# Performance work log

Measured on AMD Instinct MI355X. Metric: run time of the kernel, lower is better.

The kernel has to match this reference:

```python
"""Hybrid diffusion-backbone trunk over latent tokens with a context prefix.

Each of DEPTH layers: adaLN modulation (shift/scale/gate from SiLU(c) for latent
tokens, SiLU(c_ctx) for context tokens) -> RMSNorm -> ONE combined input projection
whose columns are partitioned among three parallel head groups
  A: 2-D neighbourhood attention (8 x 16 clamped grid window, relative position bias)
  B: windowed grouped-query attention (+-128 tokens, sink logit, 2-D axial rotary)
  C: bidirectional gated linear attention (low-rank forget gates, chunked)
-> head outputs concatenated -> ONE output projection -> gated residual;
then RMSNorm -> modulation -> ConvGLU channel mixer (centred depthwise conv, width 3)
-> gated residual. Context tokens share all weights, read only context tokens;
latent tokens read their latent neighbourhood/window/scan plus all context tokens.

Inputs:  x (BATCH, SEQ, D_MODEL), c (BATCH, D_MODEL), ctx (BATCH, CTX_LEN, D_MODEL),
         c_ctx (D_MODEL,), per-layer parameters stacked on a leading DEPTH axis.
Output:  (BATCH, SEQ, D_MODEL) latent stream after the final RMSNorm.
"""
import jax
import jax.numpy as jnp
from jax import lax

D_MODEL = 1024
BATCH = 8
SEQ = 2048
DEPTH = 2

CTX_LEN = 256
GRID_W = 64

NA_HEADS = 4
NA_HEAD_DIM = 64
NA_WIN_R = 8
NA_WIN_C = 16

WA_HEADS = 4
WA_KV_HEADS = 2
WA_HEAD_DIM = 64
WA_WINDOW = 128
WA_BLOCK = 128

GLA_HEADS = 4
GLA_DK = 64
GLA_DV = 128
GLA_GATE_RANK = 16
GLA_GATE_TAU = 16.0
GLA_CHUNK = 64

NA_WIDTH = NA_HEADS * NA_HEAD_DIM
WA_Q_WIDTH = WA_HEADS * WA_HEAD_DIM
WA_KV_WIDTH = WA_KV_HEADS * WA_HEAD_DIM
GLA_QK_WIDTH = GLA_HEADS * GLA_DK
GLA_V_WIDTH = GLA_HEADS * GLA_DV
MIX_WIDTH = NA_WIDTH + WA_Q_WIDTH + GLA_V_WIDTH
IN_WIDTH = 3 * NA_WIDTH + WA_Q_WIDTH + 2 * WA_KV_WIDTH + 2 * GLA_QK_WIDTH + 2 * GLA_V_WIDTH + 2 * GLA_GATE_RANK

FF_DIM = 2816
FF_CONV = 3

ROPE_THETA = 10000.0
EPS = 1e-6


def rms_norm(x, g):
    xf = x.astype(jnp.float32)
    y = xf * lax.rsqrt(jnp.mean(xf * xf, axis=-1, keepdims=True) + EPS)
    return (y * g.astype(jnp.float32)).astype(x.dtype)


def modulate(x, g, shift, scale):
    return rms_norm(x, g) * (1 + scale) + shift


def split_heads(a, n_heads):
    return a.reshape(a.shape[0], a.shape[1], n_heads, a.shape[2] // n_heads)


def in_split_points():
    widths = (NA_WIDTH, NA_WIDTH, NA_WIDTH, WA_Q_WIDTH, WA_KV_WIDTH, WA_KV_WIDTH,
              GLA_QK_WIDTH, GLA_QK_WIDTH, GLA_V_WIDTH, GLA_V_WIDTH, GLA_GATE_RANK)
    points, acc = [], 0
    for w in widths:
        acc += w
        points.append(acc)
    return points


def mixer_inputs(h, w_in, gate_w, gate_b):
    '''Single combined input projection, columns partitioned among the head groups.'''
    (na_q, na_k, na_v, wa_q, wa_k, wa_v, g_q, g_k, g_v, g_out, lr_f, lr_b) = jnp.split(
        h @ w_in, in_split_points(), axis=-1)

    def log_decay(lr, d):
        logit = (lr @ gate_w[d] + gate_b[d]).astype(jnp.float32)
        return split_heads(jax.nn.log_sigmoid(logit) / GLA_GATE_TAU, GLA_HEADS)

    return dict(
        na_q=split_heads(na_q, NA_HEADS), na_k=split_heads(na_k, NA_HEADS), na_v=split_heads(na_v, NA_HEADS),
        wa_q=split_heads(wa_q, WA_HEADS), wa_k=split_heads(wa_k, WA_KV_HEADS), wa_v=split_heads(wa_v, WA_KV_HEADS),
        g_q=split_heads(g_q, GLA_HEADS) * GLA_DK ** -0.5, g_k=split_heads(g_k, GLA_HEADS),
        g_v=split_heads(g_v, GLA_HEADS), g_out=g_out,
        la_f=log_decay(lr_f, 0), la_b=log_decay(lr_b, 1))


def axial_rope(n_tokens, head_dim):
    t = jnp.arange(n_tokens)
    row = (t // GRID_W).astype(jnp.float32)
    col = (t % GRID_W).astype(jnp.float32)
    n_freq = head_dim // 4
    inv = ROPE_THETA ** (-jnp.arange(n_freq, dtype=jnp.float32) / n_freq)
    ang = jnp.concatenate([row[:, None] * inv, col[:, None] * inv], axis=-1)
    return jnp.cos(ang), jnp.sin(ang)


def apply_rope(x, cos, sin):
    x1, x2 = jnp.split(x.astype(jnp.float32), 2, axis=-1)
    c, s = cos[:, None, :], sin[:, None, :]
    return jnp.concatenate([x1 * c - x2 * s, x1 * s + x2 * c], axis=-1).astype(x.dtype)


def context_attention(q, k, v, sink=None):
    '''Context queries over all context keys (no position), optional sink logit.'''
    B, L, H, Dh = q.shape
    Lk, Hkv = k.shape[1], k.shape[2]
    G = H // Hkv
    qg = q.reshape(B, L, Hkv, G, Dh)
    s = jnp.einsum('bqkgd,blkd->bkgql', qg, k).astype(jnp.float32) * Dh ** -0.5
    if sink is not None:
        s_sink = jnp.broadcast_to(sink.astype(jnp.float32).reshape(1, Hkv, G, 1, 1), s.shape[:-1] + (1,))
        s = jnp.concatenate([s, s_sink], axis=-1)
    p = jax.nn.softmax(s, axis=-1)[..., :Lk].astype(v.dtype)
    return jnp.einsum('bkgql,blkd->bqkgd', p, v).reshape(B, L, H, Dh)


def neighbourhood_attention(q, k, v, k_ctx, v_ctx, rpb):
    '''2-D neighbourhood attention over the latent grid plus all context keys.
    q, k, v: (B, S, H, Dh); k_ctx, v_ctx: (B, L, H, Dh); rpb: (H, 2*NA_WIN_R-1, 2*NA_WIN_C-1).'''
    B, S, H, Dh = q.shape
    rows = S // GRID_W
    win_r = min(NA_WIN_R, rows)
    scale = Dh ** -0.5
    qg = q.reshape(B, rows, GRID_W, H, Dh)
    kg = k.reshape(B, rows, GRID_W, H, Dh)
    vg = v.reshape(B, rows, GRID_W, H, Dh)
    col = jnp.arange(GRID_W)
    col_start = jnp.clip(col - NA_WIN_C // 2, 0, GRID_W - NA_WIN_C)
    col_idx = col_start[:, None] + jnp.arange(NA_WIN_C)[None, :]
    col_off = col_idx - col[:, None] + (NA_WIN_C - 1)
    n_nb = win_r * NA_WIN_C

    def one_row(r):
        rs = jnp.clip(r - win_r // 2, 0, rows - win_r)
        kn = lax.dynamic_slice_in_dim(kg, rs, win_r, axis=1)[:, :, col_idx]
        vn = lax.dynamic_slice_in_dim(vg, rs, win_r, axis=1)[:, :, col_idx]
        qr = lax.dynamic_index_in_dim(qg, r, axis=1, keepdims=False)
        row_off = rs + jnp.arange(win_r) - r + (NA_WIN_R - 1)
        bias = rpb[:, row_off][:, :, col_off].transpose(0, 2, 1, 3).astype(jnp.float32)
        s_nb = jnp.einsum('bqhd,brqjhd->bhqrj', qr, kn).astype(jnp.float32) * scale + bias[None]
        s_ctx = jnp.einsum('bqhd,blhd->bhql', qr, k_ctx).astype(jnp.float32) * scale
        s = jnp.concatenate([s_nb.reshape(B, H, GRID_W, n_nb), s_ctx], axis=-1)
        p = jax.nn.softmax(s, axis=-1).astype(v.dtype)
        p_nb = p[..., :n_nb].reshape(B, H, GRID_W, win_r, NA_WIN_C)
        return (jnp.einsum('bhqrj,brqjhd->bqhd', p_nb, vn)
                + jnp.einsum('bhql,blhd->bqhd', p[..., n_nb:], v_ctx))

    out = lax.map(one_row, jnp.arange(rows))
    return out.transpose(1, 0, 2, 3, 4).reshape(B, S, H, Dh)


def window_attention(q, k, v, k_ctx, v_ctx, sink):
    '''Banded-block windowed GQA (|t - s| <= WA_WINDOW) plus all context keys and a sink logit.
    q: (B, S, H, Dh); k, v: (B, S, Hkv, Dh); k_ctx, v_ctx: (B, L, Hkv, Dh); sink: (H,).'''
    B, S, H, Dh = q.shape
    Hkv = k.shape[2]
    G = H // Hkv
    nb = S // WA_BLOCK
    n_loc = 3 * WA_BLOCK
    L = k_ctx.shape[1]
    scale = Dh ** -0.5

    def band(a):
        ap = jnp.pad(a, ((0, 0), (WA_BLOCK, WA_BLOCK), (0, 0), (0, 0))).reshape(B, nb + 2, WA_BLOCK, Hkv, Dh)
        return jnp.concatenate([ap[:, :-2], ap[:, 1:-1], ap[:, 2:]], axis=2)

    kb, vb = band(k), band(v)
    qb = q.reshape(B, nb, WA_BLOCK, Hkv, G, Dh)
    s_loc = jnp.einsum('bnqkgd,bnskd->bnkgqs', qb, kb).astype(jnp.float32) * scale
    q_pos = jnp.arange(nb)[:, None] * WA_BLOCK + jnp.arange(WA_BLOCK)[None, :]
    k_pos = jnp.arange(nb)[:, None] * WA_BLOCK - WA_BLOCK + jnp.arange(n_loc)[None, :]
    valid = ((jnp.abs(q_pos[:, :, None] - k_pos[:, None, :]) <= WA_WINDOW)
             & (k_pos[:, None, :] >= 0) & (k_pos[:, None, :] < S))
    s_loc = jnp.where(valid[None, :, None, None], s_loc, -jnp.inf)
    s_ctx = jnp.einsum('bnqkgd,blkd->bnkgql', qb, k_ctx).astype(jnp.float32) * scale
    s_sink = jnp.broadcast_to(sink.astype(jnp.float32).reshape(1, 1, Hkv, G, 1, 1), s_loc.shape[:-1] + (1,))
    p = jax.nn.softmax(jnp.concatenate([s_loc, s_ctx, s_sink], axis=-1), axis=-1).astype(v.dtype)
    o = (jnp.einsum('bnkgqs,bnskd->bnqkgd', p[..., :n_loc], vb)
         + jnp.einsum('bnkgql,blkd->bnqkgd', p[..., n_loc:n_loc + L], v_ctx))
    return o.reshape(B, S, H, Dh)


def gla_chunk_scan(q, k, v, log_a, state0):
    '''Chunked gated linear attention in scan order.
    S_t = diag(alpha_t) S_{t-1} + k_t^T v_t,  o_t = q_t S_t.
    q, k, log_a: (B, T, H, Dk); v: (B, T, H, Dv); state0: (B, H, Dk, Dv) float32.'''
    B, T, H, Dk = q.shape
    Dv = v.shape[-1]
    n = T // GLA_CHUNK

    def to_chunks(a):
        return a.astype(jnp.float32).reshape(B, n, GLA_CHUNK, H, a.shape[-1]).transpose(1, 0, 3, 2, 4)

    lower_tri = jnp.tril(jnp.ones((GLA_CHUNK, GLA_CHUNK), dtype=bool))[:, :, None]

    def step(state, inp):
        qc, kc, vc, gc = inp
        b = jnp.cumsum(gc, axis=2)
        b_last = b[:, :, -1:, :]
        o_inter = jnp.einsum('bhck,bhkv->bhcv', qc * jnp.exp(b), state)
        rel = jnp.exp(jnp.where(lower_tri, b[:, :, :, None, :] - b[:, :, None, :, :], -jnp.inf))
        att = jnp.einsum('bhtk,bhsk,bhtsk->bhts', qc, kc, rel)
        o_intra = jnp.einsum('bhts,bhsv->bhtv', att, vc)
        new_state = (jnp.exp(b_last[:, :, 0, :])[..., None] * state
                     + jnp.einsum('bhsk,bhsv->bhkv', kc * jnp.exp(b_last - b), vc))
        return new_state, o_inter + o_intra

    state, o = lax.scan(step, state0, (to_chunks(q), to_chunks(k), to_chunks(v), to_chunks(log_a)))
    o = o.transpose(1, 0, 3, 2, 4).reshape(B, T, H, Dv)
    return o.astype(v.dtype), state


def gla_final_state(k, v, log_a):
    '''Final GLA state of a scan from zero over the whole sequence.'''
    b = jnp.cumsum(log_a.astype(jnp.float32), axis=1)
    w = jnp.exp(b[:, -1:] - b)
    return jnp.einsum('bthk,bthv->bhkv', k.astype(jnp.float32) * w, v.astype(jnp.float32))


def bidirectional_gla(q, k, v, la_f, la_b, q_c, k_c, v_c, la_f_c, la_b_c, need_ctx_out):
    '''One scan per direction (separate gates); each latent scan starts from that
    direction's final context state. Returns (latent output, context output or None).'''
    B = k_c.shape[0]
    zero = jnp.zeros((B, GLA_HEADS, GLA_DK, GLA_DV), jnp.float32)
    rev = lambda a: jnp.flip(a, axis=1)
    if need_ctx_out:
        oc_f, s_f = gla_chunk_scan(q_c, k_c, v_c, la_f_c, zero)
        oc_b, s_b = gla_chunk_scan(rev(q_c), rev(k_c), rev(v_c), rev(la_b_c), zero)
        o_ctx = oc_f + rev(oc_b)
    else:
        s_f = gla_final_state(k_c, v_c, la_f_c)
        s_b = gla_final_state(rev(k_c), rev(v_c), rev(la_b_c))
        o_ctx = None
    o_f, _ = gla_chunk_scan(q, k, v, la_f, s_f)
    o_b, _ = gla_chunk_scan(rev(q), rev(k), rev(v), rev(la_b), s_b)
    return o_f + rev(o_b), o_ctx


def merge_groups(o_na, o_wa, o_gla, g_out, gla_norm_g, w_out):
    '''Per-head norm and SiLU output gate for GLA, concat all head groups, one output projection.'''
    B, T = o_na.shape[:2]
    o_gla = rms_norm(o_gla, gla_norm_g).reshape(B, T, GLA_V_WIDTH) * jax.nn.silu(g_out)
    y = jnp.concatenate([o_na.reshape(B, T, NA_WIDTH), o_wa.reshape(B, T, WA_Q_WIDTH), o_gla], axis=-1)
    return y @ w_out


def conv_ffn(h, w_up, conv_w, conv_b, w_down):
    '''ConvGLU: up-projection, centred depthwise conv (width 3) on the gate branch, GELU gate.'''
    value, gate = jnp.split(h @ w_up, 2, axis=-1)
    gate = lax.conv_general_dilated(
        gate, conv_w[:, None, :].astype(gate.dtype), window_strides=(1,),
        padding=((FF_CONV // 2, FF_CONV // 2),), dimension_numbers=('NWC', 'WIO', 'NWC'),
        feature_group_count=FF_DIM) + conv_b
    return (jax.nn.gelu(gate, approximate=False) * value) @ w_down


def setup_inputs(seed: int = 0) -> dict:
    key = jax.random.key(seed)
    ks = jax.random.split(key, 20)

    def nrm(k, shape, scale):
        return jax.random.normal(k, shape, jnp.float32) * scale

    return {
        'x': nrm(ks[0], (BATCH, SEQ, D_MODEL), 1.0),
        'c': nrm(ks[1], (BATCH, D_MODEL), 1.0),
        'ctx': nrm(ks[2], (BATCH, CTX_LEN, D_MODEL), 1.0),
        'c_ctx': nrm(ks[3], (D_MODEL,), 1.0),
        'w_mod': nrm(ks[4], (DEPTH, D_MODEL, 6 * D_MODEL), 0.5 * D_MODEL ** -0.5),
        'b_mod': nrm(ks[5], (DEPTH, 6 * D_MODEL), 0.02),
        'norm1_g': 1.0 + nrm(ks[6], (DEPTH, D_MODEL), 0.05),
        'norm2_g': 1.0 + nrm(ks[7], (DEPTH, D_MODEL), 0.05),
        'w_in': nrm(ks[8], (DEPTH, D_MODEL, IN_WIDTH), D_MODEL ** -0.5),
        'na_rpb': nrm(ks[9], (DEPTH, NA_HEADS, 2 * NA_WIN_R - 1, 2 * NA_WIN_C - 1), 0.1),
        'wa_sink': nrm(ks[10], (DEPTH, WA_HEADS), 0.5),
        'gla_gate_w': nrm(ks[11], (DEPTH, 2, GLA_GATE_RANK, GLA_QK_WIDTH), GLA_GATE_RANK ** -0.5),
        'gla_gate_b': nrm(ks[12], (DEPTH, 2, GLA_QK_WIDTH), 0.1),
        'gla_norm_g': 1.0 + nrm(ks[13], (DEPTH, GLA_DV), 0.05),
        'w_out': nrm(ks[14], (DEPTH, MIX_WIDTH, D_MODEL), MIX_WIDTH ** -0.5),
        'ffn_w_up': nrm(ks[15], (DEPTH, D_MODEL, 2 * FF_DIM), D_MODEL ** -0.5),
        'ffn_conv_w': nrm(ks[16], (DEPTH, FF_CONV, FF_DIM), FF_CONV ** -0.5),
        'ffn_conv_b': nrm(ks[17], (DEPTH, FF_DIM), 0.02),
        'ffn_w_down': nrm(ks[18], (DEPTH, FF_DIM, D_MODEL), FF_DIM ** -0.5),
        'final_norm_g': 1.0 + nrm(ks[19], (D_MODEL,), 0.05),
    }


def reference(x, c, ctx, c_ctx, w_mod, b_mod, norm1_g, norm2_g, w_in, na_rpb, wa_sink,
              gla_gate_w, gla_gate_b, gla_norm_g, w_out, ffn_w_up, ffn_conv_w, ffn_conv_b,
              ffn_w_down, final_norm_g):
    S = x.shape[1]
    cos, sin = axial_rope(S, WA_HEAD_DIM)
    xc = ctx
    silu_c = jax.nn.silu(c)
    silu_cc = jax.nn.silu(c_ctx)
    for i in range(DEPTH):
        last = i == DEPTH - 1
        sh1, sc1, gt1, sh2, sc2, gt2 = jnp.split((silu_c @ w_mod[i] + b_mod[i])[:, None, :], 6, axis=-1)
        csh1, csc1, cgt1, csh2, csc2, cgt2 = jnp.split(silu_cc @ w_mod[i] + b_mod[i], 6, axis=-1)

        lat = mixer_inputs(modulate(x, norm1_g[i], sh1, sc1), w_in[i], gla_gate_w[i], gla_gate_b[i])
        cx = mixer_inputs(modulate(xc, norm1_g[i], csh1, csc1), w_in[i], gla_gate_w[i], gla_gate_b[i])

        o_na = neighbourhood_attention(lat['na_q'], lat['na_k'], lat['na_v'], cx['na_k'], cx['na_v'], na_rpb[i])
        o_wa = window_attention(apply_rope(lat['wa_q'], cos, sin), apply_rope(lat['wa_k'], cos, sin),
                                lat['wa_v'], cx['wa_k'], cx['wa_v'], wa_sink[i])
        o_gla, oc_gla = bidirectional_gla(lat['g_q'], lat['g_k'], lat['g_v'], lat['la_f'], lat['la_b'],
                                          cx['g_q'], cx['g_k'], cx['g_v'], cx['la_f'], cx['la_b'],
                                          not last)
        x = x + gt1 * merge_groups(o_na, o_wa, o_gla, lat['g_out'], gla_norm_g[i], w_out[i])

        x = x + gt2 * conv_ffn(modulate(x, norm2_g[i], sh2, sc2), ffn_w_up[i], ffn_conv_w[i], ffn_conv_b[i], ffn_w_down[i])

        if not last:
            oc_na = context_attention(cx['na_q'], cx['na_k'], cx['na_v'])
            oc_wa = context_attention(cx['wa_q'], cx['wa_k'], cx['wa_v'], wa_sink[i])
            xc = xc + cgt1 * merge_groups(oc_na, oc_wa, oc_gla, cx['g_out'], gla_norm_g[i], w_out[i])
            xc = xc + cgt2 * conv_ffn(modulate(xc, norm2_g[i], csh2, csc2), ffn_w_up[i], ffn_conv_w[i],
                                      ffn_conv_b[i], ffn_w_down[i])
    return rms_norm(x, final_norm_g)
```

## Files before the change

### kernel.hip

```cpp
#include <hip/hip_runtime.h>
#include <cstdio>
#include <cstdint>
__device__ __forceinline__ float lxor(float v, int lane, int X) { return __builtin_bit_cast(float, __builtin_amdgcn_ds_bpermute((lane ^ X) << 2, __builtin_bit_cast(int, v))); }
__device__ __forceinline__ float xmax_16_32(float v) {
    unsigned a = __builtin_bit_cast(unsigned, v), b = a;
    asm("s_nop 1\n\tv_permlane16_swap_b32 %0, %1\n\ts_nop 1" : "+v"(a), "+v"(b));
    const float m = fmaxf(__builtin_bit_cast(float, a), __builtin_bit_cast(float, b));
    a = __builtin_bit_cast(unsigned, m); b = a;
    asm("s_nop 1\n\tv_permlane32_swap_b32 %0, %1\n\ts_nop 1" : "+v"(a), "+v"(b));
    return fmaxf(__builtin_bit_cast(float, a), __builtin_bit_cast(float, b));
}
__device__ __forceinline__ float xsum_16_32(float v) {
    unsigned a = __builtin_bit_cast(unsigned, v), b = a;
    asm("s_nop 1\n\tv_permlane16_swap_b32 %0, %1\n\ts_nop 1" : "+v"(a), "+v"(b));
    const float m = __builtin_bit_cast(float, a) + __builtin_bit_cast(float, b);
    a = __builtin_bit_cast(unsigned, m); b = a;
    asm("s_nop 1\n\tv_permlane32_swap_b32 %0, %1\n\ts_nop 1" : "+v"(a), "+v"(b));
    return __builtin_bit_cast(float, a) + __builtin_bit_cast(float, b);
}
namespace pg8 {
#define PG8_LAS __attribute__((address_space(3)))
typedef unsigned short bf16_t;
typedef short bf16x8 __attribute__((ext_vector_type(8)));
typedef float f32x4 __attribute__((ext_vector_type(4)));
typedef unsigned u32x4 __attribute__((ext_vector_type(4)));
constexpr int BM = 256, BK = 64, HALF = 128, HTB = HALF * BK * 2  , STAGE_BYTES = 8 * HTB, NXCD = 8, WGM = 8;

__host__ __device__ __forceinline__ int lds_byte(int r, int c) { const int st = (r >> 4) * 2 + (c >> 5), rr = r & 15, cc = c & 31, ob = rr * 64 + cc * 2; return st * 1024 + (ob ^ (((ob >> 9) & 1) << 5)); }
__host__ __device__ __forceinline__ void stage_rc(int b, int& R, int& C) { const int st = b / 1024, sb = b % 1024, swz = sb ^ (((sb >> 9) & 1) << 5); R = (st >> 1) * 16 + swz / 64; C = (st & 1) * 32 + (swz % 64) / 2; }
__host__ __device__ __forceinline__ int perm32(int rho) { const int n = rho >> 4, i = rho & 15; return 8 * (i >> 2) + 4 * n + (i & 3); }

struct Unit { int pm, pn; };
struct Gemm { const bf16_t* A; const bf16_t* Bt; int M, N, K, Mstep, Nstep; };

struct StaticOrder {
    int nM, nN, nwg, G, c;
    __host__ __device__ void init(int M, int N, int G_, int c_) { nM = M / BM; nN = N / BM; nwg = nM * nN; G = G_; c = c_; }
    __host__ __device__ bool next(int i, Unit& u) const {
        const long L = (long)i * G + c; if (L >= nwg) return false;
        int wgid = (int)L; { const int q = nwg / NXCD, r = nwg % NXCD, xcd = wgid % NXCD, off = wgid / NXCD; wgid = (xcd < r ? xcd * (q + 1) : r * (q + 1) + (xcd - r) * q) + off; }
        const int nig = WGM * nN, gid = wgid / nig, fm = gid * WGM, gsz = (nM - fm) < WGM ? (nM - fm) : WGM;
        u.pm = fm + ((wgid % nig) % gsz); u.pn = (wgid % nig) / gsz; return true;
    }
    __device__ __forceinline__ void a_ready(const Unit&) const {}
    __device__ __forceinline__ void done(const Unit&) const {}
};

struct UpOrderH {
    StaticOrder a; int nA, nN, nTot, G, c;
    __host__ __device__ void init(int nMA, int nN_, int nHalfRows, int G_, int c_) { nN = nN_; nA = nMA * nN; nTot = nA + nHalfRows * nN; G = G_; c = c_; a.nM = nMA; a.nN = nN; a.nwg = nA; a.G = G_; a.c = c_; }
    __host__ __device__ bool next(int i, Unit& u) const {
        const int L = i * G + c; if (L >= nTot) return false;
        if (L < nA) return a.next(i, u);
        const int r = L - nA; u.pm = 1000 + r / nN; u.pn = r % nN; return true;
    }
};
__device__ __forceinline__ unsigned cvt_pk_bf16(float lo, float hi) { unsigned r; asm volatile("v_cvt_pk_bf16_f32 %0, %1, %2" : "=v"(r) : "v"(lo), "v"(hi)); return r; }
typedef float f32x2 __attribute__((ext_vector_type(2)));
__device__ __forceinline__ f32x2 gelu_pk(f32x2 v) {
    const f32x2 av = __builtin_elementwise_abs(v), d = av * 0.2316418882f + 1.0f;
    f32x2 t; t.x = __builtin_amdgcn_rcpf(d.x); t.y = __builtin_amdgcn_rcpf(d.y);
    f32x2 q = t * 0.5307027145f + (-0.7265760135f); q = q * t + 0.7107068705f; q = q * t + (-0.142248368f); q = q * t + 0.127414796f; q = q * t;
    const f32x2 s = (v * v) * (-0.72134752044f);
    f32x2 e; e.x = __builtin_amdgcn_exp2f(s.x); e.y = __builtin_amdgcn_exp2f(s.y);
    const f32x2 m = av * (q * e);
    f32x2 r; r.x = fmaxf(v.x, 0.f); r.y = fmaxf(v.y, 0.f); return r - m;
}
typedef unsigned u32x2 __attribute__((ext_vector_type(2)));
constexpr int MLAT = 16384, MCTX = 2048, MTOT = 18432, DMODEL = 1024, NZ = 3328, NUP = 5632, FFD = 2816, MODW = 6144;
__device__ __forceinline__ int seg_of(int grow) { return grow < MLAT ? (grow >> 11) : 8; }
__device__ __forceinline__ float row_rinv(const float* ssq, int grow) { return 1.0f / sqrtf(ssq[grow] * (1.0f / 1024.0f) + 1e-6f); }
__device__ __forceinline__ float logsig16(float x) {
    const float t = __builtin_amdgcn_exp2f(-fabsf(x) * 1.4426950408889634f); return (fminf(x, 0.f) * 1.4426950408889634f - __builtin_amdgcn_logf(1.0f + t)) * (1.0f / 16.0f); }

template <bool HM> struct EpiInT {
    static constexpr bool PERM = true, AFTER_DRAIN = false;
    bf16_t* Z; const float* ssq; const float* bias; const float* cosT; int row_base;
    __device__ __forceinline__ void operator()(const f32x4 (&acc)[2][2][4][2], const Unit& u, int wr, int wc, int fr, int fq) const {
        asm volatile("; epilogue: per-lane indices re-derived here, not hoisted above the K-loop" : "+v"(fr), "+v"(fq));
        const int grow0 = row_base + u.pm * (HM ? HALF : BM), seg = seg_of(grow0);
        const int col0 = u.pn * BM + wc * 32 + 8 * fq;
        const float* bs = bias + (size_t)seg * NZ;
        const bool gate = u.pn >= 11;
        const bool lat = grow0 < MLAT;
        const int a4 = 4 * (4 * (wc & 1) + fq);
        float riv[2][4];
#pragma unroll
        for (int ai = 0; ai < (HM ? 1 : 2); ++ai)
#pragma unroll
            for (int m = 0; m < 4; ++m) riv[ai][m] = ssq[grow0 + ai * HALF + wr * 64 + m * 16 + fr];
#pragma unroll
        for (int ai = 0; ai < (HM ? 1 : 2); ++ai)
#pragma unroll
            for (int m = 0; m < 4; ++m) riv[ai][m] = 1.0f / sqrtf(riv[ai][m] * (1.0f / 1024.0f) + 1e-6f);
#pragma unroll
        for (int bj = 0; bj < 2; ++bj) {
            const bool rot = (u.pn == 3) || (u.pn == 4 && bj == 0);
            const int hb = u.pn * BM + bj * HALF + (wc >> 1) * 64;
            const int cA = rot ? hb + a4 : col0 + bj * HALF, cB = rot ? hb + 32 + a4 : col0 + bj * HALF + 4;
            const f32x4 b0 = *(const f32x4*)(bs + cA), b1 = *(const f32x4*)(bs + cB);
#pragma unroll
            for (int ai = 0; ai < (HM ? 1 : 2); ++ai)
#pragma unroll
                for (int m = 0; m < 4; ++m) {
                    const int grow = grow0 + ai * HALF + wr * 64 + m * 16 + fr;
                    const float ri = riv[ai][m];
                    f32x4 v0 = acc[ai][bj][m][0] * ri + b0, v1 = acc[ai][bj][m][1] * ri + b1;
                    if (gate) {
#pragma unroll
                        for (int j = 0; j < 4; ++j) { v0[j] = logsig16(v0[j]); v1[j] = logsig16(v1[j]); }
                    }
                    if (rot && lat) { const int t = grow & 2047; const f32x4 cs = *(const f32x4*)(cosT + t * 32 + a4), sn = *(const f32x4*)(cosT + 2048 * 32 + t * 32 + a4);
                        const f32x4 o1 = v0 * cs - v1 * sn, o2 = v0 * sn + v1 * cs; v0 = o1; v1 = o2; }
                    u32x2 w0, w1; w0.x = cvt_pk_bf16(v0[0], v0[1]); w0.y = cvt_pk_bf16(v0[2], v0[3]); w1.x = cvt_pk_bf16(v1[0], v1[1]); w1.y = cvt_pk_bf16(v1[2], v1[3]);
                    if (rot) { *(u32x2*)(Z + (size_t)grow * NZ + cA) = w0; *(u32x2*)(Z + (size_t)grow * NZ + cB) = w1; }
                    else *(u32x4*)(Z + (size_t)grow * NZ + cA) = (u32x4){w0.x, w0.y, w1.x, w1.y};
                }
        }
    }
};
using EpiIn = EpiInT<false>;
template <bool HM> struct EpiUpConvT {
    static constexpr bool PERM = true, AFTER_DRAIN = true;
    bf16_t* H; const float* ssq; const float* bias; const float* cw; const float* cb; int mvalid; int rbase;
    __device__ __forceinline__ void fused(f32x4 (&a)[2][2][4][2], const Unit& u, int wr, int wc, int fr, int fq, PG8_LAS unsigned char* lds, int wid, int lane) const {
        PG8_LAS float* rinvL = (PG8_LAS float*)lds; PG8_LAS int* segL = (PG8_LAS int*)(lds + 1024); PG8_LAS unsigned char* gt = lds + 2048;
        constexpr int NR = HM ? 128 : 256;
        const int row0 = HM ? rbase + u.pm * 126 - 1 : u.pm * 254 - 1;
        const int f0 = u.pn * 128 + wc * 32 + 8 * fq;
        { const int t = wid * 64 + lane; if (t < NR) { const int grow = row0 + t; const int gc = grow < 0 ? 0 : (grow > MTOT - 1 ? MTOT - 1 : grow); rinvL[t] = row_rinv(ssq, gc); segL[t] = seg_of(gc); } }
        asm volatile("s_waitcnt vmcnt(0) lgkmcnt(0)" ::: "memory"); __builtin_amdgcn_s_barrier(); asm volatile("" ::: "memory");
        const int segA = segL[0], segB = segL[NR - 1];
        f32x4 bvA[2][2], bvB[2][2];
#pragma unroll
        for (int n = 0; n < 2; ++n) { bvA[0][n] = *(const f32x4*)(bias + (size_t)segA * NUP + f0 + 4 * n); bvA[1][n] = *(const f32x4*)(bias + (size_t)segA * NUP + FFD + f0 + 4 * n);
            bvB[0][n] = *(const f32x4*)(bias + (size_t)segB * NUP + f0 + 4 * n); bvB[1][n] = *(const f32x4*)(bias + (size_t)segB * NUP + FFD + f0 + 4 * n); }
#pragma unroll
        for (int ai = 0; ai < (HM ? 1 : 2); ++ai)
#pragma unroll
            for (int m = 0; m < 4; ++m) {
                const int lrow = ai * HALF + wr * 64 + m * 16 + fr;
                const float ri = rinvL[lrow];
                const bool isA = segL[lrow] == segA;
#pragma unroll
                for (int n = 0; n < 2; ++n) { a[ai][0][m][n] = a[ai][0][m][n] * ri + (isA ? bvA[0][n] : bvB[0][n]); a[ai][1][m][n] = a[ai][1][m][n] * ri + (isA ? bvA[1][n] : bvB[1][n]); }
                u32x4 w; w.x = cvt_pk_bf16(a[ai][1][m][0][0], a[ai][1][m][0][1]); w.y = cvt_pk_bf16(a[ai][1][m][0][2], a[ai][1][m][0][3]); w.z = cvt_pk_bf16(a[ai][1][m][1][0], a[ai][1][m][1][1]); w.w = cvt_pk_bf16(a[ai][1][m][1][2], a[ai][1][m][1][3]);
                *(PG8_LAS u32x4*)(gt + lrow * 272 + (wc * 32 + 8 * fq) * 2) = w;
            }
        asm volatile("s_waitcnt lgkmcnt(0)" ::: "memory"); __builtin_amdgcn_s_barrier(); asm volatile("" ::: "memory");
        unsigned keep[2][4][2];
#pragma unroll
        for (int n = 0; n < 2; ++n) {
            const f32x4 w0 = *(const f32x4*)(cw + f0 + 4 * n), w1 = *(const f32x4*)(cw + FFD + f0 + 4 * n), w2 = *(const f32x4*)(cw + 2 * FFD + f0 + 4 * n), cbv = *(const f32x4*)(cb + f0 + 4 * n);
#pragma unroll
            for (int ai = 0; ai < (HM ? 1 : 2); ++ai)
#pragma unroll
                for (int m = 0; m < 4; ++m) {
                    const int lrow = ai * HALF + wr * 64 + m * 16 + fr, grow = row0 + lrow;
                    int pos, len; if (grow < MLAT) { pos = grow & 2047; len = 2048; } else { pos = (grow - MLAT) & 255; len = 256; }
                    const bool hasup = (lrow > 0) && (pos > 0), hasdn = (lrow < NR - 1) && (pos < len - 1);
                    const int rup = hasup ? lrow - 1 : 475, rdn = hasdn ? lrow + 1 : 475;
                    const u32x2 gu = *(const PG8_LAS u32x2*)(gt + rup * 272 + (wc * 32 + 8 * fq + 4 * n) * 2), gd = *(const PG8_LAS u32x2*)(gt + rdn * 272 + (wc * 32 + 8 * fq + 4 * n) * 2);
                    const unsigned guw[2] = {gu.x, gu.y}, gdw[2] = {gd.x, gd.y};
                    unsigned ow[2];
#pragma unroll
                    for (int q = 0; q < 2; ++q) {
                        const f32x2 u2 = {__builtin_bit_cast(float, guw[q] << 16), __builtin_bit_cast(float, guw[q] & 0xffff0000u)};
                        const f32x2 d2 = {__builtin_bit_cast(float, gdw[q] << 16), __builtin_bit_cast(float, gdw[q] & 0xffff0000u)};
                        const f32x2 own2 = {a[ai][1][m][n][2 * q], a[ai][1][m][n][2 * q + 1]}, val2 = {a[ai][0][m][n][2 * q], a[ai][0][m][n][2 * q + 1]};
                        const f32x2 w0p = {w0[2 * q], w0[2 * q + 1]}, w1p = {w1[2 * q], w1[2 * q + 1]}, w2p = {w2[2 * q], w2[2 * q + 1]}, cbp = {cbv[2 * q], cbv[2 * q + 1]};
                        f32x2 x2 = w0p * u2 + cbp; x2 = w1p * own2 + x2; x2 = w2p * d2 + x2;
                        const f32x2 o2 = gelu_pk(x2) * val2;
                        ow[q] = cvt_pk_bf16(o2.x, o2.y);
                    }
                    if (n == 0) { keep[ai][m][0] = ow[0]; keep[ai][m][1] = ow[1]; }
                    else if (lrow >= 1 && lrow <= NR - 2 && grow < mvalid) *(u32x4*)(H + (size_t)grow * FFD + f0) = (u32x4){keep[ai][m][0], keep[ai][m][1], ow[0], ow[1]};
                    asm volatile("" ::: "memory");
                }
        }
        asm volatile("s_waitcnt lgkmcnt(0)" ::: "memory"); __builtin_amdgcn_s_barrier(); asm volatile("" ::: "memory");
    }
};
using EpiUpConv = EpiUpConvT<false>;
struct OneUnit {
    Unit u;
    __device__ __forceinline__ bool next(int i, Unit& o) const { if (i != 0) return false; o = u; return true; }
    __device__ __forceinline__ void a_ready(const Unit&) const {}
    __device__ __forceinline__ void done(const Unit&) const {}
};
template <bool INF32, bool HM = false, bool HN = false> struct EpiResT {
    static constexpr bool PERM = true, AFTER_DRAIN = false;
    const float* xin_lat; const float* xin_ctx; const bf16_t* xbin; bf16_t* xbout;
    const float* gt; const float* gn; const float* scn; bf16_t* XM; float* ssq; int row_base;
    __device__ __forceinline__ void operator()(const f32x4 (&acc)[2][2][4][2], const Unit& u, int wr, int wc, int fr, int fq) const {
        asm volatile("; epilogue: per-lane indices re-derived here, not hoisted above the K-loop" : "+v"(fr), "+v"(fq));
        const int grow0 = row_base + u.pm * (HM ? HALF : BM), seg = seg_of(grow0);
        const bool lat = grow0 < MLAT;
        const float* xin = INF32 ? (lat ? xin_lat + (size_t)grow0 * DMODEL : xin_ctx + (size_t)(grow0 - MLAT) * DMODEL) : nullptr;
        const bf16_t* xbi = INF32 ? nullptr : xbin + (size_t)grow0 * DMODEL;
        bf16_t* xbo = xbout + (size_t)grow0 * DMODEL;
        const int col0 = u.pn * (HN ? HALF : BM) + wc * 32 + 8 * fq;
        float ss[2][4];
#pragma unroll
        for (int ai = 0; ai < 2; ++ai)
#pragma unroll
            for (int m = 0; m < 4; ++m) ss[ai][m] = 0.f;
        f32x4 xa[2][2], xb[2][2];
        bf16_t* xmb = XM + (size_t)grow0 * DMODEL;
#define ER_LOAD(dst, bj_, ai_, mp_) do { _Pragma("unroll") for (int mm = 0; mm < 2; ++mm) { const unsigned off = (unsigned)(((ai_) * HALF + wr * 64 + (2 * (mp_) + mm) * 16 + fr) * DMODEL + col0 + (bj_) * HALF); \
        if constexpr (INF32) { dst[mm][0] = *(const f32x4*)(xin + off); dst[mm][1] = *(const f32x4*)(xin + off + 4); } \
        else { const u32x4 q_ = *(const u32x4*)(xbi + off); dst[mm][0] = __builtin_bit_cast(f32x4, q_); } } } while (0)
#define ER_DO(src, bj_, ai_, mp_) do { const int c = col0 + (bj_) * HALF; \
        _Pragma("unroll") for (int mm = 0; mm < 2; ++mm) { const int m = 2 * (mp_) + mm; const int lrow = (ai_) * HALF + wr * 64 + m * 16 + fr; const unsigned off = (unsigned)(lrow * DMODEL + c); \
            f32x4 xo0, xo1; \
            if constexpr (INF32) { xo0 = src[mm][0]; xo1 = src[mm][1]; } \
            else { const u32x4 q_ = __builtin_bit_cast(u32x4, src[mm][0]); \
                xo0 = (f32x4){__builtin_bit_cast(float, q_.x << 16), __builtin_bit_cast(float, q_.x & 0xffff0000u), __builtin_bit_cast(float, q_.y << 16), __builtin_bit_cast(float, q_.y & 0xffff0000u)}; \
                xo1 = (f32x4){__builtin_bit_cast(float, q_.z << 16), __builtin_bit_cast(float, q_.z & 0xffff0000u), __builtin_bit_cast(float, q_.w << 16), __builtin_bit_cast(float, q_.w & 0xffff0000u)}; } \
            const f32x4 xn0 = xo0 + gtv[bj_][0] * acc[ai_][bj_][m][0], xn1 = xo1 + gtv[bj_][1] * acc[ai_][bj_][m][1]; \
            { u32x4 w; w.x = cvt_pk_bf16(xn0[0], xn0[1]); w.y = cvt_pk_bf16(xn0[2], xn0[3]); w.z = cvt_pk_bf16(xn1[0], xn1[1]); w.w = cvt_pk_bf16(xn1[2], xn1[3]); *(u32x4*)(xbo + off) = w; } \
            ss[ai_][m] += ((xn0[0] * xn0[0] + xn0[1] * xn0[1]) + (xn0[2] * xn0[2] + xn0[3] * xn0[3])) + ((xn1[0] * xn1[0] + xn1[1] * xn1[1]) + (xn1[2] * xn1[2] + xn1[3] * xn1[3])); \
            if (gn) { const f32x4 xm0 = xn0 * gmv[bj_][0], xm1 = xn1 * gmv[bj_][1]; u32x4 w; w.x = cvt_pk_bf16(xm0[0], xm0[1]); w.y = cvt_pk_bf16(xm0[2], xm0[3]); w.z = cvt_pk_bf16(xm1[0], xm1[1]); w.w = cvt_pk_bf16(xm1[2], xm1[3]); \
                *(u32x4*)(xmb + off) = w; } } } while (0)
        f32x4 gtv[2][2], gmv[2][2];
#define ER_MODV(bj_) do { _Pragma("unroll") for (int n = 0; n < 2; ++n) { const int c = col0 + (bj_) * HALF + 4 * n; gtv[bj_][n] = *(const f32x4*)(gt + (size_t)seg * MODW + c); \
        gmv[bj_][n] = gn ? *(const f32x4*)(gn + c) * (*(const f32x4*)(scn + (size_t)seg * MODW + c) + 1.0f) : (f32x4){0.f, 0.f, 0.f, 0.f}; } } while (0)
        ER_MODV(0);
        ER_LOAD(xa, 0, 0, 0);
#define ER_STEP(cur, nxt, bj_, ai_, mp_, nbj_, nai_, nmp_) do { ER_LOAD(nxt, nbj_, nai_, nmp_); asm volatile("" ::: "memory"); ER_DO(cur, bj_, ai_, mp_); asm volatile("" ::: "memory"); } while (0)
        if constexpr (HM && HN) {
            ER_STEP(xa, xb, 0, 0, 0, 0, 0, 1);
            ER_DO(xb, 0, 0, 1);
        } else if constexpr (HM) {
            ER_STEP(xa, xb, 0, 0, 0, 0, 0, 1);
            ER_MODV(1);
            ER_STEP(xb, xa, 0, 0, 1, 1, 0, 0);
            ER_STEP(xa, xb, 1, 0, 0, 1, 0, 1);
            ER_DO(xb, 1, 0, 1);
        } else {
        ER_STEP(xa, xb, 0, 0, 0, 0, 0, 1);
        ER_STEP(xb, xa, 0, 0, 1, 0, 1, 0);
        ER_STEP(xa, xb, 0, 1, 0, 0, 1, 1);
        ER_MODV(1);
        ER_STEP(xb, xa, 0, 1, 1, 1, 0, 0);
        ER_STEP(xa, xb, 1, 0, 0, 1, 0, 1);
        ER_STEP(xb, xa, 1, 0, 1, 1, 1, 0);
        ER_STEP(xa, xb, 1, 1, 0, 1, 1, 1);
        ER_DO(xb, 1, 1, 1);
        }
#undef ER_STEP
#undef ER_MODV
#undef ER_LOAD
#undef ER_DO
#pragma unroll
        for (int ai = 0; ai < (HM ? 1 : 2); ++ai)
#pragma unroll
            for (int m = 0; m < 4; ++m) {
                const int lrow = ai * HALF + wr * 64 + m * 16 + fr;
                const float s = xsum_16_32(ss[ai][m]);
                if (fq == 0) __hip_atomic_fetch_add(ssq + (grow0 + lrow), s, __ATOMIC_RELAXED, __HIP_MEMORY_SCOPE_AGENT);
            }
    }
};
template <class Epi, class Sched, bool ALIGN_EPI = false, bool SP2 = false, bool HALFM = false, bool HALFN = false>
__device__ __forceinline__ void gemm_phase(PG8_LAS unsigned char* lds, const Gemm g, const Sched& S, const Epi& E, const int tid) {
    const int wid = __builtin_amdgcn_readfirstlane(tid >> 6), lane = tid & 63, wr = wid >> 2, wc = wid & 3, fr = lane & 15, fq = lane >> 4;
    const int K = g.K, nt = K / BK;
    unsigned voffA[2], voffB[2];
#pragma unroll
    for (int i = 0; i < 2; ++i) { int R, C; stage_rc(tid * 16 + i * 8192, R, C); const int Rb = Epi::PERM ? ((R & ~31) + perm32(R & 31)) : R;
        voffA[i] = (unsigned)(R * K + C) * 2u; voffB[i] = (unsigned)(Rb * K + C) * 2u; }
    const size_t kstep = (size_t)(BK * 2);
    const size_t hstep = (size_t)HALF * K * 2;
    const size_t tstep = g.Nstep ? (size_t)g.Nstep * K * 2 : 2 * hstep, tstepA = (size_t)g.Mstep * K * 2;
    const unsigned ldsw = (unsigned)wid * 1024u;
    const int aoff = lds_byte(wr * 64 + fr, fq * 8), boff = lds_byte(wc * 32 + fr, fq * 8);
#define PG8_SA(b, h) (((b) * 2 + (h)) * HTB)
#define PG8_SB(b, h) ((4 + (b) * 2 + (h)) * HTB)
#define PG8_STAGE(bufoff, gbase, voff) do { _Pragma("unroll") for (int _i = 0; _i < 2; ++_i) \
        __builtin_amdgcn_global_load_lds((const unsigned*)((const char*)(gbase) + (voff)[_i]), (PG8_LAS unsigned*)(lds + (bufoff) + ldsw + _i * 8192), 16, 0, 0); } while (0)
#define PG8_LDA(dst, b, h) do { _Pragma("unroll") for (int m = 0; m < 4; ++m) _Pragma("unroll") for (int k = 0; k < 2; ++k) dst[m][k] = *(const PG8_LAS bf16x8*)(lds + PG8_SA(b, h) + aoff + m * 2048 + k * 1024); } while (0)
#define PG8_LDB(dst, b, h) do { _Pragma("unroll") for (int n = 0; n < 2; ++n) _Pragma("unroll") for (int k = 0; k < 2; ++k) dst[n][k] = *(const PG8_LAS bf16x8*)(lds + PG8_SB(b, h) + boff + n * 2048 + k * 1024); } while (0)
#define PG8_MMA(ai, bj, At, Bt) do { __builtin_amdgcn_s_setprio(1); _Pragma("unroll") for (int m = 0; m < 4; ++m) _Pragma("unroll") for (int n = 0; n < 2; ++n) _Pragma("unroll") for (int k = 0; k < 2; ++k) \
        acc[ai][bj][m][n] = __builtin_amdgcn_mfma_f32_16x16x32_bf16(Bt[n][k], At[m][k], acc[ai][bj][m][n], 0, 0, 0); __builtin_amdgcn_s_setprio(0); } while (0)
#define PG8_WAIT_V(n) asm volatile("s_waitcnt vmcnt(" #n ")" ::: "memory")
#define PG8_WAIT_L(n) asm volatile("s_waitcnt lgkmcnt(" #n ")" ::: "memory")
#define PG8_BAR __builtin_amdgcn_s_barrier()
#define PG8_SCHED __builtin_amdgcn_sched_barrier(0)
    Unit cur, nxt; int ui = 0;
    if (!S.next(0, cur)) return;
    f32x4 acc[2][2][4][2];
#pragma unroll
    for (int a = 0; a < 2; ++a)
#pragma unroll
        for (int b = 0; b < 2; ++b)
#pragma unroll
            for (int m = 0; m < 4; ++m)
#pragma unroll
                for (int n = 0; n < 2; ++n) acc[a][b][m][n] = (f32x4){0.f, 0.f, 0.f, 0.f};
    bf16x8 At[4][2], B0[2][2], B1[2][2];
    const char* cA = (const char*)g.A + (size_t)cur.pm * tstepA; const char* cB = (const char*)g.Bt + (size_t)cur.pn * tstep;
    S.a_ready(cur);
    if constexpr (SP2) {
        PG8_STAGE(PG8_SB(0, 0), cB, voffB); PG8_STAGE(PG8_SB(0, 1), cB + hstep, voffB); PG8_STAGE(PG8_SA(0, 0), cA, voffA); PG8_STAGE(PG8_SA(0, 1), cA + hstep, voffA);
        if (wr == 1) PG8_BAR;
        PG8_WAIT_V(2); PG8_BAR;
        PG8_STAGE(PG8_SB(1, 0), cB + kstep, voffB); PG8_STAGE(PG8_SA(1, 0), cA + kstep, voffA); PG8_STAGE(PG8_SB(1, 1), cB + hstep + kstep, voffB);
        PG8_WAIT_V(6); PG8_BAR;
    } else {
        PG8_STAGE(PG8_SB(0, 0), cB, voffB); PG8_STAGE(PG8_SA(0, 0), cA, voffA); PG8_STAGE(PG8_SB(0, 1), cB + hstep, voffB); PG8_STAGE(PG8_SA(0, 1), cA + hstep, voffA);
        if (wr == 1) PG8_BAR;
        PG8_WAIT_V(4); PG8_BAR;
        PG8_STAGE(PG8_SB(1, 0), cB + kstep, voffB); PG8_STAGE(PG8_SA(1, 0), cA + kstep, voffA); PG8_STAGE(PG8_SB(1, 1), cB + hstep + kstep, voffB);
        PG8_WAIT_V(6); PG8_BAR;
    }
    for (;;) {
        const bool has_next = S.next(ui + 1, nxt);
        const char* nA = has_next ? (const char*)g.A + (size_t)nxt.pm * tstepA : cA; const char* nB = has_next ? (const char*)g.Bt + (size_t)nxt.pn * tstep : cB;
        for (int t = 0; t < nt; t += 2) {
            const bool last = (t == nt - 2);
            const char* a1 = cA + (size_t)(t + 1) * kstep;
            const char* a2 = last ? nA : cA + (size_t)(t + 2) * kstep; const char* b2 = last ? nB : cB + (size_t)(t + 2) * kstep;
            const char* a3 = a2 + kstep; const char* b3 = b2 + kstep;
            if (last && has_next) S.a_ready(nxt);
            if constexpr (SP2) {
            PG8_LDB(B0, 0, 0); if constexpr (!HALFN) PG8_LDB(B1, 0, 1); PG8_SCHED; PG8_LDA(At, 0, 0); PG8_STAGE(PG8_SA(1, 1), a1 + hstep, voffA);
            PG8_WAIT_V(8); PG8_WAIT_L(0); PG8_BAR; PG8_MMA(0, 0, At, B0); if constexpr (!HALFN) PG8_MMA(0, 1, At, B1); PG8_BAR; PG8_SCHED;
            if constexpr (!HALFM) PG8_LDA(At, 0, 1); PG8_STAGE(PG8_SB(0, 0), b2, voffB); PG8_STAGE(PG8_SB(0, 1), b2 + hstep, voffB); PG8_STAGE(PG8_SA(0, 0), a2, voffA);
            PG8_WAIT_V(8); PG8_WAIT_L(0); PG8_BAR; if constexpr (!HALFM) { PG8_MMA(1, 0, At, B0); PG8_MMA(1, 1, At, B1); } PG8_BAR; PG8_SCHED;
            PG8_LDB(B0, 1, 0); if constexpr (!HALFN) PG8_LDB(B1, 1, 1); PG8_SCHED; PG8_LDA(At, 1, 0); PG8_STAGE(PG8_SA(0, 1), a2 + hstep, voffA);
            PG8_WAIT_V(8); PG8_WAIT_L(0); PG8_BAR; PG8_MMA(0, 0, At, B0); if constexpr (!HALFN) PG8_MMA(0, 1, At, B1); PG8_BAR; PG8_SCHED;
            if constexpr (!HALFM) PG8_LDA(At, 1, 1); PG8_STAGE(PG8_SB(1, 0), b3, voffB); PG8_STAGE(PG8_SB(1, 1), b3 + hstep, voffB); PG8_STAGE(PG8_SA(1, 0), a3, voffA);
            PG8_WAIT_V(8); PG8_WAIT_L(0); PG8_BAR; if constexpr (!HALFM) { PG8_MMA(1, 0, At, B0); PG8_MMA(1, 1, At, B1); } PG8_BAR; PG8_SCHED;
            } else {
            PG8_LDB(B0, 0, 0); PG8_SCHED; PG8_LDA(At, 0, 0); PG8_STAGE(PG8_SA(1, 1), a1 + hstep, voffA);
            PG8_WAIT_L(8); PG8_BAR; PG8_WAIT_L(0); PG8_MMA(0, 0, At, B0); PG8_BAR; PG8_SCHED;
            PG8_LDB(B1, 0, 1); PG8_STAGE(PG8_SB(0, 0), b2, voffB);
            PG8_BAR; PG8_WAIT_L(0); PG8_MMA(0, 1, At, B1); PG8_BAR;
            PG8_LDA(At, 0, 1); PG8_STAGE(PG8_SA(0, 0), a2, voffA);
            PG8_BAR; PG8_WAIT_L(0); PG8_MMA(1, 0, At, B0); PG8_BAR; PG8_SCHED;
            PG8_STAGE(PG8_SB(0, 1), b2 + hstep, voffB);
            PG8_WAIT_V(6); PG8_BAR; PG8_MMA(1, 1, At, B1); PG8_BAR;
            PG8_LDB(B0, 1, 0); PG8_SCHED; PG8_LDA(At, 1, 0); PG8_STAGE(PG8_SA(0, 1), a2 + hstep, voffA);
            PG8_WAIT_L(8); PG8_BAR; PG8_WAIT_L(0); PG8_MMA(0, 0, At, B0); PG8_BAR; PG8_SCHED;
            PG8_LDB(B1, 1, 1); PG8_STAGE(PG8_SB(1, 0), b3, voffB);
            PG8_BAR; PG8_WAIT_L(0); PG8_MMA(0, 1, At, B1); PG8_BAR;
            PG8_LDA(At, 1, 1); PG8_STAGE(PG8_SA(1, 0), a3, voffA);
            PG8_BAR; PG8_WAIT_L(0); PG8_MMA(1, 0, At, B0); PG8_BAR; PG8_SCHED;
            PG8_STAGE(PG8_SB(1, 1), b3 + hstep, voffB);
            PG8_WAIT_V(6); PG8_BAR; PG8_MMA(1, 1, At, B1); PG8_BAR;
            }
        }
        if constexpr (ALIGN_EPI) { if (wr == 0) PG8_BAR; }
        if constexpr (!Epi::AFTER_DRAIN) { E(acc, cur, wr, wc, fr, fq); S.done(cur); }
        if (!has_next) break;
#pragma unroll
        for (int a = 0; a < 2; ++a)
#pragma unroll
            for (int b = 0; b < 2; ++b)
#pragma unroll
                for (int m = 0; m < 4; ++m)
#pragma unroll
                    for (int n = 0; n < 2; ++n) acc[a][b][m][n] = (f32x4){0.f, 0.f, 0.f, 0.f};
        cur = nxt; cA = nA; cB = nB; ++ui;
        if constexpr (ALIGN_EPI) { if (wr == 1) PG8_BAR; }
    }
    PG8_WAIT_V(0);
    if constexpr (!ALIGN_EPI) { if (wr == 0) PG8_BAR; }
    PG8_BAR;
    if constexpr (Epi::AFTER_DRAIN) { E.fused(acc, cur, wr, wc, fr, fq, lds, wid, lane); S.done(cur); }
#undef PG8_SA
#undef PG8_SB
#undef PG8_STAGE
#undef PG8_LDA
#undef PG8_LDB
#undef PG8_MMA
#undef PG8_WAIT_V
#undef PG8_WAIT_L
#undef PG8_BAR
#undef PG8_SCHED
}
}
using pg8::MLAT; using pg8::MCTX; using pg8::MTOT; using pg8::DMODEL; using pg8::NZ; using pg8::NUP; using pg8::FFD; using pg8::MODW;
constexpr int NWAVES = 8, NTHREADS = 512, DEPTH = 2, NSEG = 9, NINSRC = 2848;
constexpr int LDS_BYTES = 147456;
constexpr int RING_BYTES = 131072;
constexpr int MISC_OFF = LDS_BYTES - 256;
#ifndef MK_ONE_LAUNCH
#define MK_ONE_LAUNCH 0
#endif
constexpr int ZC_NAQ = 0, ZC_NAK = 256, ZC_NAV = 512, ZC_WAQ = 768, ZC_WAK = 1024, ZC_WAV = 1152, ZC_GQ = 1280, ZC_GK = 1536, ZC_GV = 1792, ZC_GO = 2304, ZC_GF = 2816, ZC_GB = 3072;
constexpr size_t MiB = 1u << 20, KiB = 1u << 10;
constexpr size_t WS_CTL = 0, CTL_ZERO_BYTES = 1 * MiB;
constexpr size_t WS_MOD = 1 * MiB;
constexpr size_t WS_BIN = 1536 * KiB;
constexpr size_t WS_BUP = 1792 * KiB;
constexpr size_t WS_SSQA = 64 * KiB, WS_SSQB = 160 * KiB;
constexpr size_t WS_ROPE = 3456 * KiB;
constexpr size_t WS_WIN = 4 * MiB;
constexpr size_t WS_WOUT = 17 * MiB;
constexpr size_t WS_WUP = 21 * MiB;
constexpr size_t WS_WDN = 43 * MiB;
constexpr size_t WS_XC = 54 * MiB;
constexpr size_t WS_XM = 62 * MiB;
constexpr size_t WS_Y = 98 * MiB;
constexpr size_t WS_Z = 134 * MiB;
constexpr size_t WS_END = 251 * MiB;
constexpr int CW_BAR = 4096;
constexpr int CW_UPC = 12288;
constexpr int CW_QUEUE = 8192;

#define GAS __attribute__((address_space(1)))
#define LAS __attribute__((address_space(3)))
typedef unsigned short bf16;
typedef unsigned v4u __attribute__((ext_vector_type(4)));
typedef unsigned v2u __attribute__((ext_vector_type(2)));
typedef float f32x4 __attribute__((ext_vector_type(4)));
#define LDS_WAIT() asm volatile("s_waitcnt lgkmcnt(0)" ::: "memory")
__device__ __forceinline__ unsigned f2bf(float f) { unsigned u = __builtin_bit_cast(unsigned, f); return (u + 0x7fffu + ((u >> 16) & 1u)) >> 16; }
__device__ __forceinline__ unsigned pk2(float lo, float hi) { return f2bf(lo) | (f2bf(hi) << 16); }
__device__ __forceinline__ float bflo(unsigned w) { return __builtin_bit_cast(float, w << 16); }
__device__ __forceinline__ float bfhi(unsigned w) { return __builtin_bit_cast(float, w & 0xffff0000u); }
__device__ __forceinline__ float bf1(bf16 b) { return __builtin_bit_cast(float, (unsigned)b << 16); }
__device__ __forceinline__ float dpp_add(float v, int ctrl_sel) {
    const int x = __builtin_bit_cast(int, v); int y;
    if (ctrl_sel == 0) y = __builtin_amdgcn_update_dpp(x, x, 0xB1, 0xF, 0xF, true);
    else if (ctrl_sel == 1) y = __builtin_amdgcn_update_dpp(x, x, 0x4E, 0xF, 0xF, true);
    else if (ctrl_sel == 2) y = __builtin_amdgcn_update_dpp(x, x, 0x141, 0xF, 0xF, true);
    else y = __builtin_amdgcn_update_dpp(x, x, 0x140, 0xF, 0xF, true);
    return v + __builtin_bit_cast(float, y);
}
__device__ __forceinline__ float wave_sum(float v, int lane) {
    (void)lane;
    v = dpp_add(v, 0); v = dpp_add(v, 1); v = dpp_add(v, 2); v = dpp_add(v, 3);
    return xsum_16_32(v);
}
__device__ __forceinline__ float wave_max(float v, int lane) {
#pragma unroll
    for (int o = 1; o < 64; o <<= 1) v = fmaxf(v, lxor(v, lane, o));
    return v;
}
#define XB_TMO      128
#define XB_XCNT(j)  (256  + 64 * (j))
#define XB_XSUB(j)  (1280 + 64 * (j))
#define XB_XGEN(j)  (2304 + 64 * (j))
#define XB_TOP      3328
#define XB_TOPGEN   3392
#define XCD_BAR_WORDS 3456
#define XB_SPIN_CAP (1u << 18)

__device__ __forceinline__ unsigned xb_ld(unsigned* p)              { return __hip_atomic_load(p, __ATOMIC_RELAXED, __HIP_MEMORY_SCOPE_AGENT); }
__device__ __forceinline__ unsigned xb_add(unsigned* p, unsigned v) { return __hip_atomic_fetch_add(p, v, __ATOMIC_RELAXED, __HIP_MEMORY_SCOPE_AGENT); }
__device__ __forceinline__ unsigned xb_xcc_id() { return (unsigned)__builtin_amdgcn_s_getreg((3 << 11) | 20) & 0xFu; }
#define XB_SPIN(cond, bar) do { unsigned _sp = 0; while (cond) { __builtin_amdgcn_s_sleep(1); \
    if ((++_sp & 255u) == 0u) { if (xb_ld(&(bar)[XB_TMO])) break; if (_sp > XB_SPIN_CAP) { atomicAdd(&(bar)[XB_TMO], 1u); break; } } } } while (0)

struct XcdBarrier {
    unsigned* bar; unsigned x;
    volatile LAS unsigned* st;
};

__device__ __forceinline__ XcdBarrier xcd_barrier_post(unsigned* bar, volatile LAS unsigned* st) {
    XcdBarrier b; b.bar = bar; b.x = xb_xcc_id(); b.st = st;
    if (threadIdx.x == 0) (void)xb_add(&bar[XB_XCNT(b.x)], 1u);
    return b;
}
__device__ __forceinline__ void xcd_barrier_complete(unsigned* bar, unsigned x, unsigned& nloc, unsigned& nx) {
    const unsigned G = gridDim.x * gridDim.y * gridDim.z;
    unsigned sum, cnt, mine, sp = 0u;
    for (;;) {
        sum = 0u; cnt = 0u; mine = 0u;
#pragma unroll
        for (unsigned j = 0; j < 16; ++j) { const unsigned c = xb_ld(&bar[XB_XCNT(j)]); sum += c; cnt += (c > 0u) ? 1u : 0u; mine = (j == x) ? c : mine; }
        if (sum == G) break;
        __builtin_amdgcn_s_sleep(1);
        if ((++sp & 255u) == 0u) { if (xb_ld(&bar[XB_TMO])) break; if (sp > XB_SPIN_CAP) { atomicAdd(&bar[XB_TMO], 1u); break; } }
    }
    nloc = mine > 0u ? mine : 1u; nx = cnt > 0u ? cnt : 1u;
}

__device__ __forceinline__ void xcd_barrier(const XcdBarrier& b, int wave_id) {
    int ln_; asm volatile("v_mbcnt_lo_u32_b32 %0, -1, 0\n\tv_mbcnt_hi_u32_b32 %0, -1, %0" : "=v"(ln_));
    const bool leader_thread = (wave_id == 0) && (ln_ == 0);
    asm volatile("s_waitcnt vmcnt(0)" ::: "memory");
    __syncthreads();
    if (leader_thread) {
        unsigned* bar = b.bar; unsigned bx_ = b.x; asm volatile("; barrier roots re-derived at every call (no per-lane address registers live across phases)" : "+s"(bar), "+s"(bx_));
        __builtin_amdgcn_s_waitcnt(0);
        unsigned nloc = b.st[0], nx = b.st[1];
        if (nloc == 0u) { xcd_barrier_complete(bar, bx_, nloc, nx); b.st[0] = nloc; b.st[1] = nx; }
        const unsigned old = xb_add(&bar[XB_XSUB(bx_)], 1u);
        const unsigned gen = old / nloc;
        if (old + 1u == (gen + 1u) * nloc) {
            __builtin_amdgcn_fence(__ATOMIC_RELEASE, "agent");
            asm volatile("buffer_inv sc1" ::: "memory");
            asm volatile("s_waitcnt vmcnt(0)" ::: "memory");
            const unsigned og = xb_add(&bar[XB_TOP], 1u);
            const unsigned tg = og / nx;
            if (og + 1u == (tg + 1u) * nx) xb_add(&bar[XB_TOPGEN], 1u);
            else XB_SPIN(xb_ld(&bar[XB_TOPGEN]) == tg, bar);
            xb_add(&bar[XB_XGEN(bx_)], 1u);
            __builtin_amdgcn_fence(__ATOMIC_ACQUIRE, "workgroup");
        } else {
            asm volatile("s_waitcnt vmcnt(0)\n\tbuffer_inv sc1" ::: "memory");
            XB_SPIN(xb_ld(&bar[XB_XGEN(bx_)]) == gen, bar);
            asm volatile("s_waitcnt vmcnt(0)" ::: "memory");
            __builtin_amdgcn_fence(__ATOMIC_ACQUIRE, "workgroup");
        }
    }
    __syncthreads();
}

__device__ __forceinline__ void cnt_signal(unsigned* cnt, int tid) {
    asm volatile("s_waitcnt vmcnt(0)" ::: "memory");
    __syncthreads();
    if (tid == 0) {
        __builtin_amdgcn_fence(__ATOMIC_RELEASE, "agent");
        asm volatile("s_waitcnt vmcnt(0)" ::: "memory");
        (void)xb_add(cnt, 1u);
    }
}
__device__ __forceinline__ void cnt_wait(unsigned* cnt, unsigned target, int tid) {
    if (tid == 0) {
        unsigned sp = 0u;
        while (xb_ld(cnt) < target && ++sp < (1u << 24)) __builtin_amdgcn_s_sleep(2);
        __builtin_amdgcn_fence(__ATOMIC_ACQUIRE, "agent");
        asm volatile("s_waitcnt vmcnt(0)" ::: "memory");
    }
    __syncthreads();
}

typedef short bf16x8 __attribute__((ext_vector_type(8)));
typedef short s16x4 __attribute__((ext_vector_type(4)));
typedef short v4i16_t __attribute__((ext_vector_type(4)));
constexpr int VS_STRIDE = 160;
constexpr int VS_BYTES = 64 * VS_STRIDE;
constexpr float LOG2E = 1.4426950408889634f;
__device__ __forceinline__ float ex2(float x) { return __builtin_amdgcn_exp2f(x); }
__device__ __forceinline__ unsigned cvtpk(float lo, float hi) { typedef float f2 __attribute__((ext_vector_type(2))); typedef __bf16 b2 __attribute__((ext_vector_type(2))); f2 v = {lo, hi}; b2 b = __builtin_convertvector(v, b2); return __builtin_bit_cast(unsigned, b); }
__device__ __forceinline__ __amdgpu_buffer_rsrc_t z_rsrc(const bf16* Z) { return __builtin_amdgcn_make_buffer_rsrc((void*)Z, 0, (int)((size_t)MTOT * NZ * 2), 0x00020000); }
__device__ __forceinline__ void load_k(const bf16* Z, const int (&krow)[4], int kcol, int lane, bf16x8 (&kf)[8]) {
    const __amdgpu_buffer_rsrc_t rs = z_rsrc(Z); const int vo = (lane & 15) * (NZ * 2) + (lane >> 4) * 16;
#pragma unroll
    for (int T = 0; T < 4; ++T) { const int so = krow[T] * (NZ * 2) + kcol * 2;
        kf[2 * T] = __builtin_bit_cast(bf16x8, __builtin_amdgcn_raw_buffer_load_b128(rs, vo, so, 0)); kf[2 * T + 1] = __builtin_bit_cast(bf16x8, __builtin_amdgcn_raw_buffer_load_b128(rs, vo, so + 64, 0)); }
}
__device__ __forceinline__ void load_v(const bf16* Z, const int (&krow)[4], int vcol, int lane, v4u (&vr)[8]) {
    const __amdgpu_buffer_rsrc_t rs = z_rsrc(Z); const int vo = (lane >> 3) * (NZ * 2) + (lane & 7) * 16;
#pragma unroll
    for (int T = 0; T < 4; ++T)
#pragma unroll
        for (int i = 0; i < 2; ++i) vr[2 * T + i] = __builtin_amdgcn_raw_buffer_load_b128(rs, vo, (krow[T] + 8 * i) * (NZ * 2) + vcol * 2, 0);
}
__device__ __forceinline__ void stage_v(LAS unsigned char* vs, int lane, const v4u (&vr)[8]) {
#pragma unroll
    for (int T = 0; T < 4; ++T)
#pragma unroll
        for (int i = 0; i < 2; ++i) *(LAS v4u*)(vs + (16 * T + 8 * i + (lane >> 3)) * VS_STRIDE + (lane & 7) * 16) = vr[2 * T + i];
}
template <bool RAW> __device__ __forceinline__ void softmax_pv(LAS unsigned char* vs, int lane, f32x4 (&s)[4], f32x4 (&o)[4], float& m, float& l, float csc) {
    float mx = fmaxf(fmaxf(fmaxf(s[0][0], s[0][1]), fmaxf(s[0][2], s[0][3])), fmaxf(fmaxf(s[1][0], s[1][1]), fmaxf(s[1][2], s[1][3])));
    mx = fmaxf(mx, fmaxf(fmaxf(fmaxf(s[2][0], s[2][1]), fmaxf(s[2][2], s[2][3])), fmaxf(fmaxf(s[3][0], s[3][1]), fmaxf(s[3][2], s[3][3]))));
    mx = xmax_16_32(mx);
    if (RAW) mx *= csc;
    const float mn = fmaxf(m, mx), alpha = ex2(m - mn); m = mn;
    float ls = 0.f;
#pragma unroll
    for (int T = 0; T < 4; ++T)
#pragma unroll
        for (int r = 0; r < 4; ++r) { s[T][r] = RAW ? ex2(__builtin_fmaf(s[T][r], csc, -mn)) : ex2(s[T][r] - mn); ls += s[T][r]; }
    l = l * alpha + ls;
#pragma unroll
    for (int dt = 0; dt < 4; ++dt) o[dt] = o[dt] * alpha;
    v4u pw[2];
#pragma unroll
    for (int ks = 0; ks < 2; ++ks) { pw[ks].x = cvtpk(s[2 * ks][0], s[2 * ks][1]); pw[ks].y = cvtpk(s[2 * ks][2], s[2 * ks][3]); pw[ks].z = cvtpk(s[2 * ks + 1][0], s[2 * ks + 1][1]); pw[ks].w = cvtpk(s[2 * ks + 1][2], s[2 * ks + 1][3]); }
    const int g = lane >> 4, qq = (lane & 15) >> 2, p = lane & 3;
    const LAS unsigned char* vb = vs + (4 * g + qq) * VS_STRIDE + 8 * p;
#pragma unroll
    for (int dt = 0; dt < 4; ++dt)
#pragma unroll
        for (int ks = 0; ks < 2; ++ks) {
            const s16x4 lo = __builtin_bit_cast(s16x4, __builtin_amdgcn_ds_read_tr16_b64_v4i16((LAS v4i16_t*)(vb + (32 * ks) * VS_STRIDE + 32 * dt)));
            const s16x4 hi = __builtin_bit_cast(s16x4, __builtin_amdgcn_ds_read_tr16_b64_v4i16((LAS v4i16_t*)(vb + (32 * ks + 16) * VS_STRIDE + 32 * dt)));
            const bf16x8 va = (bf16x8){lo[0], lo[1], lo[2], lo[3], hi[0], hi[1], hi[2], hi[3]};
            o[dt] = __builtin_amdgcn_mfma_f32_16x16x32_bf16(va, __builtin_bit_cast(bf16x8, pw[ks]), o[dt], 0, 0, 0);
        }
}
__device__ __forceinline__ void qk4(const bf16x8 (&kf)[8], const bf16x8 (&qf)[2], f32x4 (&s)[4]) {
#pragma unroll
    for (int T = 0; T < 4; ++T) { f32x4 z = (f32x4){0.f, 0.f, 0.f, 0.f};
        z = __builtin_amdgcn_mfma_f32_16x16x32_bf16(kf[2 * T], qf[0], z, 0, 0, 0);
        s[T] = __builtin_amdgcn_mfma_f32_16x16x32_bf16(kf[2 * T + 1], qf[1], z, 0, 0, 0); }
}
__device__ __forceinline__ void attn_store(bf16* Y, int row0, int ycol, int lane, const f32x4 (&o)[4], float l) {
    l = xsum_16_32(l);
    const float rl = 1.0f / l; const int q = lane & 15, g = lane >> 4;
#pragma unroll
    for (int dt = 0; dt < 4; ++dt) { v2u w; w.x = cvtpk(o[dt][0] * rl, o[dt][1] * rl); w.y = cvtpk(o[dt][2] * rl, o[dt][3] * rl);
        *(v2u*)(Y + (size_t)(row0 + q) * 1024 + ycol + 16 * dt + 4 * g) = w; }
}
__device__ __forceinline__ void load_q(const bf16* Z, int row0, int qcol, int lane, bf16x8 (&qf)[2]) {
    const bf16* p = Z + (size_t)(row0 + (lane & 15)) * NZ + qcol + 8 * (lane >> 4);
    qf[0] = *(const bf16x8*)p; qf[1] = *(const bf16x8*)(p + 32);
}
__device__ __forceinline__ void na_unit(const bf16* Z, bf16* Y, const LAS float* rpbL, LAS unsigned char* vs, int lane, int unit, int h) {
    const bool lat = unit < MLAT / 16;
    const int row0 = unit * 16;
    int b, r = 0, c0 = 0; if (lat) { b = row0 >> 11; const int t0 = row0 & 2047; r = t0 >> 6; c0 = t0 & 63; } else b = (row0 - MLAT) >> 8;
    const int rs = min(max(r - 4, 0), 24), u0 = min(max(c0 - 8, 0), 32);
    const int q = lane & 15, g = lane >> 4, c = c0 + q, cs = min(max(c - 8, 0), 48);
    const float csc = 0.125f * LOG2E;
    bf16x8 qf[2]; load_q(Z, row0, ZC_NAQ + h * 64, lane, qf);
    int coff[2][4];
#pragma unroll
    for (int hf = 0; hf < 2; ++hf)
#pragma unroll
        for (int rg = 0; rg < 4; ++rg) { const int kc = u0 + 16 * hf + 4 * g + rg; coff[hf][rg] = ((kc >= cs) && (kc < cs + 16)) ? kc - c + 15 : 31; }
    f32x4 o[4]; float m = -1e30f, l = 0.f;
#pragma unroll
    for (int dt = 0; dt < 4; ++dt) o[dt] = (f32x4){0.f, 0.f, 0.f, 0.f};
    const int nch = lat ? 8 : 4, nloc = lat ? 4 : 0;
    int krow[4]; bf16x8 kA[8], kB[8]; v4u vA[8], vB[8];
#define NA_KROW(ch) do { if ((ch) < nloc) { _Pragma("unroll") for (int T = 0; T < 4; ++T) krow[T] = b * 2048 + (rs + 2 * (ch) + (T >> 1)) * 64 + u0 + 16 * (T & 1); } \
                         else { _Pragma("unroll") for (int T = 0; T < 4; ++T) krow[T] = MLAT + b * 256 + 64 * ((ch) - nloc) + 16 * T; } } while (0)
#define NA_STEP(ch_, kX, vX) do { const int ch = (ch_); f32x4 s[4]; qk4(kX, qf, s); \
        if (ch + 2 < nch) { NA_KROW(ch + 2); load_k(Z, krow, ZC_NAK + h * 64, lane, kX); } \
        if (ch < nloc) { _Pragma("unroll") for (int T = 0; T < 4; ++T) { const int wrow = rs + 2 * ch + (T >> 1); const LAS float* bp = rpbL + (h * 15 + (wrow - r + 7)) * 32; \
                _Pragma("unroll") for (int rg = 0; rg < 4; ++rg) s[T][rg] = __builtin_fmaf(s[T][rg], csc, bp[coff[T & 1][rg]]); } } \
        stage_v(vs, lane, vX); \
        if (ch + 2 < nch) load_v(Z, krow, ZC_NAV + h * 64, lane, vX); \
        if (ch < nloc) softmax_pv<false>(vs, lane, s, o, m, l, csc); else softmax_pv<true>(vs, lane, s, o, m, l, csc); } while (0)
    NA_KROW(0); load_k(Z, krow, ZC_NAK + h * 64, lane, kA); load_v(Z, krow, ZC_NAV + h * 64, lane, vA);
    NA_KROW(1); load_k(Z, krow, ZC_NAK + h * 64, lane, kB); load_v(Z, krow, ZC_NAV + h * 64, lane, vB);
    for (int c2 = 0; c2 < nch; c2 += 2) { NA_STEP(c2, kA, vA); NA_STEP(c2 + 1, kB, vB); }
#undef NA_STEP
#undef NA_KROW
    attn_store(Y, row0, h * 64, lane, o, l);
}
__device__ __forceinline__ void wa_unit(const bf16* Z, bf16* Y, const float* sink, LAS unsigned char* vs, int lane, int unit, int kvh) {
    const bool lat = unit < MLAT / 16;
    const int row0 = unit * 16;
    int b, t0 = 0; if (lat) { b = row0 >> 11; t0 = row0 & 2047; } else b = (row0 - MLAT) >> 8;
    const int q = lane & 15, g = lane >> 4, t = t0 + q;
    const float csc = 0.125f * LOG2E;
    bf16x8 qf0[2], qf1[2]; load_q(Z, row0, ZC_WAQ + (2 * kvh) * 64, lane, qf0); load_q(Z, row0, ZC_WAQ + (2 * kvh + 1) * 64, lane, qf1);
    f32x4 o0[4], o1[4];
    float m0 = sink[2 * kvh] * LOG2E, m1 = sink[2 * kvh + 1] * LOG2E, l0 = (g == 0) ? 1.f : 0.f, l1 = l0;
#pragma unroll
    for (int dt = 0; dt < 4; ++dt) { o0[dt] = (f32x4){0.f, 0.f, 0.f, 0.f}; o1[dt] = (f32x4){0.f, 0.f, 0.f, 0.f}; }
    const int nch = lat ? 9 : 4, nloc = lat ? 17 : 0, nreal = lat ? 33 : 16;
    int krow[4]; bf16x8 kf[8]; v4u vr[8];
#define WA_KROW(ch) do { _Pragma("unroll") for (int T = 0; T < 4; ++T) { const int j = 4 * (ch) + T; int kr; \
        if (j < nloc) { const int s0 = t0 - 128 + 16 * j; kr = b * 2048 + min(max(s0, 0), 2032); } else { const int jc = min(j - nloc, 15); kr = MLAT + b * 256 + 16 * jc; } krow[T] = kr; } } while (0)
    WA_KROW(0); load_k(Z, krow, ZC_WAK + kvh * 64, lane, kf); load_v(Z, krow, ZC_WAV + kvh * 64, lane, vr);
    for (int ch = 0; ch < nch; ++ch) {
        f32x4 sa[4], sb[4]; qk4(kf, qf0, sa); qk4(kf, qf1, sb);
        if (ch + 1 < nch) { WA_KROW(ch + 1); load_k(Z, krow, ZC_WAK + kvh * 64, lane, kf); }
#pragma unroll
        for (int T = 0; T < 4; ++T) { const int j = 4 * ch + T;
            bool tv;
            if (j < nloc) { const int s0 = t0 - 128 + 16 * j; tv = (s0 >= 0) && (s0 < 2048); } else tv = j < nreal;
            if (!tv) { sa[T] = (f32x4){-INFINITY, -INFINITY, -INFINITY, -INFINITY}; sb[T] = sa[T]; }
            else if (lat && (j == 0 || j == 16)) {
#pragma unroll
                for (int rg = 0; rg < 4; ++rg) { const bool ok = (j == 0) ? (4 * g + rg >= q) : (4 * g + rg <= q); sa[T][rg] = ok ? sa[T][rg] : -INFINITY; sb[T][rg] = ok ? sb[T][rg] : -INFINITY; }
            }
        }
        stage_v(vs, lane, vr);
        if (ch + 1 < nch) load_v(Z, krow, ZC_WAV + kvh * 64, lane, vr);
        softmax_pv<true>(vs, lane, sa, o0, m0, l0, csc);
        softmax_pv<true>(vs, lane, sb, o1, m1, l1, csc);
    }
#undef WA_KROW
    attn_store(Y, row0, 256 + (2 * kvh) * 64, lane, o0, l0);
    attn_store(Y, row0, 256 + (2 * kvh + 1) * 64, lane, o1, l1);
}

constexpr int AT_NS = 5, AT_STAGE = 16384, AT_RING = AT_NS * AT_STAGE;
__device__ __forceinline__ void at_dma(const bf16* Z, LAS unsigned char* stage, int wave, int lane, int tokrow, int kcol, int vcol) {
    const __amdgpu_buffer_rsrc_t rs = z_rsrc(Z); const int vo = (lane >> 3) * (NZ * 2) + (((lane & 7) ^ (lane >> 3)) << 4);
    __builtin_amdgcn_raw_ptr_buffer_load_lds(rs, (LAS unsigned*)(stage + wave * 1024), 16, vo, tokrow * (NZ * 2) + kcol * 2, 0, 0);
    __builtin_amdgcn_raw_ptr_buffer_load_lds(rs, (LAS unsigned*)(stage + 8192 + wave * 1024), 16, vo, tokrow * (NZ * 2) + vcol * 2, 0, 0);
}
#define AT_WAITV(n) asm volatile("s_waitcnt vmcnt(" #n ")" ::: "memory")
__device__ __forceinline__ void at_kfrag(const LAS unsigned char* const (&sk)[4], const int (&kb)[4], int lane, bf16x8 (&kf)[8]) {
    const int key = lane & 15, g = lane >> 4;
#pragma unroll
    for (int T = 0; T < 4; ++T) { const LAS unsigned char* p = sk[T] + (kb[T] + key) * 128;
        kf[2 * T] = *(const LAS bf16x8*)(p + ((g ^ (key & 7)) << 4)); kf[2 * T + 1] = *(const LAS bf16x8*)(p + (((g + 4) ^ (key & 7)) << 4)); }
}
template <bool RAW> __device__ __forceinline__ void softmax1(int lane, f32x4 (&s)[4], f32x4 (&o)[4], float& m, float& l, float csc, v4u (&pw)[2]) {
    float mx = fmaxf(fmaxf(fmaxf(s[0][0], s[0][1]), fmaxf(s[0][2], s[0][3])), fmaxf(fmaxf(s[1][0], s[1][1]), fmaxf(s[1][2], s[1][3])));
    mx = fmaxf(mx, fmaxf(fmaxf(fmaxf(s[2][0], s[2][1]), fmaxf(s[2][2], s[2][3])), fmaxf(fmaxf(s[3][0], s[3][1]), fmaxf(s[3][2], s[3][3]))));
    mx = xmax_16_32(mx);
    if (RAW) mx *= csc;
    const float mn = fmaxf(m, mx), alpha = ex2(m - mn); m = mn;
    float ls = 0.f;
#pragma unroll
    for (int T = 0; T < 4; ++T)
#pragma unroll
        for (int r = 0; r < 4; ++r) { s[T][r] = RAW ? ex2(__builtin_fmaf(s[T][r], csc, -mn)) : ex2(s[T][r] - mn); ls += s[T][r]; }
    l = l * alpha + ls;
#pragma unroll
    for (int dt = 0; dt < 4; ++dt) o[dt] = o[dt] * alpha;
#pragma unroll
    for (int ks = 0; ks < 2; ++ks) { pw[ks].x = cvtpk(s[2 * ks][0], s[2 * ks][1]); pw[ks].y = cvtpk(s[2 * ks][2], s[2 * ks][3]); pw[ks].z = cvtpk(s[2 * ks + 1][0], s[2 * ks + 1][1]); pw[ks].w = cvtpk(s[2 * ks + 1][2], s[2 * ks + 1][3]); }
}
__device__ __forceinline__ void at_pv(const LAS unsigned char* sv0, const LAS unsigned char* sv1, int v00, int v01, int lane, const v4u (&pw)[2], f32x4 (&o)[4]) {
    const int g = lane >> 4, qq = (lane & 15) >> 2, p = lane & 3, r7 = (4 * g + qq) & 7;
    const LAS unsigned char* vb0 = sv0 + (v00 + 4 * g + qq) * 128 + (p & 1) * 8; const LAS unsigned char* vb1 = sv1 + (v01 + 4 * g + qq) * 128 + (p & 1) * 8;
#pragma unroll
    for (int dt = 0; dt < 4; ++dt) {
        const int sw = (((p >> 1) + 2 * dt) ^ r7) << 4;
#pragma unroll
        for (int ks = 0; ks < 2; ++ks) { const LAS unsigned char* vb = ks ? vb1 : vb0;
            const s16x4 lo = __builtin_bit_cast(s16x4, __builtin_amdgcn_ds_read_tr16_b64_v4i16((LAS v4i16_t*)(vb + sw)));
            const s16x4 hi = __builtin_bit_cast(s16x4, __builtin_amdgcn_ds_read_tr16_b64_v4i16((LAS v4i16_t*)(vb + 16 * 128 + sw)));
            const bf16x8 va = (bf16x8){lo[0], lo[1], lo[2], lo[3], hi[0], hi[1], hi[2], hi[3]};
            o[dt] = __builtin_amdgcn_mfma_f32_16x16x32_bf16(va, __builtin_bit_cast(bf16x8, pw[ks]), o[dt], 0, 0, 0);
        }
    }
}
__device__ __forceinline__ void wa_block(const bf16* Z, bf16* Y, const float* sink, LAS unsigned char* ring, int lane, int wave, int b, int blk, int kvh) {
    const bool lat = blk < 16; const int t0b = 128 * blk, t0 = t0b + 16 * wave;
    const int row0 = lat ? b * 2048 + t0 : MLAT + b * 256 + 128 * (blk - 16) + 16 * wave;
    const int q = lane & 15, g = lane >> 4;
    const float csc = 0.125f * LOG2E;
    bf16x8 qf0[2], qf1[2]; load_q(Z, row0, ZC_WAQ + (2 * kvh) * 64, lane, qf0); load_q(Z, row0, ZC_WAQ + (2 * kvh + 1) * 64, lane, qf1);
    asm volatile("" ::: "memory");
    f32x4 o0[4], o1[4]; int g0_ = g; asm volatile("; per-unit" : "+v"(g0_));
    float m0 = sink[2 * kvh] * LOG2E, m1 = sink[2 * kvh + 1] * LOG2E, l0 = (g0_ == 0) ? 1.f : 0.f, l1 = l0;
#pragma unroll
    for (int dt = 0; dt < 4; ++dt) { o0[dt] = (f32x4){0.f, 0.f, 0.f, 0.f}; o1[dt] = (f32x4){0.f, 0.f, 0.f, 0.f}; }
    const int nloc = lat ? 6 : 0, nch = nloc + 4;
    const int kcol = ZC_WAK + kvh * 64, vcol = ZC_WAV + kvh * 64;
#define WB_TOK(c) ((c) < nloc ? b * 2048 + min(max(t0b - 128 + 64 * (c) + 16 * (wave >> 1), 0), 2032) + 8 * (wave & 1) : MLAT + b * 256 + 64 * ((c) - nloc) + 8 * wave)
    at_dma(Z, ring, wave, lane, WB_TOK(0), kcol, vcol); at_dma(Z, ring + AT_STAGE, wave, lane, WB_TOK(1), kcol, vcol);
    int st = 0, st2 = 2;
    for (int i = 0; i < nch; ++i) {
        if (i + 2 < nch) { at_dma(Z, ring + st2 * AT_STAGE, wave, lane, WB_TOK(i + 2), kcol, vcol); AT_WAITV(4); } else if (i + 1 < nch) AT_WAITV(2); else AT_WAITV(0);
        __builtin_amdgcn_s_barrier(); asm volatile("" ::: "memory");
        bool tv[4]; bool any = false;
#pragma unroll
        for (int T = 0; T < 4; ++T) { const int j = 4 * i + T; if (i < nloc) { const int jr = j - wave, s0 = t0b - 128 + 16 * j; tv[T] = (jr >= 0) && (jr <= 16) && (s0 >= 0) && (s0 < 2048); } else tv[T] = true; any = any || tv[T]; }
        if (any) {
            const LAS unsigned char* sk = ring + st * AT_STAGE;
            const LAS unsigned char* const ska[4] = {sk, sk, sk, sk}; const int kb[4] = {0, 16, 32, 48};
            bf16x8 kf[8]; at_kfrag(ska, kb, lane, kf);
            f32x4 sa[4], sb[4]; v4u pa[2], pb[2]; qk4(kf, qf0, sa); qk4(kf, qf1, sb);
#pragma unroll
            for (int T = 0; T < 4; ++T) { const int jr = 4 * i + T - wave;
                if (!tv[T]) { sa[T] = (f32x4){-INFINITY, -INFINITY, -INFINITY, -INFINITY}; sb[T] = sa[T]; }
                else if (i < nloc && (jr == 0 || jr == 16)) {
#pragma unroll
                    for (int rg = 0; rg < 4; ++rg) { const bool ok = (jr == 0) ? (4 * g + rg >= q) : (4 * g + rg <= q); sa[T][rg] = ok ? sa[T][rg] : -INFINITY; sb[T][rg] = ok ? sb[T][rg] : -INFINITY; }
                }
            }
            softmax1<true>(lane, sa, o0, m0, l0, csc, pa); softmax1<true>(lane, sb, o1, m1, l1, csc, pb);
            at_pv(sk + 8192, sk + 8192, 0, 32, lane, pa, o0); at_pv(sk + 8192, sk + 8192, 0, 32, lane, pb, o1);
            asm volatile("s_waitcnt lgkmcnt(0)" ::: "memory");
        }
        st = (st == AT_NS - 1) ? 0 : st + 1; st2 = (st2 == AT_NS - 1) ? 0 : st2 + 1;
    }
#undef WB_TOK
    attn_store(Y, row0, 256 + (2 * kvh) * 64, lane, o0, l0);
    attn_store(Y, row0, 256 + (2 * kvh + 1) * 64, lane, o1, l1);
    asm volatile("s_waitcnt lgkmcnt(0)" ::: "memory"); __builtin_amdgcn_s_barrier(); asm volatile("" ::: "memory");
}
__device__ __forceinline__ void na_block(const bf16* Z, bf16* Y, const LAS float* rpbL, LAS unsigned char* ring, int lane, int wave, int b, int blk, int h) {
    const bool lat = blk < 16;
    const int r = lat ? 2 * blk + (wave >> 2) : 0, c0 = lat ? 16 * (wave & 3) : 0;
    const int row0 = lat ? b * 2048 + r * 64 + c0 : MLAT + b * 256 + 128 * (blk - 16) + 16 * wave;
    const int rsA = min(max(2 * blk - 4, 0), 24), rsB = min(max(2 * blk + 1 - 4, 0), 24);
    const int rs = min(max(r - 4, 0), 24), u0 = min(max(c0 - 8, 0), 32);
    const int nrow = lat ? rsB - rsA + 8 : 0, nch = nrow + 4, off = rs - rsA;
    const int q = lane & 15, g = lane >> 4, c = c0 + q, cs = min(max(c - 8, 0), 48);
    const float csc = 0.125f * LOG2E;
    bf16x8 qf[2]; load_q(Z, row0, ZC_NAQ + h * 64, lane, qf);
    asm volatile("" ::: "memory");
    int coff[2][4];
#pragma unroll
    for (int hf = 0; hf < 2; ++hf)
#pragma unroll
        for (int rg = 0; rg < 4; ++rg) { const int kc = u0 + 16 * hf + 4 * g + rg; coff[hf][rg] = ((kc >= cs) && (kc < cs + 16)) ? kc - c + 15 : 31; }
    f32x4 o[4]; float m = -1e30f, l = 0.f;
#pragma unroll
    for (int dt = 0; dt < 4; ++dt) o[dt] = (f32x4){0.f, 0.f, 0.f, 0.f};
    const int kcol = ZC_NAK + h * 64, vcol = ZC_NAV + h * 64;
#define NB_TOK(ci) ((ci) < nrow ? b * 2048 + (rsA + (ci)) * 64 + 8 * wave : MLAT + b * 256 + 64 * ((ci) - nrow) + 8 * wave)
    at_dma(Z, ring, wave, lane, NB_TOK(0), kcol, vcol); at_dma(Z, ring + AT_STAGE, wave, lane, NB_TOK(1), kcol, vcol);
    int st = 0, st2 = 2, stp = AT_NS - 1;
    for (int i = 0; i < nch; ++i) {
        if (i + 2 < nch) { at_dma(Z, ring + st2 * AT_STAGE, wave, lane, NB_TOK(i + 2), kcol, vcol); AT_WAITV(4); } else if (i + 1 < nch) AT_WAITV(2); else AT_WAITV(0);
        __builtin_amdgcn_s_barrier(); asm volatile("" ::: "memory");
        const LAS unsigned char* sc = ring + st * AT_STAGE; const LAS unsigned char* sp = ring + stp * AT_STAGE;
        if (i < nrow) {
            const int d = i - 1 - off;
            if (d >= 0 && d <= 6 && (d & 1) == 0) {
                const int k = d >> 1;
                const LAS unsigned char* const ska[4] = {sp, sp, sc, sc}; const int kb[4] = {u0, u0 + 16, u0, u0 + 16};
                bf16x8 kf[8]; at_kfrag(ska, kb, lane, kf);
                f32x4 s[4]; v4u pw[2]; qk4(kf, qf, s);
#pragma unroll
                for (int T = 0; T < 4; ++T) { const int wrow = rs + 2 * k + (T >> 1); const LAS float* bp = rpbL + (h * 15 + (wrow - r + 7)) * 32;
#pragma unroll
                    for (int rg = 0; rg < 4; ++rg) s[T][rg] = __builtin_fmaf(s[T][rg], csc, bp[coff[T & 1][rg]]); }
                softmax1<false>(lane, s, o, m, l, csc, pw);
                at_pv(sp + 8192, sc + 8192, u0, u0, lane, pw, o);
                asm volatile("s_waitcnt lgkmcnt(0)" ::: "memory");
            }
        } else {
            const LAS unsigned char* const ska[4] = {sc, sc, sc, sc}; const int kb[4] = {0, 16, 32, 48};
            bf16x8 kf[8]; at_kfrag(ska, kb, lane, kf);
            f32x4 s[4]; v4u pw[2]; qk4(kf, qf, s);
            softmax1<true>(lane, s, o, m, l, csc, pw);
            at_pv(sc + 8192, sc + 8192, 0, 32, lane, pw, o);
            asm volatile("s_waitcnt lgkmcnt(0)" ::: "memory");
        }
        stp = st; st = (st == AT_NS - 1) ? 0 : st + 1; st2 = (st2 == AT_NS - 1) ? 0 : st2 + 1;
    }
#undef NB_TOK
    attn_store(Y, row0, h * 64, lane, o, l);
    asm volatile("s_waitcnt lgkmcnt(0)" ::: "memory"); __builtin_amdgcn_s_barrier(); asm volatile("" ::: "memory");
}

typedef float f32x16 __attribute__((ext_vector_type(16)));
#define MFMA32(a, b, c) __builtin_amdgcn_mfma_f32_32x32x16_bf16((a), (b), (c), 0, 0, 0)
constexpr int GIM_STRIDE = 192;
constexpr int GL_GIM = 0, GL_QIM = 12288, GL_KRI = 21504, GL_EVP = 30720;
constexpr int GL_SB = 31232, GL_SBSZ = 35328;
constexpr int GL_QF = 0, GL_KF = 8192, GL_KIM = 16384, GL_EV = 28672, GL_XF = 29184;
constexpr int GL_VIM = GL_SB + 2 * GL_SBSZ;
constexpr int GL_FLAG = GL_VIM + 4 * 4096;
constexpr int GL_END = GL_FLAG + 256;
constexpr unsigned GL_SPIN_CAP = 1u << 22;
__device__ __forceinline__ s16x4 trr(const LAS unsigned char* p) { return __builtin_bit_cast(s16x4, __builtin_amdgcn_ds_read_tr16_b64_v4i16((LAS v4i16_t*)p)); }
__device__ __forceinline__ bf16x8 mk8(s16x4 lo, s16x4 hi) { return (bf16x8){lo[0], lo[1], lo[2], lo[3], hi[0], hi[1], hi[2], hi[3]}; }
__device__ __forceinline__ bf16x8 pack8(const f32x16& x, int s) {
    v4u w; w.x = cvtpk(x[8 * s], x[8 * s + 1]); w.y = cvtpk(x[8 * s + 2], x[8 * s + 3]); w.z = cvtpk(x[8 * s + 4], x[8 * s + 5]); w.w = cvtpk(x[8 * s + 6], x[8 * s + 7]);
    return __builtin_bit_cast(bf16x8, w);
}
__device__ __forceinline__ unsigned lds_ld(volatile LAS unsigned* p) { return *p; }
__device__ __forceinline__ void gla_chunk_rows(int c, int b, int dir, bool& isctx, int& rbase) {
    isctx = c < 4;
    const int ci = (dir == 0) ? (isctx ? c : c - 4) : (isctx ? 3 - c : 31 - (c - 4));
    const int base_row = isctx ? MLAT + b * 256 + ci * 64 : b * 2048 + ci * 64;
    rbase = dir ? base_row + 63 : base_row;
}
__device__ __forceinline__ void gla_prep(const bf16* Z, int b, int h, int dir, int it, LAS unsigned char* L, int lane) {
    LAS unsigned char* gim = L + it * 15616; LAS unsigned char* qim = gim + 6144; LAS unsigned char* kri = qim + 4608; LAS float* evp = (LAS float*)(kri + 4608);
    volatile LAS unsigned* flag = (volatile LAS unsigned*)(L + GL_FLAG);
    const int r = lane & 31, hh = lane >> 5, rh = (lane >> 4) & 1, qq = (lane & 15) >> 2, p4 = lane & 3;
    const int gcol = (dir ? ZC_GB : ZC_GF) + h * 64, qcol = ZC_GQ + h * 64, kcol = ZC_GK + h * 64;
    const int a_off = qq * GIM_STRIDE + (16 * rh + 4 * p4) * 2;
    const __amdgpu_buffer_rsrc_t zrs = __builtin_amdgcn_make_buffer_rsrc((void*)Z, 0, (int)((size_t)MTOT * NZ * 2), 0x00020000);
    const int vo8 = (dir ? 7 - (lane >> 3) : (lane >> 3)) * (NZ * 2) + (lane & 7) * 16;
    v4u gld[4], qld[4], kld[4];
#define GLA_LOAD_RAW(cc) do { bool ic_; int rb_; gla_chunk_rows((cc), b, dir, ic_, rb_); _Pragma("unroll") for (int i = 0; i < 4; ++i) { const int p0 = 32 * it + 8 * i; const int so = (dir ? rb_ - p0 - 7 : rb_ + p0) * (NZ * 2); \
        gld[i] = __builtin_amdgcn_raw_buffer_load_b128(zrs, vo8, so + gcol * 2, 0); qld[i] = __builtin_amdgcn_raw_buffer_load_b128(zrs, vo8, so + qcol * 2, 0); kld[i] = __builtin_amdgcn_raw_buffer_load_b128(zrs, vo8, so + kcol * 2, 0); } } while (0)
    GLA_LOAD_RAW(0);
    for (int c = 0; c < 36; ++c) {
#pragma unroll
        for (int i = 0; i < 4; ++i) { *(LAS v4u*)(gim + (8 * i + (lane >> 3)) * GIM_STRIDE + (lane & 7) * 16) = gld[i];
            *(LAS v4u*)(qim + (8 * i + (lane >> 3)) * 144 + (lane & 7) * 16) = qld[i]; *(LAS v4u*)(kri + (8 * i + (lane >> 3)) * 144 + (lane & 7) * 16) = kld[i]; }
        if (c + 1 < 36) GLA_LOAD_RAW(c + 1);
        bf16x8 mm[2], mr;
#pragma unroll
        for (int s = 0; s < 2; ++s)
#pragma unroll
            for (int jj = 0; jj < 8; ++jj) { const int j = 16 * s + 8 * hh + jj; mm[s][jj] = (it == 0) ? ((j > r) ? (short)0xBF80 : (short)0) : ((j <= r) ? (short)0x3F80 : (short)0); }
#pragma unroll
        for (int jj = 0; jj < 8; ++jj) mr[jj] = (r == 0) ? (short)0x3F80 : (short)0;
        bf16x8 qf[2][2], kf[2][2];
#pragma unroll
        for (int dt = 0; dt < 2; ++dt) {
            bf16x8 ga[2];
#pragma unroll
            for (int s = 0; s < 2; ++s) { const LAS unsigned char* p = gim + (16 * s + 8 * hh) * GIM_STRIDE + dt * 64 + a_off; ga[s] = mk8(trr(p), trr(p + 4 * GIM_STRIDE)); }
            f32x16 z16;
#pragma unroll
            for (int i = 0; i < 16; ++i) z16[i] = 0.f;
            f32x16 C = MFMA32(ga[0], mm[0], z16); C = MFMA32(ga[1], mm[1], C);
            if (it == 0) {
                f32x16 R = MFMA32(ga[0], mr, z16); R = MFMA32(ga[1], mr, R);
                if (r == 0) {
#pragma unroll
                    for (int g = 0; g < 4; ++g) *(LAS f32x4*)(evp + 32 * dt + 8 * g + 4 * hh) = (f32x4){ex2(R[4 * g]), ex2(R[4 * g + 1]), ex2(R[4 * g + 2]), ex2(R[4 * g + 3])};
                }
            } else if (r == 31) {
#pragma unroll
                for (int g = 0; g < 4; ++g) *(LAS f32x4*)(evp + 32 * dt + 8 * g + 4 * hh) = (f32x4){ex2(C[4 * g]), ex2(C[4 * g + 1]), ex2(C[4 * g + 2]), ex2(C[4 * g + 3])};
            }
            f32x16 qt, kt;
#pragma unroll
            for (int g = 0; g < 4; ++g) {
                const v2u qw = *(const LAS v2u*)(qim + r * 144 + (32 * dt + 8 * g + 4 * hh) * 2), kw = *(const LAS v2u*)(kri + r * 144 + (32 * dt + 8 * g + 4 * hh) * 2);
                const float qv[4] = {bflo(qw.x), bfhi(qw.x), bflo(qw.y), bfhi(qw.y)}, kv[4] = {bflo(kw.x), bfhi(kw.x), bflo(kw.y), bfhi(kw.y)};
#pragma unroll
                for (int e = 0; e < 4; ++e) { const float cc = C[4 * g + e]; const float eq = ex2(cc), ek = ex2(-cc);
                    qt[4 * g + e] = qv[e] * eq * 0.125f; kt[4 * g + e] = kv[e] * ek; }
            }
            qf[dt][0] = pack8(qt, 0); qf[dt][1] = pack8(qt, 1); kf[dt][0] = pack8(kt, 0); kf[dt][1] = pack8(kt, 1);
        }
        const int bsel = c & 1; LAS unsigned char* sb = L + GL_SB + bsel * GL_SBSZ;
        { unsigned spins = 0;
          for (;;) { const unsigned d0 = lds_ld(flag + 4 + 4 * bsel), d1 = lds_ld(flag + 5 + 4 * bsel), d2 = lds_ld(flag + 6 + 4 * bsel), d3 = lds_ld(flag + 7 + 4 * bsel);
              const unsigned need = (unsigned)(c > 1 ? c - 1 : 0);
              if ((d0 >= need && d1 >= need && d2 >= need && d3 >= need) || ++spins > GL_SPIN_CAP) break; __builtin_amdgcn_s_sleep(1); } }
        asm volatile("" ::: "memory");
#pragma unroll
        for (int dt = 0; dt < 2; ++dt)
#pragma unroll
            for (int s = 0; s < 2; ++s) {
                *(LAS bf16x8*)(sb + GL_QF + ((it * 2 + dt) * 2 + s) * 1024 + lane * 16) = qf[dt][s]; *(LAS bf16x8*)(sb + GL_KF + ((it * 2 + dt) * 2 + s) * 1024 + lane * 16) = kf[dt][s];
                const v4u w = __builtin_bit_cast(v4u, kf[dt][s]); LAS unsigned char* p = sb + GL_KIM + (r + 32 * it) * GIM_STRIDE + (32 * dt + 16 * s + 4 * hh) * 2;
                *(LAS v2u*)p = (v2u){w.x, w.y}; *(LAS v2u*)(p + 16) = (v2u){w.z, w.w}; }
        ((LAS float*)(sb + GL_EV))[64 * it + lane] = evp[lane];
        asm volatile("s_waitcnt lgkmcnt(0)" ::: "memory");
        if (lane == 0) flag[2 * bsel + it] = (unsigned)(c + 1);
        asm volatile("" ::: "memory");
    }
#undef GLA_LOAD_RAW
}
__device__ __forceinline__ void gla_scan(const bf16* Z, bf16* OG, int b, int h, int dir, int sl, bool last, LAS unsigned char* L, int lane) {
    LAS unsigned char* vim = L + GL_VIM + sl * 4096; volatile LAS unsigned* flag = (volatile LAS unsigned*)(L + GL_FLAG);
    const int r = lane & 31, hh = lane >> 5, rh = (lane >> 4) & 1, qq = (lane & 15) >> 2, p4 = lane & 3;
    const int vcol = ZC_GV + h * 128 + 32 * sl;
    const int a_off = qq * GIM_STRIDE + (16 * rh + 4 * p4) * 2;
    const int v_off = qq * 64 + (16 * rh + 4 * p4) * 2;
    const __amdgpu_buffer_rsrc_t zrs = __builtin_amdgcn_make_buffer_rsrc((void*)Z, 0, (int)((size_t)MTOT * NZ * 2), 0x00020000);
    const __amdgpu_buffer_rsrc_t ors = __builtin_amdgcn_make_buffer_rsrc((void*)(OG + (size_t)dir * MTOT * 512), 0, MTOT * 512 * 2, 0x00020000);
    const int vo16 = (dir ? 15 - (lane >> 2) : (lane >> 2)) * (NZ * 2) + (lane & 3) * 16;
    const int voo2 = (dir ? 31 - 16 * rh - (lane & 15) : 16 * rh + (lane & 15)) * 1024 + (h * 128 + 32 * sl + 16 * hh) * 2;
    f32x16 S[2];
#pragma unroll
    for (int i = 0; i < 16; ++i) { S[0][i] = 0.f; S[1][i] = 0.f; }
    v4u vld[4];
#define GLA_LOAD_V(cc) do { bool ic_; int rb_; gla_chunk_rows((cc), b, dir, ic_, rb_); _Pragma("unroll") for (int i = 0; i < 4; ++i) \
        vld[i] = __builtin_amdgcn_raw_buffer_load_b128(zrs, vo16, (dir ? rb_ - 16 * i - 15 : rb_ + 16 * i) * (NZ * 2) + vcol * 2, 0); } while (0)
    GLA_LOAD_V(0);
    for (int c = 0; c < 36; ++c) {
        bool isctx; int rbase; gla_chunk_rows(c, b, dir, isctx, rbase);
#pragma unroll
        for (int i = 0; i < 4; ++i) *(LAS v4u*)(vim + (16 * i + (lane >> 2)) * 64 + (lane & 3) * 16) = vld[i];
        if (c + 1 < 36) GLA_LOAD_V(c + 1);
        bf16x8 vf[2][2];
#pragma unroll
        for (int jt = 0; jt < 2; ++jt)
#pragma unroll
            for (int s = 0; s < 2; ++s) { const LAS unsigned char* p = vim + (32 * jt + 16 * s + 4 * hh) * 64 + v_off; vf[jt][s] = mk8(trr(p), trr(p + 8 * 64)); }
        const int bsel = c & 1; const LAS unsigned char* sb = L + GL_SB + bsel * GL_SBSZ;
        { unsigned spins = 0; while (lds_ld(flag + 12 + bsel) < (unsigned)(c + 1) && ++spins <= GL_SPIN_CAP) __builtin_amdgcn_s_sleep(1); }
        asm volatile("" ::: "memory");
        const LAS float* evec = (const LAS float*)(sb + GL_EV);
#pragma unroll
        for (int dt = 0; dt < 2; ++dt)
#pragma unroll
            for (int g = 0; g < 4; ++g) { const f32x4 e4 = *(const LAS f32x4*)(evec + 32 * dt + 8 * g + 4 * hh);
#pragma unroll
                for (int e = 0; e < 4; ++e) S[dt][4 * g + e] *= e4[e]; }
        bf16x8 sf[2][2];
#pragma unroll
        for (int dt = 0; dt < 2; ++dt) { sf[dt][0] = pack8(S[dt], 0); sf[dt][1] = pack8(S[dt], 1); }
#pragma unroll
        for (int it = 0; it < 2; ++it) {
            f32x16 acc;
#pragma unroll
            for (int i = 0; i < 16; ++i) acc[i] = 0.f;
#pragma unroll
            for (int dt = 0; dt < 2; ++dt)
#pragma unroll
                for (int s = 0; s < 2; ++s) acc = MFMA32(*(const LAS bf16x8*)(sb + GL_QF + ((it * 2 + dt) * 2 + s) * 1024 + lane * 16), sf[dt][s], acc);
#pragma unroll
            for (int jt = 0; jt <= it; ++jt) {
                const LAS unsigned char* xp = sb + GL_XF + (it + jt) * 2048 + lane * 16;
                acc = MFMA32(*(const LAS bf16x8*)xp, vf[jt][0], acc); acc = MFMA32(*(const LAS bf16x8*)(xp + 1024), vf[jt][1], acc);
            }
            if (!(isctx && last)) {
#pragma unroll
                for (int g = 0; g < 4; ++g) *(LAS v2u*)(vim + r * 64 + 8 * (2 * g + hh)) = (v2u){cvtpk(acc[4 * g], acc[4 * g + 1]), cvtpk(acc[4 * g + 2], acc[4 * g + 3])};
                const int ph = rh, dh = hh;
                v2u t4[4];
#pragma unroll
                for (int a = 0; a < 4; ++a) t4[a] = __builtin_bit_cast(v2u, trr(vim + (16 * dh + 4 * a + qq) * 64 + 32 * ph + 8 * p4));
                const int so = (dir ? rbase - 32 * it - 31 : rbase + 32 * it) * 1024;
                __builtin_amdgcn_raw_buffer_store_b128((v4u){t4[0].x, t4[0].y, t4[1].x, t4[1].y}, ors, voo2, so, 0);
                __builtin_amdgcn_raw_buffer_store_b128((v4u){t4[2].x, t4[2].y, t4[3].x, t4[3].y}, ors, voo2 + 16, so, 0);
            }
        }
#pragma unroll
        for (int dt = 0; dt < 2; ++dt) {
#pragma unroll
            for (int jt = 0; jt < 2; ++jt)
#pragma unroll
                for (int s = 0; s < 2; ++s) { const LAS unsigned char* p = sb + GL_KIM + (32 * jt + 16 * s + 4 * hh) * GIM_STRIDE + dt * 64 + a_off; S[dt] = MFMA32(mk8(trr(p), trr(p + 8 * GIM_STRIDE)), vf[jt][s], S[dt]); }
#pragma unroll
            for (int g = 0; g < 4; ++g) { const f32x4 e4 = *(const LAS f32x4*)(evec + 64 + 32 * dt + 8 * g + 4 * hh);
#pragma unroll
                for (int e = 0; e < 4; ++e) S[dt][4 * g + e] *= e4[e]; }
        }
        asm volatile("s_waitcnt lgkmcnt(0)" ::: "memory");
        if (lane == 0) flag[4 + 4 * bsel + sl] = (unsigned)(c + 1);
        asm volatile("" ::: "memory");
    }
#undef GLA_LOAD_V
}
__device__ __forceinline__ void gla_xwave(LAS unsigned char* L, int lane) {
    volatile LAS unsigned* flag = (volatile LAS unsigned*)(L + GL_FLAG);
    const int r = lane & 31, hh = lane >> 5;
    for (int c = 0; c < 36; ++c) {
        const int bsel = c & 1; LAS unsigned char* sb = L + GL_SB + bsel * GL_SBSZ;
        { unsigned spins = 0; while ((lds_ld(flag + 2 * bsel) < (unsigned)(c + 1) || lds_ld(flag + 2 * bsel + 1) < (unsigned)(c + 1)) && ++spins <= GL_SPIN_CAP) __builtin_amdgcn_s_sleep(1); }
        asm volatile("" ::: "memory");
#pragma unroll
        for (int t = 0; t < 3; ++t) {
            const int jt = t >> 1, it = (t + 1) >> 1;
            f32x16 x;
#pragma unroll
            for (int i = 0; i < 16; ++i) x[i] = 0.f;
#pragma unroll
            for (int dt = 0; dt < 2; ++dt)
#pragma unroll
                for (int s = 0; s < 2; ++s) x = MFMA32(*(const LAS bf16x8*)(sb + GL_KF + ((jt * 2 + dt) * 2 + s) * 1024 + lane * 16), *(const LAS bf16x8*)(sb + GL_QF + ((it * 2 + dt) * 2 + s) * 1024 + lane * 16), x);
            if (jt == it) {
#pragma unroll
                for (int i = 0; i < 16; ++i) { const int jrow = (i & 3) + 8 * (i >> 2) + 4 * hh; x[i] = (jrow <= r) ? x[i] : 0.f; }
            }
            *(LAS bf16x8*)(sb + GL_XF + t * 2048 + lane * 16) = pack8(x, 0); *(LAS bf16x8*)(sb + GL_XF + t * 2048 + 1024 + lane * 16) = pack8(x, 1);
        }
        asm volatile("s_waitcnt lgkmcnt(0)" ::: "memory");
        if (lane == 0) flag[12 + bsel] = (unsigned)(c + 1);
        asm volatile("" ::: "memory");
    }
}

typedef const float* __attribute__((address_space(4))) const* karg_tab_t;
#define KIN(i) (F.karg[(i)])
#define KOUT() ((float*)(F.karg[20]))
struct Frame {
    LAS unsigned char* lds;
    int tid, lane, wave, vcu, G, bx;
    unsigned char* ws; karg_tab_t karg;
};
enum { I_X = 0, I_C, I_CTX, I_CCTX, I_WMOD, I_BMOD, I_N1G, I_N2G, I_WIN, I_RPB, I_SINK, I_GATEW, I_GATEB, I_GNORM, I_WOUT, I_WUP, I_CONVW, I_CONVB, I_WDN, I_FNG };

__device__ __forceinline__ void gemv64_item(Frame& F, const float* vp, int vstride, const float* vp8, bool do_silu, const float* W, int ldw, int col0, float* out, int ostride, const float* addb) {
    LAS float* tab = (LAS float*)F.lds; LAS float* red = (LAS float*)(F.lds + 36864);
    __syncthreads();
#pragma unroll 1
    for (int hb = 0; hb < 2; ++hb) {
        float tv[9];
#pragma unroll
        for (int j = 0; j < 9; ++j) { const int i = F.tid + NTHREADS * (9 * hb + j), s = i >> 10, k = i & 1023; tv[j] = (s < 8) ? vp[(size_t)s * vstride + k] : vp8[k]; }
#pragma unroll
        for (int j = 0; j < 9; ++j) { float v = tv[j]; if (do_silu) v = v / (1.0f + expf(-v)); tab[F.tid + NTHREADS * (9 * hb + j)] = v; }
    }
    __syncthreads();
    const int rq = F.lane >> 4, cq = F.lane & 15;
    f32x4 acc[9];
#pragma unroll
    for (int s = 0; s < 9; ++s) acc[s] = (f32x4){0.f, 0.f, 0.f, 0.f};
    const float* wp = W + (size_t)(F.wave * 128 + rq) * ldw + col0 + 4 * cq;
    const LAS float* tp = tab + F.wave * 128 + rq;
#pragma unroll 1
    for (int k0 = 0; k0 < 128; k0 += 64) {
        f32x4 wv[16];
#pragma unroll
        for (int u = 0; u < 16; ++u) wv[u] = *(const f32x4*)(wp + (size_t)(k0 + 4 * u) * ldw);
#pragma unroll
        for (int u = 0; u < 16; ++u)
#pragma unroll
            for (int s = 0; s < 9; ++s) acc[s] += wv[u] * tp[s * 1024 + k0 + 4 * u]; }
#pragma unroll
    for (int s = 0; s < 9; ++s)
#pragma unroll
        for (int e = 0; e < 4; ++e) acc[s][e] = xsum_16_32(acc[s][e]);
    if (rq == 0) {
#pragma unroll
        for (int s = 0; s < 9; ++s) *(LAS f32x4*)(red + (F.wave * 9 + s) * 64 + 4 * cq) = acc[s];
    }
    __syncthreads();
    for (int i = F.tid; i < 576; i += NTHREADS) { const int s = i >> 6, n = i & 63; float t = 0.f;
#pragma unroll
        for (int w = 0; w < 8; ++w) t += red[(w * 9 + s) * 64 + n];
        if (addb) t += addb[col0 + n];
        out[(size_t)s * ostride + col0 + n] = t; }
}
__device__ __forceinline__ int in_rowmap(int c) { if (c < 768 || c >= 1152) return c; const int hb = c & ~63, d = c & 63; return hb + ((d & 31) >> 2) * 8 + ((d >> 5) << 2) + (d & 3); }
__device__ __forceinline__ int up_rowmap(int c) { const int gate = c >= FFD ? 1 : 0, f = c - gate * FFD; return ((f >> 7) << 8) + (gate << 7) + (f & 127); }
template <int MAP> __device__ __forceinline__ void transpose_item(const float* W, int ldw, int nblk, bf16* WT, int K, int row_off, LAS float* scr, int item, int lane) {
    const int kb = item / nblk, nb = item % nblk, k0 = 64 * kb, n0 = 32 * nb;
    f32x4 ld[8];
#pragma unroll
    for (int j = 0; j < 8; ++j) ld[j] = *(const f32x4*)(W + (size_t)(k0 + 8 * j + (lane >> 3)) * ldw + n0 + 4 * (lane & 7));
#pragma unroll
    for (int j = 0; j < 8; ++j) { LAS float* d = scr + (8 * j + (lane >> 3)) * 33 + 4 * (lane & 7); d[0] = ld[j][0]; d[1] = ld[j][1]; d[2] = ld[j][2]; d[3] = ld[j][3]; }
    LDS_WAIT(); asm volatile("" ::: "memory");
    const int c = lane & 7;
#pragma unroll
    for (int j = 0; j < 4; ++j) { const int n = (lane >> 3) + 8 * j; const LAS float* s = scr + (8 * c) * 33 + n;
        v4u o; o.x = pk2(s[0 * 33], s[1 * 33]); o.y = pk2(s[2 * 33], s[3 * 33]); o.z = pk2(s[4 * 33], s[5 * 33]); o.w = pk2(s[6 * 33], s[7 * 33]);
        *(v4u*)(WT + (size_t)(row_off + (MAP == 1 ? in_rowmap(n0 + n) : (MAP == 2 ? up_rowmap(n0 + n) : n0 + n))) * K + k0 + 8 * c) = o; }
    LDS_WAIT(); asm volatile("" ::: "memory");
}

constexpr int CV_IN = 16 * 88, CV_OUT = 16 * 32, CV_UP = 16 * 176, CV_DN = 44 * 32, CV_ALL = CV_IN + CV_OUT + CV_UP + CV_DN;
__device__ __forceinline__ void convert_range(Frame& F, int l, int lo, int hi, int gw, int ngw) {
    LAS float* scr = (LAS float*)(F.lds + 57344 + F.wave * 8448);
    for (int it = lo + gw; it < hi; it += ngw) {
        int r = it;
        if (r < CV_IN) { transpose_item<1>(KIN(I_WIN) + (size_t)l * 1024 * NINSRC, NINSRC, 88, (bf16*)(F.ws + WS_WIN) + (size_t)l * NZ * 1024, 1024, 0, scr, r, F.lane); continue; } r -= CV_IN;
        if (r < CV_OUT) { transpose_item<0>(KIN(I_WOUT) + (size_t)l * 1024 * 1024, 1024, 32, (bf16*)(F.ws + WS_WOUT) + (size_t)l * 1024 * 1024, 1024, 0, scr, r, F.lane); continue; } r -= CV_OUT;
        if (r < CV_UP) { transpose_item<2>(KIN(I_WUP) + (size_t)l * 1024 * NUP, NUP, 176, (bf16*)(F.ws + WS_WUP) + (size_t)l * NUP * 1024, 1024, 0, scr, r, F.lane); continue; } r -= CV_UP;
        transpose_item<0>(KIN(I_WDN) + (size_t)l * FFD * 1024, 1024, 32, (bf16*)(F.ws + WS_WDN) + (size_t)l * 1024 * FFD, FFD, 0, scr, r, F.lane);
    }
}
__device__ __forceinline__ void gate_fold(Frame& F, int l, int t0, int nt);
__device__ __forceinline__ void phase_p0a(Frame& F) {
    float* mod = (float*)(F.ws + WS_MOD);
    for (int it = F.vcu; it < 2 * 96; it += F.G) {
        const int l = it / 96, cg = it % 96;
        gemv64_item(F, KIN(I_C), 1024, KIN(I_CCTX), true, KIN(I_WMOD) + (size_t)l * 1024 * MODW, MODW, cg * 64, mod + (size_t)l * NSEG * MODW, MODW, KIN(I_BMOD) + (size_t)l * MODW);
    }
    __syncthreads();
    convert_range(F, 0, 0, CV_IN + CV_OUT, F.vcu * NWAVES + F.wave, F.G * NWAVES);
    { float* cosT = (float*)(F.ws + WS_ROPE); float* sinT = cosT + 2048 * 32;
      for (int idx = F.vcu * NTHREADS + F.tid; idx < 2048 * 32; idx += F.G * NTHREADS) { const int t = idx >> 5, d = idx & 31, f = d & 15; const float pos = (d < 16) ? (float)(t >> 6) : (float)(t & 63);
          const float inv = powf(10000.0f, -(float)f / 16.0f); const float ang = pos * inv; cosT[idx] = cosf(ang); sinT[idx] = sinf(ang); } }
    gate_fold(F, 0, F.vcu * NTHREADS + F.tid, F.G * NTHREADS);
}
__device__ __forceinline__ void gate_fold(Frame& F, int l, int t0, int nt) {
    for (int idx = t0; idx < 2 * 256 * 128; idx += nt) {
        const int n = idx & 255, kg = (idx >> 8) & 127, dir = (idx >> 15) & 1;
        const float* wi = KIN(I_WIN) + (size_t)l * 1024 * NINSRC + (size_t)(kg * 8) * NINSRC + 2816 + 16 * dir;
        const float* gw_ = KIN(I_GATEW) + (size_t)((l * 2 + dir) * 16) * 256 + n;
        float g[16];
#pragma unroll
        for (int j = 0; j < 16; ++j) g[j] = gw_[j * 256];
        float r[8];
#pragma unroll
        for (int kk = 0; kk < 8; ++kk) { const f32x4* wr4 = (const f32x4*)(wi + (size_t)kk * NINSRC); float a = 0.f;
#pragma unroll
            for (int q = 0; q < 4; ++q) { const f32x4 w4 = wr4[q]; a += w4[0] * g[4 * q] + w4[1] * g[4 * q + 1] + w4[2] * g[4 * q + 2] + w4[3] * g[4 * q + 3]; }
            r[kk] = a; }
        v4u o; o.x = pk2(r[0], r[1]); o.y = pk2(r[2], r[3]); o.z = pk2(r[4], r[5]); o.w = pk2(r[6], r[7]);
        *(v4u*)((bf16*)(F.ws + WS_WIN) + (size_t)l * NZ * 1024 + (size_t)(2816 + 256 * dir + n) * 1024 + kg * 8) = o;
    }
}

__device__ __forceinline__ void bias_items(Frame& F, int lo, int hi, int blk, int nblk) {
    const float* mod = (const float*)(F.ws + WS_MOD);
    float* bin = (float*)(F.ws + WS_BIN); float* bup = (float*)(F.ws + WS_BUP);
    for (int it = lo + blk; it < hi; it += nblk) {
        int l, r;
        if (it < 44) { l = 0; r = it; } else if (it < 46) { l = 0; r = 132 + (it - 44); } else if (it < 134) { l = 0; r = 44 + (it - 46); } else { l = 1; r = it - 134; }
        const float* modl = mod + (size_t)l * NSEG * MODW;
        if (r < 44) { gemv64_item(F, modl + 0, MODW, modl + 8 * MODW + 0, false, KIN(I_WIN) + (size_t)l * 1024 * NINSRC, NINSRC, r * 64, bin + (size_t)l * NSEG * NZ, NZ, nullptr); continue; } r -= 44;
        if (r < 88) { gemv64_item(F, modl + 3072, MODW, modl + 8 * MODW + 3072, false, KIN(I_WUP) + (size_t)l * 1024 * NUP, NUP, r * 64, bup + (size_t)l * NSEG * NUP, NUP, nullptr); continue; } r -= 88;
        {
            const int dir = r;
            LAS float* part = (LAS float*)F.lds;
            LAS float* T = (LAS float*)(F.lds + 4096);
            __syncthreads();
            {
                const int j = F.tid & 15, ks = F.tid >> 4;
                const float* wi = KIN(I_WIN) + (size_t)l * 1024 * NINSRC + (size_t)(ks * 32) * NINSRC + 2816 + 16 * dir + j;
                float wv[32];
#pragma unroll
                for (int u = 0; u < 32; ++u) wv[u] = wi[(size_t)u * NINSRC];
                float acc[9];
#pragma unroll
                for (int s = 0; s < 9; ++s) { const float* sh = modl + (size_t)s * MODW + ks * 32; float a = 0.f;
#pragma unroll
                    for (int u = 0; u < 32; ++u) a += sh[u] * wv[u];
                    acc[s] = a; }
                LAS float* part2 = (LAS float*)(F.lds + 8192);
#pragma unroll
                for (int s = 0; s < 9; ++s) part2[ks * 144 + s * 16 + j] = acc[s];
            }
            __syncthreads();
            if (F.tid < 144) { const LAS float* part2 = (const LAS float*)(F.lds + 8192); float t = 0.f;
#pragma unroll
                for (int ks = 0; ks < 32; ++ks) t += part2[ks * 144 + F.tid];
                T[F.tid] = t; }
            __syncthreads();
            for (int i = F.tid; i < 9 * 256; i += NTHREADS) { const int s = i >> 8, n = i & 255;
                const float* gw_ = KIN(I_GATEW) + (size_t)((l * 2 + dir) * 16) * 256 + n; float a = KIN(I_GATEB)[(l * 2 + dir) * 256 + n];
#pragma unroll
                for (int j = 0; j < 16; ++j) a += T[s * 16 + j] * gw_[j * 256];
                bin[(size_t)l * NSEG * NZ + (size_t)s * NZ + 2816 + 256 * dir + n] = a; }
        }
    }
}
__device__ __forceinline__ void phase_p0b(Frame& F) {
    const float* mod = (const float*)(F.ws + WS_MOD);
    bias_items(F, 0, 46, F.vcu, F.G);
    const int gw = F.vcu * NWAVES + F.wave, NGW = F.G * NWAVES;
    bf16* XM = (bf16*)(F.ws + WS_XM); float* ssq = (float*)(F.ws + WS_SSQB);
    const int ngrp = MTOT / 4, nfirst = 2 * NGW < ngrp ? 2 * NGW : ngrp; const int gw2 = (F.vcu - 46) * NWAVES + F.wave, NGW2 = (F.G - 46) * NWAVES;
    for (int it = 0; it < 3; ++it) {
        int grp; if (it < 2) grp = gw + it * NGW; else grp = (F.vcu >= 46) ? nfirst + gw2 : ngrp;
        if (it < 2 ? grp >= nfirst : grp >= ngrp) continue;
        const int row0 = grp * 4;
        const int seg = pg8::seg_of(row0);
        const float* sc1 = mod + (size_t)seg * MODW + 1024; const float* g1 = KIN(I_N1G);
        f32x4 xv[4][4];
#pragma unroll
        for (int u = 0; u < 4; ++u) { const int row = row0 + u; const float* src = row < MLAT ? KIN(I_X) + (size_t)row * 1024 : KIN(I_CTX) + (size_t)(row - MLAT) * 1024;
#pragma unroll
            for (int j = 0; j < 4; ++j) xv[u][j] = *(const f32x4*)(src + 8 * (F.lane + 64 * (j >> 1)) + 4 * (j & 1)); }
        f32x4 gm[4];
#pragma unroll
        for (int j = 0; j < 4; ++j) { const int k = 8 * (F.lane + 64 * (j >> 1)) + 4 * (j & 1); gm[j] = *(const f32x4*)(g1 + k) * (*(const f32x4*)(sc1 + k) + 1.0f); }
#pragma unroll
        for (int u = 0; u < 4; ++u) { const int row = row0 + u; float ss = 0.f;
#pragma unroll
            for (int jj = 0; jj < 2; ++jj) { const int k = 8 * (F.lane + 64 * jj); const f32x4 x0 = xv[u][2 * jj], x1 = xv[u][2 * jj + 1];
                ss += ((x0[0] * x0[0] + x0[1] * x0[1]) + (x0[2] * x0[2] + x0[3] * x0[3])) + ((x1[0] * x1[0] + x1[1] * x1[1]) + (x1[2] * x1[2] + x1[3] * x1[3]));
                const f32x4 m0 = x0 * gm[2 * jj], m1 = x1 * gm[2 * jj + 1];
                *(v4u*)(XM + (size_t)row * 1024 + k) = (v4u){pk2(m0[0], m0[1]), pk2(m0[2], m0[3]), pk2(m1[0], m1[1]), pk2(m1[2], m1[3])}; }
            ss = wave_sum(ss, F.lane);
            if (F.lane == 0) ssq[row] = ss; }
    }
}

__device__ __forceinline__ void phase_mixer(Frame& F, int l, bool last) {
    const bf16* Z = (const bf16*)(F.ws + WS_Z); bf16* Y = (bf16*)(F.ws + WS_Y); bf16* OG = (bf16*)(F.ws + WS_XM);
    constexpr int RPB_OFF = 136960;
    LAS float* rpbL = (LAS float*)(F.lds + RPB_OFF);
    { const float* rpb = KIN(I_RPB) + (size_t)l * 4 * 15 * 31; float rv[4];
#pragma unroll
      for (int j = 0; j < 4; ++j) { const int i = F.tid + NTHREADS * j, rw = i >> 5, cl = i & 31; rv[j] = (i < 4 * 15 * 32 && cl < 31) ? rpb[rw * 31 + cl] : 0.f; }
#pragma unroll
      for (int j = 0; j < 4; ++j) { const int i = F.tid + NTHREADS * j, cl = i & 31; if (i < 4 * 15 * 32) rpbL[i] = (cl < 31) ? rv[j] * LOG2E : -INFINITY; } }
    if (F.tid < 64) ((LAS unsigned*)(F.lds + GL_FLAG))[F.tid] = 0u;
    __syncthreads();
    const int xg = F.vcu >> 5, xl = F.vcu & 31;
    const bool glawg = xl < 8;
    if (glawg && F.wave < 7) {
        const int b = xg, h = xl >> 1, dir = xl & 1;
        if (F.wave < 4) { __builtin_amdgcn_s_setprio(3); gla_scan(Z, OG, b, h, dir, F.wave, last, F.lds, F.lane); }
        else if (F.wave == 6) { __builtin_amdgcn_s_setprio(2); gla_xwave(F.lds, F.lane); }
        else { __builtin_amdgcn_s_setprio(1); if (F.wave == 4) gla_prep(Z, b, h, dir, 0, F.lds, F.lane); else gla_prep(Z, b, h, dir, 1, F.lds, F.lane); }
        __builtin_amdgcn_s_setprio(0);
        return;
    }
    if (glawg) return;
    const float* sink = KIN(I_SINK) + l * 4;
    const int nblk = last ? 16 : 18;
    unsigned* qctr = (unsigned*)(F.ws + WS_CTL) + CW_QUEUE + (l * 8 + xg) * 64;
    volatile LAS int* itw = (volatile LAS int*)(F.lds + AT_RING);
    for (;;) {
        if (F.tid == 0) *itw = (int)__hip_atomic_fetch_add(qctr, 1u, __ATOMIC_RELAXED, __HIP_MEMORY_SCOPE_AGENT);
        asm volatile("s_waitcnt vmcnt(0) lgkmcnt(0)" ::: "memory"); __builtin_amdgcn_s_barrier(); asm volatile("" ::: "memory");
        const int it = __builtin_amdgcn_readfirstlane(*itw);
        if (it >= nblk * 6) break;
        if (it < nblk * 2) wa_block(Z, Y, sink, F.lds, F.lane, F.wave, xg, it >> 1, it & 1);
        else { const int k = it - nblk * 2; na_block(Z, Y, rpbL, F.lds, F.lane, F.wave, xg, k >> 2, k & 3); }
    }
}
__device__ __forceinline__ void phase_gla_finish(Frame& F, int l, bool last) {
    const bf16* Z = (const bf16*)(F.ws + WS_Z); bf16* Y = (bf16*)(F.ws + WS_Y); const bf16* OG = (const bf16*)(F.ws + WS_XM);
    const float* gnorm = KIN(I_GNORM) + l * 128;
    const int lane = F.lane; const float gn0 = gnorm[2 * lane], gn1 = gnorm[2 * lane + 1];
    const int nrows = last ? MLAT : MTOT, ngrp = nrows / 8 * 4;
    const int gw = F.vcu * NWAVES + F.wave, NGW = F.G * NWAVES;
    for (int gi = gw; gi < ngrp; gi += NGW) {
        const int h = gi & 3, r0 = (gi >> 2) * 8;
        unsigned wf[8], wb[8], wg[8];
#pragma unroll
        for (int u = 0; u < 8; ++u) { const size_t row = (size_t)(r0 + u);
            wf[u] = *(const unsigned*)(OG + row * 512 + h * 128 + 2 * lane); wb[u] = *(const unsigned*)(OG + (size_t)MTOT * 512 + row * 512 + h * 128 + 2 * lane);
            wg[u] = *(const unsigned*)(Z + row * NZ + ZC_GO + h * 128 + 2 * lane); }
#pragma unroll
        for (int u = 0; u < 8; ++u) {
            const float x0 = bflo(wf[u]) + bflo(wb[u]), x1 = bfhi(wf[u]) + bfhi(wb[u]);
            const float ss = wave_sum(x0 * x0 + x1 * x1, lane); const float ri = 1.0f / sqrtf(ss * (1.0f / 128.0f) + 1e-6f);
            const float g0 = bflo(wg[u]), g1 = bfhi(wg[u]);
            const float y0 = x0 * ri * gn0 * (g0 / (1.0f + expf(-g0))), y1 = x1 * ri * gn1 * (g1 / (1.0f + expf(-g1)));
            *(unsigned*)(Y + (size_t)(r0 + u) * 1024 + 512 + h * 128 + 2 * lane) = pk2(y0, y1);
        }
    }
}

__device__ __forceinline__ void phase_final(Frame& F) {
    const int gw = F.vcu * NWAVES + F.wave, NGW = F.G * NWAVES; const float* ssq = (const float*)(F.ws + WS_SSQB); const float* fg = KIN(I_FNG); const bf16* XB = (const bf16*)(F.ws + WS_XM);
    f32x4 gv[2][2];
#pragma unroll
    for (int j = 0; j < 2; ++j) { const int k = 8 * (F.lane + 64 * j); gv[j][0] = *(const f32x4*)(fg + k); gv[j][1] = *(const f32x4*)(fg + k + 4); }
    for (int row0 = gw * 4; row0 < MLAT; row0 += NGW * 4) {
        v4u w[4][2]; float sq[4];
#pragma unroll
        for (int u = 0; u < 4; ++u) { const bf16* q = XB + (size_t)(row0 + u) * 1024; sq[u] = ssq[row0 + u];
#pragma unroll
            for (int j = 0; j < 2; ++j) w[u][j] = *(const v4u*)(q + 8 * (F.lane + 64 * j)); }
#pragma unroll
        for (int u = 0; u < 4; ++u) { const float ri = 1.0f / sqrtf(sq[u] * (1.0f / 1024.0f) + 1e-6f); float* p = KOUT() + (size_t)(row0 + u) * 1024;
#pragma unroll
            for (int j = 0; j < 2; ++j) { const int k = 8 * (F.lane + 64 * j); const v4u ww = w[u][j];
                const f32x4 x0 = {bflo(ww.x), bfhi(ww.x), bflo(ww.y), bfhi(ww.y)}, x1 = {bflo(ww.z), bfhi(ww.z), bflo(ww.w), bfhi(ww.w)};
                *(f32x4*)(p + k) = x0 * ri * gv[j][0]; *(f32x4*)(p + k + 4) = x1 * ri * gv[j][1]; } }
    }
}

struct Args { const float* in[20]; float* out; unsigned char* ws; int pad0, pad1; };
template <int PT> __device__ __forceinline__ void run_phase(int wave_id, LAS unsigned char* lds0, int l) {
    Frame F;
    { karg_tab_t kp = (karg_tab_t)__builtin_amdgcn_kernarg_segment_ptr(); asm volatile("; launder karg, phase %1" : "+s"(kp) : "i"(PT)); F.karg = kp; }
    { int w = wave_id; asm volatile("; launder wave, phase %1" : "+s"(w) : "i"(PT)); F.wave = w; }
    { unsigned ones = ~0u; asm volatile("; launder lane, phase %1" : "+s"(ones) : "i"(PT)); F.lane = __builtin_amdgcn_mbcnt_hi(ones, __builtin_amdgcn_mbcnt_lo(ones, 0u)); }
    F.tid = F.wave * 64 + F.lane;
    { int gx = gridDim.x, bx = blockIdx.x; asm volatile("; launder grid, phase %2" : "+s"(gx), "+s"(bx) : "i"(PT)); F.G = gx; F.bx = bx; F.vcu = (gx % 8 == 0) ? (bx % 8) * (gx / 8) + bx / 8 : bx; }
    F.ws = (unsigned char*)F.karg[21];
    { LAS unsigned char* lp = lds0; asm volatile("; launder lds, phase %1" : "+s"(lp) : "i"(PT)); F.lds = lp; }
    const bool last = (l == DEPTH - 1);
    float* modl = (float*)(F.ws + WS_MOD) + (size_t)l * NSEG * MODW;
    if constexpr (PT == 0) phase_p0a(F);
    else if constexpr (PT == 1) phase_p0b(F);
    else if constexpr (PT == 2) {
        pg8::EpiIn E{(pg8::bf16_t*)(F.ws + WS_Z), (const float*)(F.ws + WS_SSQB), (const float*)(F.ws + WS_BIN) + (size_t)l * NSEG * NZ, (const float*)(F.ws + WS_ROPE), 0};
        if (!last) {
            pg8::Gemm g{(const pg8::bf16_t*)(F.ws + WS_XM), (const pg8::bf16_t*)(F.ws + WS_WIN) + (size_t)l * NZ * 1024, MTOT, NZ, 1024, 256};
            pg8::StaticOrder S; S.init(MTOT, NZ, F.G, F.bx);
            pg8::gemm_phase<pg8::EpiIn, pg8::StaticOrder, true, true>(F.lds, g, S, E, F.tid);
        } else {
            pg8::Gemm g{(const pg8::bf16_t*)(F.ws + WS_XM), (const pg8::bf16_t*)(F.ws + WS_WIN) + (size_t)l * NZ * 1024, MLAT, NZ, 1024, 256};
            pg8::StaticOrder S; S.init(MLAT, NZ, F.G, F.bx);
            {
                struct Full3 { pg8::StaticOrder s; int lim;
                    __device__ __forceinline__ bool next(int i, pg8::Unit& u) const { if ((long)i * s.G + s.c >= lim) return false; return s.next(i, u); }
                    __device__ __forceinline__ void a_ready(const pg8::Unit&) const {} __device__ __forceinline__ void done(const pg8::Unit&) const {} };
                Full3 SF{S, (S.nwg / F.G) * F.G};
                pg8::gemm_phase<pg8::EpiIn, Full3, true, true>(F.lds, g, SF, E, F.tid);
            }
            {
                const int nfull = (S.nwg / F.G) * F.G, nrem = S.nwg - nfull, hu = F.bx >> 1, hm = F.bx & 1;
                pg8::Unit u; bool have = false;
                if (hu < nrem) { pg8::StaticOrder s1 = S; s1.c = nfull + hu; s1.G = 1 << 20; have = s1.next(0, u); }
                else if (hu - nrem < 64) { const int r = hu - nrem; const int cc = r & 7; u.pm = MLAT / 256 + (r >> 3); u.pn = cc == 0 ? 1 : cc == 1 ? 2 : cc == 2 ? 4 : cc == 3 ? 6 : cc == 4 ? 7 : cc == 5 ? 8 : cc == 6 ? 11 : 12; have = true; }
                if (have) {
                    pg8::EpiInT<true> E2{(pg8::bf16_t*)(F.ws + WS_Z), (const float*)(F.ws + WS_SSQB), (const float*)(F.ws + WS_BIN) + (size_t)l * NSEG * NZ, (const float*)(F.ws + WS_ROPE), 0};
                    pg8::Gemm g2{(const pg8::bf16_t*)(F.ws + WS_XM), (const pg8::bf16_t*)(F.ws + WS_WIN) + (size_t)l * NZ * 1024, MTOT, NZ, 1024, 128};
                    pg8::OneUnit O1; O1.u.pm = 2 * u.pm + hm; O1.u.pn = u.pn;
                    int tid_ = F.tid; asm volatile("; half-tile unit: lane constants re-derived" : "+v"(tid_));
                    pg8::gemm_phase<pg8::EpiInT<true>, pg8::OneUnit, true, true, true>(F.lds, g2, O1, E2, tid_);
                }
            }
        }
    } else if constexpr (PT == 4) phase_mixer(F, l, last);
    else if constexpr (PT == 3) phase_gla_finish(F, l, last);
    else if constexpr (PT == 5) {
        pg8::Gemm g{(const pg8::bf16_t*)(F.ws + WS_Y), (const pg8::bf16_t*)(F.ws + WS_WOUT) + (size_t)l * 1024 * 1024, MLAT, 1024, 1024, 256};
        pg8::StaticOrder S; S.init(MLAT, 1024, F.G, F.bx);
        pg8::bf16_t* XB = (pg8::bf16_t*)KOUT();
        if (l == 0) {
            pg8::EpiResT<true> E;
            E.xin_lat = KIN(I_X); E.xin_ctx = KIN(I_CTX); E.xbin = nullptr; E.xbout = XB;
            E.gt = modl + 2048; E.gn = KIN(I_N2G) + l * 1024; E.scn = modl + 4096;
            E.XM = (pg8::bf16_t*)(F.ws + WS_XM); E.ssq = (float*)(F.ws + WS_SSQA); E.row_base = 0;
            pg8::gemm_phase<pg8::EpiResT<true>, pg8::StaticOrder, true, true>(F.lds, g, S, E, F.tid);
            if (F.bx < 128) {
                pg8::EpiResT<true, true, true> E2;
                E2.xin_lat = KIN(I_X); E2.xin_ctx = KIN(I_CTX); E2.xbin = nullptr; E2.xbout = XB;
                E2.gt = modl + 2048; E2.gn = KIN(I_N2G) + l * 1024; E2.scn = modl + 4096;
                E2.XM = (pg8::bf16_t*)(F.ws + WS_XM); E2.ssq = (float*)(F.ws + WS_SSQA); E2.row_base = 0;
                pg8::Gemm g2{(const pg8::bf16_t*)(F.ws + WS_Y), (const pg8::bf16_t*)(F.ws + WS_WOUT) + (size_t)l * 1024 * 1024, MTOT, 1024, 1024, 128, 128};
                pg8::OneUnit O1; const int e = F.bx >> 2; O1.u.pm = 2 * (MLAT / 256 + (e >> 2)) + ((F.bx >> 1) & 1); O1.u.pn = 2 * (e & 3) + (F.bx & 1);
                int tid_ = F.tid; asm volatile("; quarter-tile unit: lane constants re-derived" : "+v"(tid_));
                pg8::gemm_phase<pg8::EpiResT<true, true, true>, pg8::OneUnit, true, true, true, true>(F.lds, g2, O1, E2, tid_);
            }
        } else {
            pg8::EpiResT<false> E;
            E.xin_lat = nullptr; E.xin_ctx = nullptr; E.xbin = XB; E.xbout = XB;
            E.gt = modl + 2048; E.gn = KIN(I_N2G) + l * 1024; E.scn = modl + 4096;
            E.XM = (pg8::bf16_t*)(F.ws + WS_XM); E.ssq = (float*)(F.ws + WS_SSQA); E.row_base = 0;
            pg8::gemm_phase<pg8::EpiResT<false>, pg8::StaticOrder, true, true>(F.lds, g, S, E, F.tid);
        }
        { float* zb = (float*)(F.ws + WS_SSQB); for (int i = F.vcu * NTHREADS + F.tid; i < MTOT; i += F.G * NTHREADS) zb[i] = 0.f; }
        if (l == 0 && F.bx >= 128) { convert_range(F, 0, CV_IN + CV_OUT, CV_ALL, (F.bx - 128) * NWAVES + F.wave, (F.G - 128) * NWAVES); bias_items(F, 46, 134, F.bx - 128, F.G - 128); }
    } else if constexpr (PT == 6) {
        const int mvalid = last ? MLAT : MTOT; const int ntile = (mvalid + 253) / 254;
        pg8::Gemm g{(const pg8::bf16_t*)(F.ws + WS_XM) - 1024, (const pg8::bf16_t*)(F.ws + WS_WUP) + (size_t)l * NUP * 1024, ntile * 256, NUP, 1024, 254};
        pg8::EpiUpConv E{(pg8::bf16_t*)(F.ws + WS_Z), (const float*)(F.ws + WS_SSQA), (const float*)(F.ws + WS_BUP) + (size_t)l * NSEG * NUP, KIN(I_CONVW) + (size_t)l * 3 * FFD, KIN(I_CONVB) + (size_t)l * FFD, mvalid, 0};
        pg8::OneUnit O1;
        if (F.tid < 17) { unsigned z_; asm volatile("v_mov_b32 %0, 0" : "=v"(z_)); *(LAS v4u*)(F.lds + 131248 + F.tid * 16) = (v4u){z_, z_, z_, z_}; }
        if (last) {
            pg8::StaticOrder S; S.init(ntile * 256, NUP, F.G, F.bx);
#pragma unroll 1
            for (int i = 0; S.next(i, O1.u); ++i) { int tid_ = F.tid; asm volatile("; per-unit re-derivation of the K-loop's lane constants" : "+v"(tid_)); pg8::gemm_phase<pg8::EpiUpConv, pg8::OneUnit, false, true>(F.lds, g, O1, E, tid_); }
        } else {
            constexpr int NFULL = 69, RB = 254 * NFULL, NHALF = (MTOT - RB + 125) / 126;
            pg8::UpOrderH S; S.init(NFULL, NUP / 256, NHALF, F.G, F.bx);
            pg8::EpiUpConvT<true> E2{(pg8::bf16_t*)(F.ws + WS_Z), (const float*)(F.ws + WS_SSQA), (const float*)(F.ws + WS_BUP) + (size_t)l * NSEG * NUP, KIN(I_CONVW) + (size_t)l * 3 * FFD, KIN(I_CONVB) + (size_t)l * FFD, mvalid, RB};
            pg8::Gemm g2{(const pg8::bf16_t*)(F.ws + WS_XM) + (size_t)(RB - 1) * 1024, (const pg8::bf16_t*)(F.ws + WS_WUP) + (size_t)l * NUP * 1024, MTOT, NUP, 1024, 126};
#pragma unroll 1
            for (int i = 0; S.next(i, O1.u); ++i) { int tid_ = F.tid; asm volatile("; per-unit re-derivation of the K-loop's lane constants" : "+v"(tid_));
                if (O1.u.pm < 1000) pg8::gemm_phase<pg8::EpiUpConv, pg8::OneUnit, false, true>(F.lds, g, O1, E, tid_);
                else { O1.u.pm -= 1000; pg8::gemm_phase<pg8::EpiUpConvT<true>, pg8::OneUnit, false, true, true>(F.lds, g2, O1, E2, tid_); } }
        }
    } else if constexpr (PT == 8) {
        pg8::Gemm g{(const pg8::bf16_t*)(F.ws + WS_Z), (const pg8::bf16_t*)(F.ws + WS_WDN) + (size_t)l * 1024 * FFD, MLAT, 1024, FFD, 256};
        pg8::StaticOrder S; S.init(MLAT, 1024, F.G, F.bx);
        pg8::EpiResT<false> E;
        E.xin_lat = nullptr; E.xin_ctx = nullptr; E.xbin = (const pg8::bf16_t*)KOUT(); E.xbout = last ? (pg8::bf16_t*)(F.ws + WS_XM) : (pg8::bf16_t*)KOUT();
        E.gt = modl + 5120;
        if (!last) { E.gn = KIN(I_N1G) + (l + 1) * 1024; E.scn = modl + NSEG * MODW + 1024; } else { E.gn = nullptr; E.scn = nullptr; }
        E.XM = (pg8::bf16_t*)(F.ws + WS_XM); E.ssq = (float*)(F.ws + WS_SSQB); E.row_base = 0;
        pg8::gemm_phase<pg8::EpiResT<false>, pg8::StaticOrder, true, true>(F.lds, g, S, E, F.tid);
        if (!last && F.bx < 128) {
            pg8::EpiResT<false, true, true> E2;
            E2.xin_lat = nullptr; E2.xin_ctx = nullptr; E2.xbin = (const pg8::bf16_t*)KOUT(); E2.xbout = (pg8::bf16_t*)KOUT();
            E2.gt = modl + 5120; E2.gn = KIN(I_N1G) + (l + 1) * 1024; E2.scn = modl + NSEG * MODW + 1024;
            E2.XM = (pg8::bf16_t*)(F.ws + WS_XM); E2.ssq = (float*)(F.ws + WS_SSQB); E2.row_base = 0;
            pg8::Gemm g2{(const pg8::bf16_t*)(F.ws + WS_Z), (const pg8::bf16_t*)(F.ws + WS_WDN) + (size_t)l * 1024 * FFD, MTOT, 1024, FFD, 128, 128};
            pg8::OneUnit O1; const int e = F.bx >> 2; O1.u.pm = 2 * (MLAT / 256 + (e >> 2)) + ((F.bx >> 1) & 1); O1.u.pn = 2 * (e & 3) + (F.bx & 1);
            int tid_ = F.tid; asm volatile("; quarter-tile unit: lane constants re-derived" : "+v"(tid_));
            pg8::gemm_phase<pg8::EpiResT<false, true, true>, pg8::OneUnit, true, true, true, true>(F.lds, g2, O1, E2, tid_);
        }
        { float* za = (float*)(F.ws + WS_SSQA); for (int i = F.vcu * NTHREADS + F.tid; i < MTOT; i += F.G * NTHREADS) za[i] = 0.f; }
        if (l == 0 && F.bx >= 128) { convert_range(F, 1, 0, CV_ALL, (F.bx - 128) * NWAVES + F.wave, (F.G - 128) * NWAVES); gate_fold(F, 1, (F.bx - 128) * NTHREADS + F.tid, (F.G - 128) * NTHREADS); bias_items(F, 134, 268, F.bx - 128, F.G - 128); }
    } else phase_final(F);
}
__global__ void __launch_bounds__(NTHREADS, 2) mk_fwd(Args args) {
    extern __shared__ __attribute__((aligned(16))) unsigned char lds_raw[];
    LAS unsigned char* lds0 = (LAS unsigned char*)lds_raw;
    volatile LAS unsigned* MISC = (volatile LAS unsigned*)(lds0 + MISC_OFF);
    for (int u = threadIdx.x; u < (LDS_BYTES - MISC_OFF) / 4; u += NTHREADS) ((LAS unsigned*)(lds0 + MISC_OFF))[u] = 0u;
    __syncthreads();
    const int wave_id = __builtin_amdgcn_readfirstlane(threadIdx.x >> 6);
    XcdBarrier bar = xcd_barrier_post((unsigned*)(args.ws + WS_CTL) + CW_BAR, MISC + 8);
    run_phase<0>(wave_id, lds0, 0); xcd_barrier(bar, wave_id);
    run_phase<1>(wave_id, lds0, 0); xcd_barrier(bar, wave_id);
#pragma unroll 1
    for (int l = 0; l < DEPTH; ++l) {
        run_phase<2>(wave_id, lds0, l); xcd_barrier(bar, wave_id);
        run_phase<4>(wave_id, lds0, l); xcd_barrier(bar, wave_id);
        run_phase<3>(wave_id, lds0, l); xcd_barrier(bar, wave_id);
        run_phase<5>(wave_id, lds0, l); xcd_barrier(bar, wave_id);
        run_phase<6>(wave_id, lds0, l); xcd_barrier(bar, wave_id);
        run_phase<8>(wave_id, lds0, l); xcd_barrier(bar, wave_id);
    }
    run_phase<9>(wave_id, lds0, 0);
}

extern "C" void kernel_launch(void* const* d_in, const int* in_sizes, int n_in, void* d_out, int out_size, void* d_ws, size_t ws_size, hipStream_t stream) {
    static int grid = 0;
    if (grid == 0) {
        if (n_in != 20 || out_size != MLAT * 1024 || ws_size < WS_END) { fprintf(stderr, "kernel_launch: unexpected shapes (n_in %d out %d ws %zu); nothing launched\n", n_in, out_size, ws_size); grid = -1; return; }
        int dev = 0, cus = 0;
        if (hipGetDevice(&dev) != hipSuccess || hipDeviceGetAttribute(&cus, hipDeviceAttributeMultiprocessorCount, dev) != hipSuccess) { grid = -1; return; }
        if (hipFuncSetAttribute((const void*)mk_fwd, hipFuncAttributeMaxDynamicSharedMemorySize, LDS_BYTES) != hipSuccess) { fprintf(stderr, "kernel_launch: hipFuncSetAttribute failed\n"); grid = -1; return; }
        (void)hipGetLastError();
        grid = cus;
    }
    if (grid < 0) return;
    (void)hipMemsetAsync((char*)d_ws + WS_CTL, 0, CTL_ZERO_BYTES, stream);
    Args a{};
    for (int i = 0; i < 20; ++i) a.in[i] = (const float*)d_in[i];
    a.out = (float*)d_out; a.ws = (unsigned char*)d_ws;
    hipLaunchKernelGGL(mk_fwd, dim3(grid), dim3(NTHREADS), LDS_BYTES, stream, a);
}
```

Measured before the change: 1.357 ms.

## Fuse GLA finish into mixer, final norm into down-proj epilogue, drop barriers

Moves the GLA output normalisation/gating into the mixer phase using a work queue and per-chunk progress flags published by the scan, removing a separate phase and its grid barrier. Adds an EpiFinal epilogue that does the last residual add, accumulates row sums of squares atomically, waits on a per-row-block counter, and writes the final RMSNorm output directly, replacing the final phase. It also drops the barrier after phase 0, interleaves the GELU evaluation for two pairs, folds LOG2E scaling differently, and changes spin-sleep lengths. Risks include spin-wait deadlock or timeout paths, more atomics, and correctness dependence on cross-workgroup ordering.

After: 1.293 ms. -4.7%, faster.

```diff
diff --git a/kernel.hip b/kernel.hip
--- a/kernel.hip
+++ b/kernel.hip
@@ -66,12 +66,27 @@
     const f32x2 m = av * (q * e);
     f32x2 r; r.x = fmaxf(v.x, 0.f); r.y = fmaxf(v.y, 0.f); return r - m;
 }
+__device__ __forceinline__ void gelu_pk2(f32x2 va, f32x2 vb, f32x2& oa, f32x2& ob) {
+    const f32x2 aa = __builtin_elementwise_abs(va), ab = __builtin_elementwise_abs(vb);
+    const f32x2 da = aa * 0.2316418882f + 1.0f, db = ab * 0.2316418882f + 1.0f;
+    f32x2 ta, tb; ta.x = __builtin_amdgcn_rcpf(da.x); ta.y = __builtin_amdgcn_rcpf(da.y); tb.x = __builtin_amdgcn_rcpf(db.x); tb.y = __builtin_amdgcn_rcpf(db.y);
+    const f32x2 sa = (va * va) * (-0.72134752044f), sb = (vb * vb) * (-0.72134752044f);
+    f32x2 ea, eb; ea.x = __builtin_amdgcn_exp2f(sa.x); ea.y = __builtin_amdgcn_exp2f(sa.y); eb.x = __builtin_amdgcn_exp2f(sb.x); eb.y = __builtin_amdgcn_exp2f(sb.y);
+    f32x2 qa = ta * 0.5307027145f + (-0.7265760135f), qb = tb * 0.5307027145f + (-0.7265760135f);
+    qa = qa * ta + 0.7107068705f; qb = qb * tb + 0.7107068705f;
+    qa = qa * ta + (-0.142248368f); qb = qb * tb + (-0.142248368f);
+    qa = qa * ta + 0.127414796f; qb = qb * tb + 0.127414796f;
+    qa = qa * ta; qb = qb * tb;
+    const f32x2 pa = qa * ea, pb = qb * eb;
+    f32x2 ra, rb; ra.x = fmaxf(va.x, 0.f); ra.y = fmaxf(va.y, 0.f); rb.x = fmaxf(vb.x, 0.f); rb.y = fmaxf(vb.y, 0.f);
+    oa = ra - aa * pa; ob = rb - ab * pb;
+}
 typedef unsigned u32x2 __attribute__((ext_vector_type(2)));
 constexpr int MLAT = 16384, MCTX = 2048, MTOT = 18432, DMODEL = 1024, NZ = 3328, NUP = 5632, FFD = 2816, MODW = 6144;
 __device__ __forceinline__ int seg_of(int grow) { return grow < MLAT ? (grow >> 11) : 8; }
 __device__ __forceinline__ float row_rinv(const float* ssq, int grow) { return 1.0f / sqrtf(ssq[grow] * (1.0f / 1024.0f) + 1e-6f); }
 __device__ __forceinline__ float logsig16(float x) {
-    const float t = __builtin_amdgcn_exp2f(-fabsf(x) * 1.4426950408889634f); return (fminf(x, 0.f) * 1.4426950408889634f - __builtin_amdgcn_logf(1.0f + t)) * (1.0f / 16.0f); }
+    const float t = __builtin_amdgcn_exp2f(-fabsf(x) * 1.4426950408889634f); return (fminf(x, 0.f) - __builtin_amdgcn_logf(1.0f + t) * 0.6931471805599453f) * (1.0f / 16.0f); }
 
 template <bool HM> struct EpiInT {
     static constexpr bool PERM = true, AFTER_DRAIN = false;
@@ -163,16 +178,17 @@
                     const u32x2 gu = *(const PG8_LAS u32x2*)(gt + rup * 272 + (wc * 32 + 8 * fq + 4 * n) * 2), gd = *(const PG8_LAS u32x2*)(gt + rdn * 272 + (wc * 32 + 8 * fq + 4 * n) * 2);
                     const unsigned guw[2] = {gu.x, gu.y}, gdw[2] = {gd.x, gd.y};
                     unsigned ow[2];
+                    f32x2 x2[2];
 #pragma unroll
                     for (int q = 0; q < 2; ++q) {
                         const f32x2 u2 = {__builtin_bit_cast(float, guw[q] << 16), __builtin_bit_cast(float, guw[q] & 0xffff0000u)};
                         const f32x2 d2 = {__builtin_bit_cast(float, gdw[q] << 16), __builtin_bit_cast(float, gdw[q] & 0xffff0000u)};
-                        const f32x2 own2 = {a[ai][1][m][n][2 * q], a[ai][1][m][n][2 * q + 1]}, val2 = {a[ai][0][m][n][2 * q], a[ai][0][m][n][2 * q + 1]};
+                        const f32x2 own2 = {a[ai][1][m][n][2 * q], a[ai][1][m][n][2 * q + 1]};
                         const f32x2 w0p = {w0[2 * q], w0[2 * q + 1]}, w1p = {w1[2 * q], w1[2 * q + 1]}, w2p = {w2[2 * q], w2[2 * q + 1]}, cbp = {cbv[2 * q], cbv[2 * q + 1]};
-                        f32x2 x2 = w0p * u2 + cbp; x2 = w1p * own2 + x2; x2 = w2p * d2 + x2;
-                        const f32x2 o2 = gelu_pk(x2) * val2;
-                        ow[q] = cvt_pk_bf16(o2.x, o2.y);
+                        f32x2 t2 = w0p * u2 + cbp; t2 = w1p * own2 + t2; x2[q] = w2p * d2 + t2;
                     }
+                    f32x2 g0, g1; gelu_pk2(x2[0], x2[1], g0, g1);
+                    { const f32x2 v0 = {a[ai][0][m][n][0], a[ai][0][m][n][1]}, v1 = {a[ai][0][m][n][2], a[ai][0][m][n][3]}; const f32x2 o0 = g0 * v0, o1 = g1 * v1; ow[0] = cvt_pk_bf16(o0.x, o0.y); ow[1] = cvt_pk_bf16(o1.x, o1.y); }
                     if (n == 0) { keep[ai][m][0] = ow[0]; keep[ai][m][1] = ow[1]; }
                     else if (lrow >= 1 && lrow <= NR - 2 && grow < mvalid) *(u32x4*)(H + (size_t)grow * FFD + f0) = (u32x4){keep[ai][m][0], keep[ai][m][1], ow[0], ow[1]};
                     asm volatile("" ::: "memory");
@@ -262,6 +278,83 @@
             }
     }
 };
+
+struct EpiFinal {
+    static constexpr bool PERM = true, AFTER_DRAIN = false;
+    const bf16_t* xbin; const float* gt; const float* fg; float* out; float* ssq; unsigned* cnt;
+    __device__ __forceinline__ void operator()(const f32x4 (&acc_)[2][2][4][2], const Unit& u, int wr, int wc, int fr, int fq) const {
+        asm volatile("; epilogue: per-lane indices re-derived here, not hoisted above the K-loop" : "+v"(fr), "+v"(fq));
+        f32x4 (&acc)[2][2][4][2] = const_cast<f32x4 (&)[2][2][4][2]>(acc_);
+        const int grow0 = u.pm * BM, seg = seg_of(grow0);
+        const bf16_t* xbi = xbin + (size_t)grow0 * DMODEL;
+        const int col0 = u.pn * BM + wc * 32 + 8 * fq;
+        float ss[2][4];
+#pragma unroll
+        for (int ai = 0; ai < 2; ++ai)
+#pragma unroll
+            for (int m = 0; m < 4; ++m) ss[ai][m] = 0.f;
+        u32x4 xa[2], xb[2];
+#define EF_LOAD(dst, bj_, ai_, mp_) do { _Pragma("unroll") for (int mm = 0; mm < 2; ++mm) { const unsigned off = (unsigned)(((ai_) * HALF + wr * 64 + (2 * (mp_) + mm) * 16 + fr) * DMODEL + col0 + (bj_) * HALF); \
+        dst[mm] = *(const u32x4*)(xbi + off); } } while (0)
+#define EF_DO(src, bj_, ai_, mp_) do { \
+        _Pragma("unroll") for (int mm = 0; mm < 2; ++mm) { const int m = 2 * (mp_) + mm; const u32x4 q_ = src[mm]; \
+            const f32x4 xo0 = (f32x4){__builtin_bit_cast(float, q_.x << 16), __builtin_bit_cast(float, q_.x & 0xffff0000u), __builtin_bit_cast(float, q_.y << 16), __builtin_bit_cast(float, q_.y & 0xffff0000u)}; \
+            const f32x4 xo1 = (f32x4){__builtin_bit_cast(float, q_.z << 16), __builtin_bit_cast(float, q_.z & 0xffff0000u), __builtin_bit_cast(float, q_.w << 16), __builtin_bit_cast(float, q_.w & 0xffff0000u)}; \
+            const f32x4 xn0 = xo0 + gtv[bj_][0] * acc[ai_][bj_][m][0], xn1 = xo1 + gtv[bj_][1] * acc[ai_][bj_][m][1]; \
+            acc[ai_][bj_][m][0] = xn0; acc[ai_][bj_][m][1] = xn1; \
+            ss[ai_][m] += ((xn0[0] * xn0[0] + xn0[1] * xn0[1]) + (xn0[2] * xn0[2] + xn0[3] * xn0[3])) + ((xn1[0] * xn1[0] + xn1[1] * xn1[1]) + (xn1[2] * xn1[2] + xn1[3] * xn1[3])); } } while (0)
+        f32x4 gtv[2][2];
+#define EF_MODV(bj_) do { _Pragma("unroll") for (int n = 0; n < 2; ++n) { const int c = col0 + (bj_) * HALF + 4 * n; gtv[bj_][n] = *(const f32x4*)(gt + (size_t)seg * MODW + c); } } while (0)
+        EF_MODV(0);
+        EF_LOAD(xa, 0, 0, 0);
+#define EF_STEP(cur, nxt, bj_, ai_, mp_, nbj_, nai_, nmp_) do { EF_LOAD(nxt, nbj_, nai_, nmp_); asm volatile("" ::: "memory"); EF_DO(cur, bj_, ai_, mp_); asm volatile("" ::: "memory"); } while (0)
+        EF_STEP(xa, xb, 0, 0, 0, 0, 0, 1);
+        EF_STEP(xb, xa, 0, 0, 1, 0, 1, 0);
+        EF_STEP(xa, xb, 0, 1, 0, 0, 1, 1);
+        EF_MODV(1);
+        EF_STEP(xb, xa, 0, 1, 1, 1, 0, 0);
+        EF_STEP(xa, xb, 1, 0, 0, 1, 0, 1);
+        EF_STEP(xb, xa, 1, 0, 1, 1, 1, 0);
+        EF_STEP(xa, xb, 1, 1, 0, 1, 1, 1);
+        EF_DO(xb, 1, 1, 1);
+#undef EF_STEP
+#undef EF_MODV
+#undef EF_LOAD
+#undef EF_DO
+#pragma unroll
+        for (int ai = 0; ai < 2; ++ai)
+#pragma unroll
+            for (int m = 0; m < 4; ++m) {
+                const int lrow = ai * HALF + wr * 64 + m * 16 + fr;
+                const float s = xsum_16_32(ss[ai][m]);
+                if (fq == 0) __hip_atomic_fetch_add(ssq + (grow0 + lrow), s, __ATOMIC_RELAXED, __HIP_MEMORY_SCOPE_AGENT);
+            }
+        asm volatile("s_waitcnt vmcnt(0)" ::: "memory"); __builtin_amdgcn_s_barrier(); asm volatile("" ::: "memory");
+        if (wr == 0 && wc == 0 && fr == 0 && fq == 0) {
+            unsigned* c = cnt + u.pm * 8;
+            (void)__hip_atomic_fetch_add(c, 1u, __ATOMIC_RELAXED, __HIP_MEMORY_SCOPE_AGENT);
+            unsigned sp = 0u;
+            while (__hip_atomic_load(c, __ATOMIC_RELAXED, __HIP_MEMORY_SCOPE_AGENT) < 4u && ++sp < (1u << 20)) __builtin_amdgcn_s_sleep(2);
+        }
+        asm volatile("s_waitcnt vmcnt(0) lgkmcnt(0)" ::: "memory"); __builtin_amdgcn_s_barrier(); asm volatile("" ::: "memory");
+        f32x4 fgv[2][2];
+#pragma unroll
+        for (int bj = 0; bj < 2; ++bj)
+#pragma unroll
+            for (int n = 0; n < 2; ++n) fgv[bj][n] = *(const f32x4*)(fg + col0 + bj * HALF + 4 * n);
+#pragma unroll
+        for (int ai = 0; ai < 2; ++ai)
+#pragma unroll
+            for (int m = 0; m < 4; ++m) {
+                const int lrow = ai * HALF + wr * 64 + m * 16 + fr;
+                const float sq = __hip_atomic_load(ssq + (grow0 + lrow), __ATOMIC_RELAXED, __HIP_MEMORY_SCOPE_AGENT);
+                const float ri = 1.0f / sqrtf(sq * (1.0f / 1024.0f) + 1e-6f);
+                float* p = out + (size_t)(grow0 + lrow) * DMODEL + col0;
+#pragma unroll
+                for (int bj = 0; bj < 2; ++bj) { *(f32x4*)(p + bj * HALF) = acc[ai][bj][m][0] * ri * fgv[bj][0]; *(f32x4*)(p + bj * HALF + 4) = acc[ai][bj][m][1] * ri * fgv[bj][1]; }
+            }
+    }
+};
 template <class Epi, class Sched, bool ALIGN_EPI = false, bool SP2 = false, bool HALFM = false, bool HALFN = false>
 __device__ __forceinline__ void gemm_phase(PG8_LAS unsigned char* lds, const Gemm g, const Sched& S, const Epi& E, const int tid) {
     const int wid = __builtin_amdgcn_readfirstlane(tid >> 6), lane = tid & 63, wr = wid >> 2, wc = wid & 3, fr = lane & 15, fq = lane >> 4;
@@ -391,7 +484,7 @@
 #endif
 constexpr int ZC_NAQ = 0, ZC_NAK = 256, ZC_NAV = 512, ZC_WAQ = 768, ZC_WAK = 1024, ZC_WAV = 1152, ZC_GQ = 1280, ZC_GK = 1536, ZC_GV = 1792, ZC_GO = 2304, ZC_GF = 2816, ZC_GB = 3072;
 constexpr size_t MiB = 1u << 20, KiB = 1u << 10;
-constexpr size_t WS_CTL = 0, CTL_ZERO_BYTES = 1 * MiB;
+constexpr size_t WS_CTL = 0, CTL_ZERO_BYTES = 256 * KiB;
 constexpr size_t WS_MOD = 1 * MiB;
 constexpr size_t WS_BIN = 1536 * KiB;
 constexpr size_t WS_BUP = 1792 * KiB;
@@ -405,9 +498,13 @@
 constexpr size_t WS_XM = 62 * MiB;
 constexpr size_t WS_Y = 98 * MiB;
 constexpr size_t WS_Z = 134 * MiB;
-constexpr size_t WS_END = 251 * MiB;
+constexpr size_t WS_XB1 = 222 * MiB;
+constexpr size_t WS_END = 254 * MiB;
 constexpr int CW_BAR = 4096;
 constexpr int CW_UPC = 12288;
+constexpr int CW_GLAP = 59392;
+constexpr int CW_FIN = 11520;
+constexpr int CW_FQ = 11264;
 constexpr int CW_QUEUE = 8192;
 
 #define GAS __attribute__((address_space(1)))
@@ -452,7 +549,7 @@
 __device__ __forceinline__ unsigned xb_ld(unsigned* p)              { return __hip_atomic_load(p, __ATOMIC_RELAXED, __HIP_MEMORY_SCOPE_AGENT); }
 __device__ __forceinline__ unsigned xb_add(unsigned* p, unsigned v) { return __hip_atomic_fetch_add(p, v, __ATOMIC_RELAXED, __HIP_MEMORY_SCOPE_AGENT); }
 __device__ __forceinline__ unsigned xb_xcc_id() { return (unsigned)__builtin_amdgcn_s_getreg((3 << 11) | 20) & 0xFu; }
-#define XB_SPIN(cond, bar) do { unsigned _sp = 0; while (cond) { __builtin_amdgcn_s_sleep(1); \
+#define XB_SPIN(cond, bar) do { unsigned _sp = 0; while (cond) { __builtin_amdgcn_s_sleep(4); \
     if ((++_sp & 255u) == 0u) { if (xb_ld(&(bar)[XB_TMO])) break; if (_sp > XB_SPIN_CAP) { atomicAdd(&(bar)[XB_TMO], 1u); break; } } } } while (0)
 
 struct XcdBarrier {
@@ -886,11 +983,11 @@
                 f32x16 R = MFMA32(ga[0], mr, z16); R = MFMA32(ga[1], mr, R);
                 if (r == 0) {
 #pragma unroll
-                    for (int g = 0; g < 4; ++g) *(LAS f32x4*)(evp + 32 * dt + 8 * g + 4 * hh) = (f32x4){ex2(R[4 * g]), ex2(R[4 * g + 1]), ex2(R[4 * g + 2]), ex2(R[4 * g + 3])};
+                    for (int g = 0; g < 4; ++g) *(LAS f32x4*)(evp + 32 * dt + 8 * g + 4 * hh) = (f32x4){ex2(R[4 * g] * LOG2E), ex2(R[4 * g + 1] * LOG2E), ex2(R[4 * g + 2] * LOG2E), ex2(R[4 * g + 3] * LOG2E)};
                 }
             } else if (r == 31) {
 #pragma unroll
-                for (int g = 0; g < 4; ++g) *(LAS f32x4*)(evp + 32 * dt + 8 * g + 4 * hh) = (f32x4){ex2(C[4 * g]), ex2(C[4 * g + 1]), ex2(C[4 * g + 2]), ex2(C[4 * g + 3])};
+                for (int g = 0; g < 4; ++g) *(LAS f32x4*)(evp + 32 * dt + 8 * g + 4 * hh) = (f32x4){ex2(C[4 * g] * LOG2E), ex2(C[4 * g + 1] * LOG2E), ex2(C[4 * g + 2] * LOG2E), ex2(C[4 * g + 3] * LOG2E)};
             }
             f32x16 qt, kt;
 #pragma unroll
@@ -898,7 +995,7 @@
                 const v2u qw = *(const LAS v2u*)(qim + r * 144 + (32 * dt + 8 * g + 4 * hh) * 2), kw = *(const LAS v2u*)(kri + r * 144 + (32 * dt + 8 * g + 4 * hh) * 2);
                 const float qv[4] = {bflo(qw.x), bfhi(qw.x), bflo(qw.y), bfhi(qw.y)}, kv[4] = {bflo(kw.x), bfhi(kw.x), bflo(kw.y), bfhi(kw.y)};
 #pragma unroll
-                for (int e = 0; e < 4; ++e) { const float cc = C[4 * g + e]; const float eq = ex2(cc), ek = ex2(-cc);
+                for (int e = 0; e < 4; ++e) { const float cc = C[4 * g + e] * LOG2E; const float eq = ex2(cc), ek = ex2(-cc);
                     qt[4 * g + e] = qv[e] * eq * 0.125f; kt[4 * g + e] = kv[e] * ek; }
             }
             qf[dt][0] = pack8(qt, 0); qf[dt][1] = pack8(qt, 1); kf[dt][0] = pack8(kt, 0); kf[dt][1] = pack8(kt, 1);
@@ -907,7 +1004,7 @@
         { unsigned spins = 0;
           for (;;) { const unsigned d0 = lds_ld(flag + 4 + 4 * bsel), d1 = lds_ld(flag + 5 + 4 * bsel), d2 = lds_ld(flag + 6 + 4 * bsel), d3 = lds_ld(flag + 7 + 4 * bsel);
               const unsigned need = (unsigned)(c > 1 ? c - 1 : 0);
-              if ((d0 >= need && d1 >= need && d2 >= need && d3 >= need) || ++spins > GL_SPIN_CAP) break; __builtin_amdgcn_s_sleep(1); } }
+              if ((d0 >= need && d1 >= need && d2 >= need && d3 >= need) || ++spins > GL_SPIN_CAP) break; __builtin_amdgcn_s_sleep(2); } }
         asm volatile("" ::: "memory");
 #pragma unroll
         for (int dt = 0; dt < 2; ++dt)
@@ -923,7 +1020,7 @@
     }
 #undef GLA_LOAD_RAW
 }
-__device__ __forceinline__ void gla_scan(const bf16* Z, bf16* OG, int b, int h, int dir, int sl, bool last, LAS unsigned char* L, int lane) {
+__device__ __forceinline__ void gla_scan(const bf16* Z, bf16* OG, int b, int h, int dir, int sl, bool last, LAS unsigned char* L, int lane, unsigned* prog) {
     LAS unsigned char* vim = L + GL_VIM + sl * 4096; volatile LAS unsigned* flag = (volatile LAS unsigned*)(L + GL_FLAG);
     const int r = lane & 31, hh = lane >> 5, rh = (lane >> 4) & 1, qq = (lane & 15) >> 2, p4 = lane & 3;
     const int vcol = ZC_GV + h * 128 + 32 * sl;
@@ -951,7 +1048,7 @@
 #pragma unroll
             for (int s = 0; s < 2; ++s) { const LAS unsigned char* p = vim + (32 * jt + 16 * s + 4 * hh) * 64 + v_off; vf[jt][s] = mk8(trr(p), trr(p + 8 * 64)); }
         const int bsel = c & 1; const LAS unsigned char* sb = L + GL_SB + bsel * GL_SBSZ;
-        { unsigned spins = 0; while (lds_ld(flag + 12 + bsel) < (unsigned)(c + 1) && ++spins <= GL_SPIN_CAP) __builtin_amdgcn_s_sleep(1); }
+        { unsigned spins = 0; while (lds_ld(flag + 12 + bsel) < (unsigned)(c + 1) && ++spins <= GL_SPIN_CAP) __builtin_amdgcn_s_sleep(2); }
         asm volatile("" ::: "memory");
         const LAS float* evec = (const LAS float*)(sb + GL_EV);
 #pragma unroll
@@ -985,8 +1082,8 @@
 #pragma unroll
                 for (int a = 0; a < 4; ++a) t4[a] = __builtin_bit_cast(v2u, trr(vim + (16 * dh + 4 * a + qq) * 64 + 32 * ph + 8 * p4));
                 const int so = (dir ? rbase - 32 * it - 31 : rbase + 32 * it) * 1024;
-                __builtin_amdgcn_raw_buffer_store_b128((v4u){t4[0].x, t4[0].y, t4[1].x, t4[1].y}, ors, voo2, so, 0);
-                __builtin_amdgcn_raw_buffer_store_b128((v4u){t4[2].x, t4[2].y, t4[3].x, t4[3].y}, ors, voo2 + 16, so, 0);
+                __builtin_amdgcn_raw_buffer_store_b128((v4u){t4[0].x, t4[0].y, t4[1].x, t4[1].y}, ors, voo2, so, 16);
+                __builtin_amdgcn_raw_buffer_store_b128((v4u){t4[2].x, t4[2].y, t4[3].x, t4[3].y}, ors, voo2 + 16, so, 16);
             }
         }
 #pragma unroll
@@ -1003,7 +1100,12 @@
         asm volatile("s_waitcnt lgkmcnt(0)" ::: "memory");
         if (lane == 0) flag[4 + 4 * bsel + sl] = (unsigned)(c + 1);
         asm volatile("" ::: "memory");
-    }
+        asm volatile("s_waitcnt vmcnt(4)" ::: "memory");
+        if (c > 0 && lane == 0) __hip_atomic_store(prog + sl, (unsigned)c, __ATOMIC_RELAXED, __HIP_MEMORY_SCOPE_AGENT);
+        asm volatile("" ::: "memory");
+    }
+    asm volatile("s_waitcnt vmcnt(0)" ::: "memory");
+    if (lane == 0) __hip_atomic_store(prog + sl, 36u, __ATOMIC_RELAXED, __HIP_MEMORY_SCOPE_AGENT);
 #undef GLA_LOAD_V
 }
 __device__ __forceinline__ void gla_xwave(LAS unsigned char* L, int lane) {
@@ -1011,7 +1113,7 @@
     const int r = lane & 31, hh = lane >> 5;
     for (int c = 0; c < 36; ++c) {
         const int bsel = c & 1; LAS unsigned char* sb = L + GL_SB + bsel * GL_SBSZ;
-        { unsigned spins = 0; while ((lds_ld(flag + 2 * bsel) < (unsigned)(c + 1) || lds_ld(flag + 2 * bsel + 1) < (unsigned)(c + 1)) && ++spins <= GL_SPIN_CAP) __builtin_amdgcn_s_sleep(1); }
+        { unsigned spins = 0; while ((lds_ld(flag + 2 * bsel) < (unsigned)(c + 1) || lds_ld(flag + 2 * bsel + 1) < (unsigned)(c + 1)) && ++spins <= GL_SPIN_CAP) __builtin_amdgcn_s_sleep(2); }
         asm volatile("" ::: "memory");
 #pragma unroll
         for (int t = 0; t < 3; ++t) {
@@ -1045,7 +1147,7 @@
 };
 enum { I_X = 0, I_C, I_CTX, I_CCTX, I_WMOD, I_BMOD, I_N1G, I_N2G, I_WIN, I_RPB, I_SINK, I_GATEW, I_GATEB, I_GNORM, I_WOUT, I_WUP, I_CONVW, I_CONVB, I_WDN, I_FNG };
 
-__device__ __forceinline__ void gemv64_item(Frame& F, const float* vp, int vstride, const float* vp8, bool do_silu, const float* W, int ldw, int col0, float* out, int ostride, const float* addb) {
+template <bool WT = false> __device__ __forceinline__ void gemv64_item(Frame& F, const float* vp, int vstride, const float* vp8, bool do_silu, const float* W, int ldw, int col0, float* out, int ostride, const float* addb) {
     LAS float* tab = (LAS float*)F.lds; LAS float* red = (LAS float*)(F.lds + 36864);
     __syncthreads();
 #pragma unroll 1
@@ -1085,7 +1187,8 @@
 #pragma unroll
         for (int w = 0; w < 8; ++w) t += red[(w * 9 + s) * 64 + n];
         if (addb) t += addb[col0 + n];
-        out[(size_t)s * ostride + col0 + n] = t; }
+        if constexpr (WT) __hip_atomic_store(out + (size_t)s * ostride + col0 + n, t, __ATOMIC_RELAXED, __HIP_MEMORY_SCOPE_AGENT);
+        else out[(size_t)s * ostride + col0 + n] = t; }
 }
 __device__ __forceinline__ int in_rowmap(int c) { if (c < 768 || c >= 1152) return c; const int hb = c & ~63, d = c & 63; return hb + ((d & 31) >> 2) * 8 + ((d >> 5) << 2) + (d & 3); }
 __device__ __forceinline__ int up_rowmap(int c) { const int gate = c >= FFD ? 1 : 0, f = c - gate * FFD; return ((f >> 7) << 8) + (gate << 7) + (f & 127); }
@@ -1121,7 +1224,9 @@
     float* mod = (float*)(F.ws + WS_MOD);
     for (int it = F.vcu; it < 2 * 96; it += F.G) {
         const int l = it / 96, cg = it % 96;
-        gemv64_item(F, KIN(I_C), 1024, KIN(I_CCTX), true, KIN(I_WMOD) + (size_t)l * 1024 * MODW, MODW, cg * 64, mod + (size_t)l * NSEG * MODW, MODW, KIN(I_BMOD) + (size_t)l * MODW);
+        gemv64_item<true>(F, KIN(I_C), 1024, KIN(I_CCTX), true, KIN(I_WMOD) + (size_t)l * 1024 * MODW, MODW, cg * 64, mod + (size_t)l * NSEG * MODW, MODW, KIN(I_BMOD) + (size_t)l * MODW);
+        asm volatile("s_waitcnt vmcnt(0)" ::: "memory"); __syncthreads();
+        if (l == 0 && F.tid == 0) (void)__hip_atomic_fetch_add((unsigned*)(F.ws + WS_CTL) + CW_UPC, 1u, __ATOMIC_RELAXED, __HIP_MEMORY_SCOPE_AGENT);
     }
     __syncthreads();
     convert_range(F, 0, 0, CV_IN + CV_OUT, F.vcu * NWAVES + F.wave, F.G * NWAVES);
@@ -1195,41 +1300,45 @@
 }
 __device__ __forceinline__ void phase_p0b(Frame& F) {
     const float* mod = (const float*)(F.ws + WS_MOD);
+    cnt_wait((unsigned*)(F.ws + WS_CTL) + CW_UPC, 96u, F.tid);
     bias_items(F, 0, 46, F.vcu, F.G);
     const int gw = F.vcu * NWAVES + F.wave, NGW = F.G * NWAVES;
     bf16* XM = (bf16*)(F.ws + WS_XM); float* ssq = (float*)(F.ws + WS_SSQB);
     const int ngrp = MTOT / 4, nfirst = 2 * NGW < ngrp ? 2 * NGW : ngrp; const int gw2 = (F.vcu - 46) * NWAVES + F.wave, NGW2 = (F.G - 46) * NWAVES;
-    for (int it = 0; it < 3; ++it) {
-        int grp; if (it < 2) grp = gw + it * NGW; else grp = (F.vcu >= 46) ? nfirst + gw2 : ngrp;
-        if (it < 2 ? grp >= nfirst : grp >= ngrp) continue;
-        const int row0 = grp * 4;
-        const int seg = pg8::seg_of(row0);
-        const float* sc1 = mod + (size_t)seg * MODW + 1024; const float* g1 = KIN(I_N1G);
-        f32x4 xv[4][4];
-#pragma unroll
-        for (int u = 0; u < 4; ++u) { const int row = row0 + u; const float* src = row < MLAT ? KIN(I_X) + (size_t)row * 1024 : KIN(I_CTX) + (size_t)(row - MLAT) * 1024;
-#pragma unroll
-            for (int j = 0; j < 4; ++j) xv[u][j] = *(const f32x4*)(src + 8 * (F.lane + 64 * (j >> 1)) + 4 * (j & 1)); }
-        f32x4 gm[4];
-#pragma unroll
-        for (int j = 0; j < 4; ++j) { const int k = 8 * (F.lane + 64 * (j >> 1)) + 4 * (j & 1); gm[j] = *(const f32x4*)(g1 + k) * (*(const f32x4*)(sc1 + k) + 1.0f); }
-#pragma unroll
-        for (int u = 0; u < 4; ++u) { const int row = row0 + u; float ss = 0.f;
-#pragma unroll
-            for (int jj = 0; jj < 2; ++jj) { const int k = 8 * (F.lane + 64 * jj); const f32x4 x0 = xv[u][2 * jj], x1 = xv[u][2 * jj + 1];
-                ss += ((x0[0] * x0[0] + x0[1] * x0[1]) + (x0[2] * x0[2] + x0[3] * x0[3])) + ((x1[0] * x1[0] + x1[1] * x1[1]) + (x1[2] * x1[2] + x1[3] * x1[3]));
-                const f32x4 m0 = x0 * gm[2 * jj], m1 = x1 * gm[2 * jj + 1];
-                *(v4u*)(XM + (size_t)row * 1024 + k) = (v4u){pk2(m0[0], m0[1]), pk2(m0[2], m0[3]), pk2(m1[0], m1[1]), pk2(m1[2], m1[3])}; }
-            ss = wave_sum(ss, F.lane);
-            if (F.lane == 0) ssq[row] = ss; }
-    }
+    const float* g1 = KIN(I_N1G);
+#define XM1_LOAD(xv, grp_) do { const int row0_ = (grp_) * 4; _Pragma("unroll") for (int u = 0; u < 4; ++u) { const int row = row0_ + u; const float* src = row < MLAT ? KIN(I_X) + (size_t)row * 1024 : KIN(I_CTX) + (size_t)(row - MLAT) * 1024; \
+        _Pragma("unroll") for (int j = 0; j < 4; ++j) xv[u][j] = *(const f32x4*)(src + 8 * (F.lane + 64 * (j >> 1)) + 4 * (j & 1)); } } while (0)
+#define XM1_DO(xv, grp_) do { const int row0_ = (grp_) * 4; const float* sc1 = mod + (size_t)pg8::seg_of(row0_) * MODW + 1024; f32x4 gm[4]; \
+        _Pragma("unroll") for (int j = 0; j < 4; ++j) { const int k = 8 * (F.lane + 64 * (j >> 1)) + 4 * (j & 1); gm[j] = *(const f32x4*)(g1 + k) * (*(const f32x4*)(sc1 + k) + 1.0f); } \
+        _Pragma("unroll") for (int u = 0; u < 4; ++u) { const int row = row0_ + u; float ss = 0.f; \
+            _Pragma("unroll") for (int jj = 0; jj < 2; ++jj) { const int k = 8 * (F.lane + 64 * jj); const f32x4 x0 = xv[u][2 * jj], x1 = xv[u][2 * jj + 1]; \
+                ss += ((x0[0] * x0[0] + x0[1] * x0[1]) + (x0[2] * x0[2] + x0[3] * x0[3])) + ((x1[0] * x1[0] + x1[1] * x1[1]) + (x1[2] * x1[2] + x1[3] * x1[3])); \
+                const f32x4 m0 = x0 * gm[2 * jj], m1 = x1 * gm[2 * jj + 1]; \
+                *(v4u*)(XM + (size_t)row * 1024 + k) = (v4u){pk2(m0[0], m0[1]), pk2(m0[2], m0[3]), pk2(m1[0], m1[1]), pk2(m1[2], m1[3])}; } \
+            ss = wave_sum(ss, F.lane); \
+            if (F.lane == 0) ssq[row] = ss; } } while (0)
+    const int grp0 = gw, grp1 = gw + NGW, grp2 = (F.vcu >= 46) ? nfirst + gw2 : ngrp;
+    const bool h0 = grp0 < nfirst, h1 = grp1 < nfirst, h2 = grp2 < ngrp;
+    f32x4 xa[4][4], xb[4][4];
+    if (h0) XM1_LOAD(xa, grp0);
+    if (h1) XM1_LOAD(xb, grp1);
+    asm volatile("" ::: "memory");
+    if (h0) XM1_DO(xa, grp0);
+    asm volatile("" ::: "memory");
+    if (h2) XM1_LOAD(xa, grp2);
+    asm volatile("" ::: "memory");
+    if (h1) XM1_DO(xb, grp1);
+    if (h2) XM1_DO(xa, grp2);
+#undef XM1_LOAD
+#undef XM1_DO
 }
 
 __device__ __forceinline__ void phase_mixer(Frame& F, int l, bool last) {
     const bf16* Z = (const bf16*)(F.ws + WS_Z); bf16* Y = (bf16*)(F.ws + WS_Y); bf16* OG = (bf16*)(F.ws + WS_XM);
     constexpr int RPB_OFF = 136960;
     LAS float* rpbL = (LAS float*)(F.lds + RPB_OFF);
-    { const float* rpb = KIN(I_RPB) + (size_t)l * 4 * 15 * 31; float rv[4];
+    if ((F.vcu & 31) >= 8) {
+      const float* rpb = KIN(I_RPB) + (size_t)l * 4 * 15 * 31; float rv[4];
 #pragma unroll
       for (int j = 0; j < 4; ++j) { const int i = F.tid + NTHREADS * j, rw = i >> 5, cl = i & 31; rv[j] = (i < 4 * 15 * 32 && cl < 31) ? rpb[rw * 31 + cl] : 0.f; }
 #pragma unroll
@@ -1240,7 +1349,7 @@
     const bool glawg = xl < 8;
     if (glawg && F.wave < 7) {
         const int b = xg, h = xl >> 1, dir = xl & 1;
-        if (F.wave < 4) { __builtin_amdgcn_s_setprio(3); gla_scan(Z, OG, b, h, dir, F.wave, last, F.lds, F.lane); }
+        if (F.wave < 4) { __builtin_amdgcn_s_setprio(3); gla_scan(Z, OG, b, h, dir, F.wave, last, F.lds, F.lane, (unsigned*)(F.ws + WS_CTL) + CW_GLAP + ((l * 8 + b) * 8 + h * 2 + dir) * 32); }
         else if (F.wave == 6) { __builtin_amdgcn_s_setprio(2); gla_xwave(F.lds, F.lane); }
         else { __builtin_amdgcn_s_setprio(1); if (F.wave == 4) gla_prep(Z, b, h, dir, 0, F.lds, F.lane); else gla_prep(Z, b, h, dir, 1, F.lds, F.lane); }
         __builtin_amdgcn_s_setprio(0);
@@ -1251,56 +1360,61 @@
     const int nblk = last ? 16 : 18;
     unsigned* qctr = (unsigned*)(F.ws + WS_CTL) + CW_QUEUE + (l * 8 + xg) * 64;
     volatile LAS int* itw = (volatile LAS int*)(F.lds + AT_RING);
+    int nxt_a = 0;
+    if (F.tid == 0) nxt_a = (int)__hip_atomic_fetch_add(qctr, 1u, __ATOMIC_RELAXED, __HIP_MEMORY_SCOPE_AGENT);
     for (;;) {
-        if (F.tid == 0) *itw = (int)__hip_atomic_fetch_add(qctr, 1u, __ATOMIC_RELAXED, __HIP_MEMORY_SCOPE_AGENT);
-        asm volatile("s_waitcnt vmcnt(0) lgkmcnt(0)" ::: "memory"); __builtin_amdgcn_s_barrier(); asm volatile("" ::: "memory");
+        if (F.tid == 0) *itw = nxt_a;
+        asm volatile("s_waitcnt lgkmcnt(0)" ::: "memory"); __builtin_amdgcn_s_barrier(); asm volatile("" ::: "memory");
         const int it = __builtin_amdgcn_readfirstlane(*itw);
         if (it >= nblk * 6) break;
+        if (F.tid == 0) nxt_a = (int)__hip_atomic_fetch_add(qctr, 1u, __ATOMIC_RELAXED, __HIP_MEMORY_SCOPE_AGENT);
         if (it < nblk * 2) wa_block(Z, Y, sink, F.lds, F.lane, F.wave, xg, it >> 1, it & 1);
         else { const int k = it - nblk * 2; na_block(Z, Y, rpbL, F.lds, F.lane, F.wave, xg, k >> 2, k & 3); }
     }
-}
-__device__ __forceinline__ void phase_gla_finish(Frame& F, int l, bool last) {
-    const bf16* Z = (const bf16*)(F.ws + WS_Z); bf16* Y = (bf16*)(F.ws + WS_Y); const bf16* OG = (const bf16*)(F.ws + WS_XM);
-    const float* gnorm = KIN(I_GNORM) + l * 128;
-    const int lane = F.lane; const float gn0 = gnorm[2 * lane], gn1 = gnorm[2 * lane + 1];
-    const int nrows = last ? MLAT : MTOT, ngrp = nrows / 8 * 4;
-    const int gw = F.vcu * NWAVES + F.wave, NGW = F.G * NWAVES;
-    for (int gi = gw; gi < ngrp; gi += NGW) {
-        const int h = gi & 3, r0 = (gi >> 2) * 8;
-        unsigned wf[8], wb[8], wg[8];
-#pragma unroll
-        for (int u = 0; u < 8; ++u) { const size_t row = (size_t)(r0 + u);
-            wf[u] = *(const unsigned*)(OG + row * 512 + h * 128 + 2 * lane); wb[u] = *(const unsigned*)(OG + (size_t)MTOT * 512 + row * 512 + h * 128 + 2 * lane);
-            wg[u] = *(const unsigned*)(Z + row * NZ + ZC_GO + h * 128 + 2 * lane); }
-#pragma unroll
-        for (int u = 0; u < 8; ++u) {
-            const float x0 = bflo(wf[u]) + bflo(wb[u]), x1 = bfhi(wf[u]) + bfhi(wb[u]);
-            const float ss = wave_sum(x0 * x0 + x1 * x1, lane); const float ri = 1.0f / sqrtf(ss * (1.0f / 128.0f) + 1e-6f);
-            const float g0 = bflo(wg[u]), g1 = bfhi(wg[u]);
-            const float y0 = x0 * ri * gn0 * (g0 / (1.0f + expf(-g0))), y1 = x1 * ri * gn1 * (g1 / (1.0f + expf(-g1)));
-            *(unsigned*)(Y + (size_t)(r0 + u) * 1024 + 512 + h * 128 + 2 * lane) = pk2(y0, y1);
-        }
-    }
-}
-
-__device__ __forceinline__ void phase_final(Frame& F) {
-    const int gw = F.vcu * NWAVES + F.wave, NGW = F.G * NWAVES; const float* ssq = (const float*)(F.ws + WS_SSQB); const float* fg = KIN(I_FNG); const bf16* XB = (const bf16*)(F.ws + WS_XM);
-    f32x4 gv[2][2];
-#pragma unroll
-    for (int j = 0; j < 2; ++j) { const int k = 8 * (F.lane + 64 * j); gv[j][0] = *(const f32x4*)(fg + k); gv[j][1] = *(const f32x4*)(fg + k + 4); }
-    for (int row0 = gw * 4; row0 < MLAT; row0 += NGW * 4) {
-        v4u w[4][2]; float sq[4];
-#pragma unroll
-        for (int u = 0; u < 4; ++u) { const bf16* q = XB + (size_t)(row0 + u) * 1024; sq[u] = ssq[row0 + u];
-#pragma unroll
-            for (int j = 0; j < 2; ++j) w[u][j] = *(const v4u*)(q + 8 * (F.lane + 64 * j)); }
-#pragma unroll
-        for (int u = 0; u < 4; ++u) { const float ri = 1.0f / sqrtf(sq[u] * (1.0f / 1024.0f) + 1e-6f); float* p = KOUT() + (size_t)(row0 + u) * 1024;
-#pragma unroll
-            for (int j = 0; j < 2; ++j) { const int k = 8 * (F.lane + 64 * j); const v4u ww = w[u][j];
-                const f32x4 x0 = {bflo(ww.x), bfhi(ww.x), bflo(ww.y), bfhi(ww.y)}, x1 = {bflo(ww.z), bfhi(ww.z), bflo(ww.w), bfhi(ww.w)};
-                *(f32x4*)(p + k) = x0 * ri * gv[j][0]; *(f32x4*)(p + k + 4) = x1 * ri * gv[j][1]; } }
+    {
+        const float* gnorm = KIN(I_GNORM) + l * 128; const int lane = F.lane; const float gn0 = gnorm[2 * lane], gn1 = gnorm[2 * lane + 1];
+        unsigned* fq = (unsigned*)(F.ws + WS_CTL) + CW_FQ + (l * 8 + xg) * 16;
+        unsigned* gp = (unsigned*)(F.ws + WS_CTL) + CW_GLAP + (l * 8 + xg) * 256;
+        const int nit = last ? 128 : 144;
+        int nxt_v = 0;
+        if (F.tid == 0) nxt_v = (int)__hip_atomic_fetch_add(fq, 1u, __ATOMIC_RELAXED, __HIP_MEMORY_SCOPE_AGENT);
+        for (;;) {
+            if (F.tid == 0) *itw = nxt_v;
+            asm volatile("s_waitcnt lgkmcnt(0)" ::: "memory"); __builtin_amdgcn_s_barrier(); asm volatile("" ::: "memory");
+            const int it = __builtin_amdgcn_readfirstlane(*itw);
+            if (it >= nit) break;
+            if (F.tid == 0) nxt_v = (int)__hip_atomic_fetch_add(fq, 1u, __ATOMIC_RELAXED, __HIP_MEMORY_SCOPE_AGENT);
+            const int j = (it >> 2) + (last ? 4 : 0), h = it & 3;
+            int cf, cb, rowbase;
+            if (j < 4) { cf = j; cb = 3 - j; rowbase = MLAT + xg * 256 + 64 * j; }
+            else { const int t = j - 4; const int ci = (t & 1) ? 16 + (t >> 1) : 15 - (t >> 1); cf = 4 + ci; cb = 35 - ci; rowbase = xg * 2048 + ci * 64; }
+            const int r0 = rowbase + 8 * F.wave;
+            unsigned wg[8];
+#pragma unroll
+            for (int u = 0; u < 8; ++u) wg[u] = *(const unsigned*)(Z + (size_t)(r0 + u) * NZ + ZC_GO + h * 128 + 2 * lane);
+            if (F.wave == 0) {
+                const int pd = (lane >> 2) & 1; unsigned* pp = gp + (h * 2 + pd) * 32 + (lane & 3); const unsigned need = (unsigned)((pd ? cb : cf) + 1); unsigned sp = 0u;
+                for (;;) {
+                    const unsigned v = __hip_atomic_load(pp, __ATOMIC_RELAXED, __HIP_MEMORY_SCOPE_AGENT);
+                    if (__builtin_amdgcn_ballot_w64(v >= need) == ~0ull || ++sp > (1u << 16)) break;
+                    __builtin_amdgcn_s_sleep(8);
+                }
+            }
+            asm volatile("s_waitcnt lgkmcnt(0)" ::: "memory"); __builtin_amdgcn_s_barrier(); asm volatile("" ::: "memory");
+            unsigned wf[8], wb[8];
+#pragma unroll
+            for (int u = 0; u < 8; ++u) { const size_t row = (size_t)(r0 + u);
+                wf[u] = __hip_atomic_load((unsigned*)(OG + row * 512 + h * 128 + 2 * lane), __ATOMIC_RELAXED, __HIP_MEMORY_SCOPE_AGENT);
+                wb[u] = __hip_atomic_load((unsigned*)(OG + (size_t)MTOT * 512 + row * 512 + h * 128 + 2 * lane), __ATOMIC_RELAXED, __HIP_MEMORY_SCOPE_AGENT); }
+#pragma unroll
+            for (int u = 0; u < 8; ++u) {
+                const float x0 = bflo(wf[u]) + bflo(wb[u]), x1 = bfhi(wf[u]) + bfhi(wb[u]);
+                const float ss = wave_sum(x0 * x0 + x1 * x1, lane); const float ri = 1.0f / sqrtf(ss * (1.0f / 128.0f) + 1e-6f);
+                const float g0 = bflo(wg[u]), g1 = bfhi(wg[u]);
+                const float y0 = x0 * ri * gn0 * (g0 / (1.0f + expf(-g0))), y1 = x1 * ri * gn1 * (g1 / (1.0f + expf(-g1)));
+                *(unsigned*)(Y + (size_t)(r0 + u) * 1024 + 512 + h * 128 + 2 * lane) = pk2(y0, y1);
+            }
+        }
     }
 }
 
@@ -1349,7 +1463,6 @@
             }
         }
     } else if constexpr (PT == 4) phase_mixer(F, l, last);
-    else if constexpr (PT == 3) phase_gla_finish(F, l, last);
     else if constexpr (PT == 5) {
         pg8::Gemm g{(const pg8::bf16_t*)(F.ws + WS_Y), (const pg8::bf16_t*)(F.ws + WS_WOUT) + (size_t)l * 1024 * 1024, MLAT, 1024, 1024, 256};
         pg8::StaticOrder S; S.init(MLAT, 1024, F.G, F.bx);
@@ -1372,7 +1485,7 @@
             }
         } else {
             pg8::EpiResT<false> E;
-            E.xin_lat = nullptr; E.xin_ctx = nullptr; E.xbin = XB; E.xbout = XB;
+            E.xin_lat = nullptr; E.xin_ctx = nullptr; E.xbin = XB; E.xbout = last ? (pg8::bf16_t*)(F.ws + WS_XB1) : XB;
             E.gt = modl + 2048; E.gn = KIN(I_N2G) + l * 1024; E.scn = modl + 4096;
             E.XM = (pg8::bf16_t*)(F.ws + WS_XM); E.ssq = (float*)(F.ws + WS_SSQA); E.row_base = 0;
             pg8::gemm_phase<pg8::EpiResT<false>, pg8::StaticOrder, true, true>(F.lds, g, S, E, F.tid);
@@ -1402,6 +1515,11 @@
     } else if constexpr (PT == 8) {
         pg8::Gemm g{(const pg8::bf16_t*)(F.ws + WS_Z), (const pg8::bf16_t*)(F.ws + WS_WDN) + (size_t)l * 1024 * FFD, MLAT, 1024, FFD, 256};
         pg8::StaticOrder S; S.init(MLAT, 1024, F.G, F.bx);
+        if (last) {
+            pg8::EpiFinal EF{(const pg8::bf16_t*)(F.ws + WS_XB1), modl + 5120, KIN(I_FNG), KOUT(), (float*)(F.ws + WS_SSQB), (unsigned*)(F.ws + WS_CTL) + CW_FIN};
+            pg8::gemm_phase<pg8::EpiFinal, pg8::StaticOrder, true, true>(F.lds, g, S, EF, F.tid);
+            return;
+        }
         pg8::EpiResT<false> E;
         E.xin_lat = nullptr; E.xin_ctx = nullptr; E.xbin = (const pg8::bf16_t*)KOUT(); E.xbout = last ? (pg8::bf16_t*)(F.ws + WS_XM) : (pg8::bf16_t*)KOUT();
         E.gt = modl + 5120;
@@ -1420,7 +1538,7 @@
         }
         { float* za = (float*)(F.ws + WS_SSQA); for (int i = F.vcu * NTHREADS + F.tid; i < MTOT; i += F.G * NTHREADS) za[i] = 0.f; }
         if (l == 0 && F.bx >= 128) { convert_range(F, 1, 0, CV_ALL, (F.bx - 128) * NWAVES + F.wave, (F.G - 128) * NWAVES); gate_fold(F, 1, (F.bx - 128) * NTHREADS + F.tid, (F.G - 128) * NTHREADS); bias_items(F, 134, 268, F.bx - 128, F.G - 128); }
-    } else phase_final(F);
+    }
 }
 __global__ void __launch_bounds__(NTHREADS, 2) mk_fwd(Args args) {
     extern __shared__ __attribute__((aligned(16))) unsigned char lds_raw[];
@@ -1430,18 +1548,16 @@
     __syncthreads();
     const int wave_id = __builtin_amdgcn_readfirstlane(threadIdx.x >> 6);
     XcdBarrier bar = xcd_barrier_post((unsigned*)(args.ws + WS_CTL) + CW_BAR, MISC + 8);
-    run_phase<0>(wave_id, lds0, 0); xcd_barrier(bar, wave_id);
+    run_phase<0>(wave_id, lds0, 0);
     run_phase<1>(wave_id, lds0, 0); xcd_barrier(bar, wave_id);
 #pragma unroll 1
     for (int l = 0; l < DEPTH; ++l) {
         run_phase<2>(wave_id, lds0, l); xcd_barrier(bar, wave_id);
         run_phase<4>(wave_id, lds0, l); xcd_barrier(bar, wave_id);
-        run_phase<3>(wave_id, lds0, l); xcd_barrier(bar, wave_id);
         run_phase<5>(wave_id, lds0, l); xcd_barrier(bar, wave_id);
         run_phase<6>(wave_id, lds0, l); xcd_barrier(bar, wave_id);
-        run_phase<8>(wave_id, lds0, l); xcd_barrier(bar, wave_id);
-    }
-    run_phase<9>(wave_id, lds0, 0);
+        run_phase<8>(wave_id, lds0, l); if (l + 1 < DEPTH) xcd_barrier(bar, wave_id);
+    }
 }
 
 extern "C" void kernel_launch(void* const* d_in, const int* in_sizes, int n_in, void* d_out, int out_size, void* d_ws, size_t ws_size, hipStream_t stream) {
```
